# Optimization experiments

Measured on AMD Instinct MI355X. Metric: run time of the kernel, lower is better.

The kernel has to match this reference:

```python
"""One inference step of a 4-layer hybrid autoregressive decoder trunk, run for a prompt group and a
sample group that share the same weights.

Each layer: the four mixing branches run in parallel on the same input h. They are gated linear
attention (GLA), sliding-window GQA with ALiBi and attention sinks, RWKV-7 time mixing, and
cross-attention into 256 memory tokens. The branches come from one combined input projection.
Each branch is projected to D_MODEL, the branches are merged by per-channel sigmoid gates, and one
output projection follows. Then the DeepNorm post-LayerNorm residual, a SwiGLU FFN, and a second
DeepNorm post-LayerNorm.

Inputs
  x_prompt   (BATCH, SEQ, D_MODEL)          prompt tokens at positions 0..SEQ-1
  x_sample   (DEC_BATCH, DEC_SEQ, D_MODEL)  new tokens at positions PAST_LEN..PAST_LEN+DEC_SEQ-1
  mem_prompt (BATCH, MEM_TOKENS, D_MODEL)   memory tokens of the prompt requests
  cache_swa_k, cache_swa_v (DEPTH, DEC_BATCH, WINDOW, SWA_KV_HEADS, SWA_HEAD_DIM)
      the last min(WINDOW, PAST_LEN) window k/v rows
  cache_mem_k, cache_mem_v (DEPTH, DEC_BATCH, MEM_TOKENS, MEM_HEADS, MEM_HEAD_DIM)
      memory keys / values
  state_gla        (DEPTH, DEC_BATCH, GLA_HEADS, GLA_DK, GLA_DV)         GLA matrix state
  state_rwkv       (DEPTH, DEC_BATCH, RWKV_HEADS, RWKV_HEAD, RWKV_HEAD)  RWKV-7 state [value, key]
  state_rwkv_shift (DEPTH, DEC_BATCH, 1, RWKV_COLS)  previous token's RWKV projected features
  followed by the per-layer weights, stacked on a leading DEPTH axis.

Output tuple
  y_prompt (BATCH, SEQ, D_MODEL), y_sample (DEC_BATCH, DEC_SEQ, D_MODEL),
  new_swa_k_prompt, new_swa_v_prompt (DEPTH, BATCH, WINDOW, SWA_KV_HEADS, SWA_HEAD_DIM),
  new_mem_k_prompt, new_mem_v_prompt (DEPTH, BATCH, MEM_TOKENS, MEM_HEADS, MEM_HEAD_DIM),
  new_gla_prompt        (DEPTH, BATCH, GLA_HEADS, GLA_DK, GLA_DV),
  new_rwkv_prompt       (DEPTH, BATCH, RWKV_HEADS, RWKV_HEAD, RWKV_HEAD),
  new_rwkv_shift_prompt (DEPTH, BATCH, 1, RWKV_COLS),
  new_swa_k_sample, new_swa_v_sample (DEPTH, DEC_BATCH, WINDOW, SWA_KV_HEADS, SWA_HEAD_DIM),
  new_gla_sample        (DEPTH, DEC_BATCH, GLA_HEADS, GLA_DK, GLA_DV),
  new_rwkv_sample       (DEPTH, DEC_BATCH, RWKV_HEADS, RWKV_HEAD, RWKV_HEAD),
  new_rwkv_shift_sample (DEPTH, DEC_BATCH, 1, RWKV_COLS)
"""
import math
import jax
import jax.numpy as jnp
from jax import lax

D_MODEL = 2048
BATCH = 2
SEQ = 4096
DEPTH = 4
DEC_BATCH = 32
DEC_SEQ = 4
PAST_LEN = 16384

N_BRANCH = 4
BRANCH_WIDTH = D_MODEL // 2
GLA_HEADS = 4
GLA_QK = BRANCH_WIDTH // 2
GLA_V = BRANCH_WIDTH
GLA_DK = GLA_QK // GLA_HEADS
GLA_DV = GLA_V // GLA_HEADS
GLA_GATE_RANK = 16
GLA_TAU = 16.0
GLA_CHUNK = 64
SWA_HEAD_DIM = 64
SWA_Q_HEADS = BRANCH_WIDTH // SWA_HEAD_DIM
SWA_KV_HEADS = 2
WINDOW = 128
SWA_BLOCK = 128
RWKV_HEAD = 64
RWKV_HEADS = BRANCH_WIDTH // RWKV_HEAD
RWKV_DECAY_RANK = 64
RWKV_A_RANK = 64
RWKV_GATE_RANK = 128
RWKV_SIZES = (BRANCH_WIDTH, BRANCH_WIDTH, BRANCH_WIDTH, RWKV_DECAY_RANK, RWKV_A_RANK, RWKV_GATE_RANK)
RWKV_COLS = 3 * BRANCH_WIDTH + RWKV_DECAY_RANK + RWKV_A_RANK + RWKV_GATE_RANK
MEM_TOKENS = 256
MEM_HEADS = 4
MEM_HEAD_DIM = BRANCH_WIDTH // MEM_HEADS
D_FF = -(-8 * D_MODEL // (3 * 256)) * 256
DEEPNORM_ALPHA = (2 * DEPTH) ** 0.25
DEEPNORM_BETA = (8 * DEPTH) ** -0.25
NEG = -1e30
IN_SIZES = (GLA_QK, GLA_QK, GLA_V, GLA_V, GLA_GATE_RANK,
            SWA_Q_HEADS * SWA_HEAD_DIM, SWA_KV_HEADS * SWA_HEAD_DIM, SWA_KV_HEADS * SWA_HEAD_DIM,
            RWKV_COLS, MEM_HEADS * MEM_HEAD_DIM, N_BRANCH * D_MODEL)


def _split(u, sizes):
    pts, acc = [], 0
    for s in sizes[:-1]:
        acc += s
        pts.append(acc)
    return jnp.split(u, pts, axis=-1)


def _heads(t, h):
    return t.reshape(t.shape[:-1] + (h, t.shape[-1] // h))


def layer_norm(x, g, b, eps=1e-5):
    xf = x.astype(jnp.float32)
    mu = xf.mean(-1, keepdims=True)
    var = jnp.mean(jnp.square(xf - mu), -1, keepdims=True)
    return ((xf - mu) * lax.rsqrt(var + eps) * g + b).astype(x.dtype)


def head_norm(o, g, b, eps):
    of = o.astype(jnp.float32)
    mu = of.mean(-1, keepdims=True)
    var = jnp.mean(jnp.square(of - mu), -1, keepdims=True)
    n = (of - mu) * lax.rsqrt(var + eps)
    return n.reshape(o.shape[:-2] + (-1,)) * g + b


def alibi_slopes():
    return 2.0 ** (-8.0 * jnp.arange(1, SWA_Q_HEADS + 1, dtype=jnp.float32) / SWA_Q_HEADS)


def sink_softmax(s, sink):
    m = jnp.maximum(s.max(-1, keepdims=True), sink)
    p = jnp.exp(s - m)
    return p / (p.sum(-1, keepdims=True) + jnp.exp(sink - m))


def gla_chunked(q, k, v, log_a, s0):
    B, L, H, _ = q.shape
    C = math.gcd(GLA_CHUNK, L)
    n = L // C

    def to_chunks(t):
        return t.reshape(B, n, C, H, t.shape[-1]).transpose(1, 0, 3, 2, 4)

    causal = jnp.tril(jnp.ones((C, C), dtype=bool))

    def step(S, inp):
        qi, ki, vi, ai = inp
        b = jnp.cumsum(ai, axis=-2)
        q_dec = qi * jnp.exp(b)
        att = jnp.einsum('bhtk,bhsk->bhts', q_dec, ki * jnp.exp(-b))
        att = jnp.where(causal, att, 0.0)
        o = jnp.einsum('bhts,bhsv->bhtv', att, vi) + jnp.einsum('bhtk,bhkv->bhtv', q_dec, S)
        b_last = b[:, :, -1:, :]
        S = (jnp.exp(b_last[:, :, 0, :])[..., None] * S
             + jnp.einsum('bhsk,bhsv->bhkv', ki * jnp.exp(b_last - b), vi))
        return S, o

    S, o = lax.scan(step, s0, (to_chunks(q), to_chunks(k), to_chunks(v), to_chunks(log_a)))
    return o.transpose(1, 0, 3, 2, 4).reshape(B, L, H, v.shape[-1]), S


def swa_banded(q, k, v, sinks):
    B, L, HQ, D = q.shape
    KV = k.shape[2]
    G = HQ // KV
    T = SWA_BLOCK
    nb = L // T
    qb = q.reshape(B, nb, T, KV, G, D)

    def with_prev(t):
        tb = t.reshape(B, nb, T, KV, D)
        prev = jnp.concatenate([jnp.zeros_like(tb[:, :1]), tb[:, :-1]], axis=1)
        return jnp.concatenate([prev, tb], axis=2)

    k2, v2 = with_prev(k), with_prev(v)
    s = jnp.einsum('bntkgd,bnskd->bnkgts', qb, k2).astype(jnp.float32) * SWA_HEAD_DIM ** -0.5
    dist = T + jnp.arange(T)[:, None] - jnp.arange(2 * T)[None, :]
    valid = (dist >= 0) & (dist <= WINDOW)
    valid = valid[None] & ((jnp.arange(nb) > 0)[:, None, None] | (jnp.arange(2 * T) >= T)[None, None, :])
    slopes = alibi_slopes().reshape(KV, G, 1, 1)
    s = jnp.where(valid[None, :, None, None], s - slopes * dist, NEG)
    p = sink_softmax(s, sinks.astype(jnp.float32).reshape(KV, G, 1, 1))
    o = jnp.einsum('bnkgts,bnskd->bntkgd', p.astype(v.dtype), v2)
    return o.reshape(B, L, HQ, D)


def swa_with_buffer(q, k, v, kbuf, vbuf, sinks):
    B, L, HQ, D = q.shape
    KV = k.shape[2]
    G = HQ // KV
    W = kbuf.shape[1]
    kc = jnp.concatenate([kbuf.astype(k.dtype), k], axis=1)
    vc = jnp.concatenate([vbuf.astype(v.dtype), v], axis=1)
    s = jnp.einsum('btkgd,bskd->bkgts', q.reshape(B, L, KV, G, D), kc).astype(jnp.float32) * SWA_HEAD_DIM ** -0.5
    dist = W + jnp.arange(L)[:, None] - jnp.arange(W + L)[None, :]
    valid = (dist >= 0) & (dist <= WINDOW)
    slopes = alibi_slopes().reshape(KV, G, 1, 1)
    s = jnp.where(valid, s - slopes * dist, NEG)
    p = sink_softmax(s, sinks.astype(jnp.float32).reshape(KV, G, 1, 1))
    o = jnp.einsum('bkgts,bskd->btkgd', p.astype(v.dtype), vc).reshape(B, L, HQ, D)
    return o, kc[:, L:], vc[:, L:]


def rwkv7_scan(r, w, k, v, kk, a, s0):
    def step(S, inp):
        rt, wt, kt, vt, kkt, at = inp
        S = (S * wt[:, :, None, :]
             - jnp.einsum('bhvk,bhk->bhv', S, kkt)[..., None] * (kkt * at)[:, :, None, :]
             + vt[..., None] * kt[:, :, None, :])
        return S, jnp.einsum('bhvk,bhk->bhv', S, rt)

    xs = tuple(t.transpose(1, 0, 2, 3) for t in (r, w, k, v, kk, a))
    S, y = lax.scan(step, s0, xs)
    return y.transpose(1, 0, 2, 3), S


def rwkv7_branch(ru, prev, s0, p):
    B, L, _ = ru.shape
    f32 = jnp.float32
    shifted = jnp.concatenate([prev.astype(ru.dtype), ru[:, :-1]], axis=1)
    xm = (ru + (shifted - ru) * p['rwkv_mu']).astype(f32)
    r, k, v, wd, ad, gd = _split(xm, RWKV_SIZES)
    log_w = -jax.nn.softplus(-(p['rwkv_w0'] + jnp.tanh(wd) @ p['rwkv_w2'])) - 0.5
    decay = jnp.exp(-jnp.exp(log_w))
    a = jax.nn.sigmoid(p['rwkv_a0'] + ad @ p['rwkv_a2'])
    g = jax.nn.sigmoid(gd) @ p['rwkv_g2']
    kk = _heads(k * p['rwkv_k_k'], RWKV_HEADS)
    kk = kk / jnp.maximum(jnp.sqrt(jnp.sum(kk * kk, axis=-1, keepdims=True)), 1e-12)
    k = k * (1.0 + (a - 1.0) * p['rwkv_k_a'])
    rh, kh, vh, ah, wh = (_heads(t, RWKV_HEADS) for t in (r, k, v, a, decay))
    y, S = rwkv7_scan(rh, wh, kh, vh, kk, ah, s0.astype(f32))
    y = head_norm(y, p['rwkv_ln_g'], p['rwkv_ln_b'], 64e-5)
    bonus = (jnp.sum(rh * kh * p['rwkv_r_k'], axis=-1, keepdims=True) * vh).reshape(B, L, BRANCH_WIDTH)
    out = (y + bonus) * g
    return out.astype(ru.dtype), S.astype(s0.dtype), ru[:, -1:]


def mem_attend(q, mk, mv):
    s = jnp.einsum('bthd,bmhd->bhtm', q, mk.astype(q.dtype)).astype(jnp.float32) * MEM_HEAD_DIM ** -0.5
    pr = jax.nn.softmax(s, axis=-1)
    return jnp.einsum('bhtm,bmhd->bthd', pr.astype(q.dtype), mv.astype(q.dtype))


def trunk_layer(h, p, mem_k, mem_v, gla_s0, rwkv_s0, rwkv_prev, swa_kbuf, swa_vbuf):
    B, L, _ = h.shape
    f32 = jnp.float32
    u = h @ p['w_in']
    gq, gk, gv, gr, ga, sq, sk, sv, ru, mq, gpre = _split(u, IN_SIZES)

    log_a = jax.nn.log_sigmoid((ga @ p['gla_a_up'] + p['gla_a_b']).astype(f32)) / GLA_TAU
    o_a, gla_s = gla_chunked(_heads(gq, GLA_HEADS).astype(f32) * GLA_DK ** -0.5,
                             _heads(gk, GLA_HEADS).astype(f32),
                             _heads(gv, GLA_HEADS).astype(f32),
                             _heads(log_a, GLA_HEADS), gla_s0.astype(f32))
    o_a = (head_norm(o_a, p['gla_norm_g'], p['gla_norm_b'], 1e-5) * jax.nn.silu(gr.astype(f32))).astype(h.dtype)

    q_b = _heads(sq, SWA_Q_HEADS)
    k_b = _heads(sk, SWA_KV_HEADS)
    v_b = _heads(sv, SWA_KV_HEADS)
    if swa_kbuf is None:
        o_b = swa_banded(q_b, k_b, v_b, p['swa_sinks'])
        new_kbuf, new_vbuf = k_b[:, L - WINDOW:], v_b[:, L - WINDOW:]
    else:
        o_b, new_kbuf, new_vbuf = swa_with_buffer(q_b, k_b, v_b, swa_kbuf, swa_vbuf, p['swa_sinks'])
    o_b = o_b.reshape(B, L, BRANCH_WIDTH).astype(h.dtype)

    o_c, rwkv_s, rwkv_last = rwkv7_branch(ru, rwkv_prev, rwkv_s0, p)

    o_m = mem_attend(_heads(mq, MEM_HEADS), mem_k, mem_v).reshape(B, L, BRANCH_WIDTH).astype(h.dtype)

    branches = jnp.stack([o_a, o_b, o_c.astype(h.dtype), o_m], axis=2)
    gate = jax.nn.sigmoid(gpre.reshape(B, L, N_BRANCH, D_MODEL) + p['gate_b'])
    merged = jnp.einsum('btnd,btnd->btd', gate, jnp.einsum('btnw,nwd->btnd', branches, p['w_branch']))
    x = layer_norm(DEEPNORM_ALPHA * h + merged @ p['w_out'], p['ln1_g'], p['ln1_b'])

    gg, uu = jnp.split(x @ p['w_gu'], 2, axis=-1)
    x = layer_norm(DEEPNORM_ALPHA * x + (jax.nn.silu(gg) * uu) @ p['w_down'], p['ln2_g'], p['ln2_b'])
    return x, new_kbuf, new_vbuf, gla_s, rwkv_s, rwkv_last


def setup_inputs(seed: int = 0) -> dict:
    key = jax.random.key(seed)
    ks = iter(jax.random.split(key, 64))
    f32 = jnp.float32

    def nrm(shape, scale=1.0):
        return jax.random.normal(next(ks), shape, f32) * scale

    def near(shape, center, noise=0.05):
        return center + nrm(shape, noise)

    beta = DEEPNORM_BETA
    win_rows = min(WINDOW, PAST_LEN)
    n_in = sum(IN_SIZES)
    return {
        'x_prompt': nrm((BATCH, SEQ, D_MODEL)),
        'x_sample': nrm((DEC_BATCH, DEC_SEQ, D_MODEL)),
        'mem_prompt': nrm((BATCH, MEM_TOKENS, D_MODEL)),
        'cache_swa_k': nrm((DEPTH, DEC_BATCH, win_rows, SWA_KV_HEADS, SWA_HEAD_DIM)),
        'cache_swa_v': nrm((DEPTH, DEC_BATCH, win_rows, SWA_KV_HEADS, SWA_HEAD_DIM)),
        'cache_mem_k': nrm((DEPTH, DEC_BATCH, MEM_TOKENS, MEM_HEADS, MEM_HEAD_DIM)),
        'cache_mem_v': nrm((DEPTH, DEC_BATCH, MEM_TOKENS, MEM_HEADS, MEM_HEAD_DIM)),
        'state_gla': nrm((DEPTH, DEC_BATCH, GLA_HEADS, GLA_DK, GLA_DV)),
        'state_rwkv': nrm((DEPTH, DEC_BATCH, RWKV_HEADS, RWKV_HEAD, RWKV_HEAD), 0.3),
        'state_rwkv_shift': nrm((DEPTH, DEC_BATCH, 1, RWKV_COLS)),
        'w_in': nrm((DEPTH, D_MODEL, n_in), D_MODEL ** -0.5),
        'gate_b': nrm((DEPTH, N_BRANCH, D_MODEL), 0.1),
        'gla_a_up': nrm((DEPTH, GLA_GATE_RANK, GLA_QK), GLA_GATE_RANK ** -0.5),
        'gla_a_b': nrm((DEPTH, GLA_QK), 0.1),
        'gla_norm_g': near((DEPTH, GLA_V), 1.0),
        'gla_norm_b': nrm((DEPTH, GLA_V), 0.02),
        'swa_sinks': nrm((DEPTH, SWA_Q_HEADS), 0.5),
        'rwkv_mu': jax.random.uniform(next(ks), (DEPTH, RWKV_COLS), f32),
        'rwkv_w0': nrm((DEPTH, BRANCH_WIDTH), 0.5),
        'rwkv_w2': nrm((DEPTH, RWKV_DECAY_RANK, BRANCH_WIDTH), RWKV_DECAY_RANK ** -0.5),
        'rwkv_a0': nrm((DEPTH, BRANCH_WIDTH), 0.1),
        'rwkv_a2': nrm((DEPTH, RWKV_A_RANK, BRANCH_WIDTH), RWKV_A_RANK ** -0.5),
        'rwkv_g2': nrm((DEPTH, RWKV_GATE_RANK, BRANCH_WIDTH), RWKV_GATE_RANK ** -0.5),
        'rwkv_k_k': near((DEPTH, BRANCH_WIDTH), 0.85),
        'rwkv_k_a': near((DEPTH, BRANCH_WIDTH), 1.0),
        'rwkv_r_k': nrm((DEPTH, RWKV_HEADS, RWKV_HEAD), 0.1),
        'rwkv_ln_g': near((DEPTH, BRANCH_WIDTH), 1.0),
        'rwkv_ln_b': nrm((DEPTH, BRANCH_WIDTH), 0.02),
        'w_mem_kv': nrm((DEPTH, D_MODEL, 2 * MEM_HEADS * MEM_HEAD_DIM), D_MODEL ** -0.5),
        'w_branch': nrm((DEPTH, N_BRANCH, BRANCH_WIDTH, D_MODEL), BRANCH_WIDTH ** -0.5 * beta),
        'w_out': nrm((DEPTH, D_MODEL, D_MODEL), D_MODEL ** -0.5 * beta),
        'ln1_g': near((DEPTH, D_MODEL), 1.0),
        'ln1_b': nrm((DEPTH, D_MODEL), 0.02),
        'w_gu': nrm((DEPTH, D_MODEL, 2 * D_FF), D_MODEL ** -0.5),
        'w_down': nrm((DEPTH, D_FF, D_MODEL), D_FF ** -0.5 * beta),
        'ln2_g': near((DEPTH, D_MODEL), 1.0),
        'ln2_b': nrm((DEPTH, D_MODEL), 0.02),
    }


def reference(x_prompt, x_sample, mem_prompt, cache_swa_k, cache_swa_v, cache_mem_k, cache_mem_v,
              state_gla, state_rwkv, state_rwkv_shift, w_in, gate_b, gla_a_up, gla_a_b, gla_norm_g,
              gla_norm_b, swa_sinks, rwkv_mu, rwkv_w0, rwkv_w2, rwkv_a0, rwkv_a2, rwkv_g2, rwkv_k_k,
              rwkv_k_a, rwkv_r_k, rwkv_ln_g, rwkv_ln_b, w_mem_kv, w_branch, w_out, ln1_g, ln1_b,
              w_gu, w_down, ln2_g, ln2_b):
    stacked = {'w_in': w_in, 'gate_b': gate_b, 'gla_a_up': gla_a_up, 'gla_a_b': gla_a_b,
               'gla_norm_g': gla_norm_g, 'gla_norm_b': gla_norm_b, 'swa_sinks': swa_sinks,
               'rwkv_mu': rwkv_mu, 'rwkv_w0': rwkv_w0, 'rwkv_w2': rwkv_w2, 'rwkv_a0': rwkv_a0,
               'rwkv_a2': rwkv_a2, 'rwkv_g2': rwkv_g2, 'rwkv_k_k': rwkv_k_k, 'rwkv_k_a': rwkv_k_a,
               'rwkv_r_k': rwkv_r_k, 'rwkv_ln_g': rwkv_ln_g, 'rwkv_ln_b': rwkv_ln_b,
               'w_mem_kv': w_mem_kv, 'w_branch': w_branch, 'w_out': w_out, 'ln1_g': ln1_g,
               'ln1_b': ln1_b, 'w_gu': w_gu, 'w_down': w_down, 'ln2_g': ln2_g, 'ln2_b': ln2_b}
    bp = x_prompt.shape[0]
    yp, ys = x_prompt, x_sample
    p_swk, p_swv, p_mk, p_mv, p_gla, p_rw, p_rs = [], [], [], [], [], [], []
    s_swk, s_swv, s_gla, s_rw, s_rs = [], [], [], [], []
    for l in range(DEPTH):
        p = {name: arr[l] for name, arr in stacked.items()}
        mk, mv = jnp.split(mem_prompt @ p['w_mem_kv'], 2, axis=-1)
        mk, mv = _heads(mk, MEM_HEADS), _heads(mv, MEM_HEADS)
        gla0 = jnp.zeros((bp, GLA_HEADS, GLA_DK, GLA_DV), jnp.float32)
        rwkv0 = jnp.zeros((bp, RWKV_HEADS, RWKV_HEAD, RWKV_HEAD), jnp.float32)
        prev0 = jnp.zeros((bp, 1, RWKV_COLS), x_prompt.dtype)
        yp, kb, vb, gs, rs, rl = trunk_layer(yp, p, mk, mv, gla0, rwkv0, prev0, None, None)
        p_swk.append(kb); p_swv.append(vb); p_mk.append(mk); p_mv.append(mv)
        p_gla.append(gs); p_rw.append(rs); p_rs.append(rl)
        ys, kb, vb, gs, rs, rl = trunk_layer(ys, p, cache_mem_k[l], cache_mem_v[l], state_gla[l],
                                            state_rwkv[l], state_rwkv_shift[l],
                                            cache_swa_k[l], cache_swa_v[l])
        s_swk.append(kb); s_swv.append(vb); s_gla.append(gs); s_rw.append(rs); s_rs.append(rl)
    return (yp, ys,
            jnp.stack(p_swk), jnp.stack(p_swv), jnp.stack(p_mk), jnp.stack(p_mv),
            jnp.stack(p_gla), jnp.stack(p_rw), jnp.stack(p_rs),
            jnp.stack(s_swk), jnp.stack(s_swv), jnp.stack(s_gla), jnp.stack(s_rw), jnp.stack(s_rs))
```

## Files before the change

kernel.hip:

```cpp
#include <hip/hip_runtime.h>
#include <cstdio>
#include <cstdint>
#include <cstring>

#define LAS __attribute__((address_space(3)))
typedef unsigned short bf16_t;
typedef short bf16x8 __attribute__((ext_vector_type(8)));
typedef float f32x4 __attribute__((ext_vector_type(4)));
typedef float f32x2 __attribute__((ext_vector_type(2)));
typedef unsigned u32x4 __attribute__((ext_vector_type(4)));
typedef unsigned u32x2 __attribute__((ext_vector_type(2)));

constexpr int DM = 2048, NL = 4;
constexpr int PB = 2, PS = 4096, MP = PB * PS;
constexpr int SB = 32, SS = 4, MS = SB * SS;
constexpr int MT = MP + MS;
constexpr int MPAD = 8448;
constexpr int NIN = 16912, NINP = 17152;
constexpr int U_GQ = 0, U_GK = 512, U_GV = 1024, U_GR = 2048, U_GA = 3072, U_SQ = 3328, U_SK = 4352, U_SV = 4480, U_RU = 4608, U_MQ = 7936, U_GP = 8960;
constexpr int RWC = 3328, BW = 1024, DFF = 5632, MEMT = 256;
constexpr float ALPHA = 1.681792830507429f;

constexpr size_t O_YP = 0;
constexpr size_t O_YS = O_YP + (size_t)MP * DM;
// ... 135 lines not shown
                for (int n = 0; n < 2; ++n) acc[a][b][m][n] = (f32x4){0.f, 0.f, 0.f, 0.f};
    bf16x8 At[4][2], B0[2][2], B1[2][2];
    const char* cA = g.a_base(cur); const char* cB = g.b_base(cur);
    if constexpr (SP2) {
        PG8_STAGE(PG8_SB(0, 0), cB, voffB); PG8_STAGE(PG8_SB(0, 1), cB + hstepB, voffB); PG8_STAGE(PG8_SA(0, 0), cA, voffA); PG8_STAGE(PG8_SA(0, 1), cA + hstepA, voffA);
        if (wr == 1) PG8_BAR;
        PG8_WAIT_V(2); PG8_BAR;
        PG8_STAGE(PG8_SB(1, 0), cB + kstep, voffB); PG8_STAGE(PG8_SA(1, 0), cA + kstep, voffA); PG8_STAGE(PG8_SB(1, 1), cB + hstepB + kstep, voffB);
        PG8_WAIT_V(6); PG8_BAR;
    } else {
        PG8_STAGE(PG8_SB(0, 0), cB, voffB); PG8_STAGE(PG8_SA(0, 0), cA, voffA); PG8_STAGE(PG8_SB(0, 1), cB + hstepB, voffB); PG8_STAGE(PG8_SA(0, 1), cA + hstepA, voffA);
        if (wr == 1) PG8_BAR;
        PG8_WAIT_V(4); PG8_BAR;
        PG8_STAGE(PG8_SB(1, 0), cB + kstep, voffB); PG8_STAGE(PG8_SA(1, 0), cA + kstep, voffA); PG8_STAGE(PG8_SB(1, 1), cB + hstepB + kstep, voffB);
        PG8_WAIT_V(6); PG8_BAR;
    }
    for (;;) {
        const bool has_next = g.next(ui + 1, nxt);
        const char* nA = has_next ? g.a_base(nxt) : cA; const char* nB = has_next ? g.b_base(nxt) : cB;
#pragma unroll 1
        for (int t = 0; t < nt; t += 2) {
            const bool last = (t == nt - 2);
            const char* a1 = cA + (size_t)(t + 1) * kstep;
            const char* a2 = last ? nA : cA + (size_t)(t + 2) * kstep; const char* b2 = last ? nB : cB + (size_t)(t + 2) * kstep;
            const char* a3 = a2 + kstep; const char* b3 = b2 + kstep;
            if constexpr (SP2) {
            PG8_LDB(B0, 0, 0); PG8_LDB(B1, 0, 1); PG8_SCHED; PG8_LDA(At, 0, 0); PG8_STAGE(PG8_SA(1, 1), a1 + hstepA, voffA);
            PG8_WAIT_V(8); PG8_WAIT_L(0); PG8_BAR; PG8_MMA(0, 0, At, B0); PG8_MMA(0, 1, At, B1); PG8_BAR; PG8_SCHED;
            PG8_LDA(At, 0, 1); PG8_STAGE(PG8_SB(0, 0), b2, voffB); PG8_STAGE(PG8_SB(0, 1), b2 + hstepB, voffB); PG8_STAGE(PG8_SA(0, 0), a2, voffA);
            PG8_WAIT_V(8); PG8_WAIT_L(0); PG8_BAR; PG8_MMA(1, 0, At, B0); PG8_MMA(1, 1, At, B1); PG8_BAR; PG8_SCHED;
            PG8_LDB(B0, 1, 0); PG8_LDB(B1, 1, 1); PG8_SCHED; PG8_LDA(At, 1, 0); PG8_STAGE(PG8_SA(0, 1), a2 + hstepA, voffA);
            PG8_WAIT_V(8); PG8_WAIT_L(0); PG8_BAR; PG8_MMA(0, 0, At, B0); PG8_MMA(0, 1, At, B1); PG8_BAR; PG8_SCHED;
            PG8_LDA(At, 1, 1); PG8_STAGE(PG8_SB(1, 0), b3, voffB); PG8_STAGE(PG8_SB(1, 1), b3 + hstepB, voffB); PG8_STAGE(PG8_SA(1, 0), a3, voffA);
            PG8_WAIT_V(8); PG8_WAIT_L(0); PG8_BAR; PG8_MMA(1, 0, At, B0); PG8_MMA(1, 1, At, B1); PG8_BAR; PG8_SCHED;
            } else {
            PG8_LDB(B0, 0, 0); PG8_SCHED; PG8_LDA(At, 0, 0); PG8_STAGE(PG8_SA(1, 1), a1 + hstepA, voffA);
            PG8_WAIT_L(8); PG8_BAR; PG8_WAIT_L(0); PG8_MMA(0, 0, At, B0); PG8_BAR; PG8_SCHED;
            PG8_LDB(B1, 0, 1); PG8_STAGE(PG8_SB(0, 0), b2, voffB);
            PG8_BAR; PG8_WAIT_L(0); PG8_MMA(0, 1, At, B1); PG8_BAR;
            PG8_LDA(At, 0, 1); PG8_STAGE(PG8_SA(0, 0), a2, voffA);
            PG8_BAR; PG8_WAIT_L(0); PG8_MMA(1, 0, At, B0); PG8_BAR; PG8_SCHED;
            PG8_STAGE(PG8_SB(0, 1), b2 + hstepB, voffB);
            PG8_WAIT_V(6); PG8_BAR; PG8_MMA(1, 1, At, B1); PG8_BAR;
            PG8_LDB(B0, 1, 0); PG8_SCHED; PG8_LDA(At, 1, 0); PG8_STAGE(PG8_SA(0, 1), a2 + hstepA, voffA);
            PG8_WAIT_L(8); PG8_BAR; PG8_WAIT_L(0); PG8_MMA(0, 0, At, B0); PG8_BAR; PG8_SCHED;
            PG8_LDB(B1, 1, 1); PG8_STAGE(PG8_SB(1, 0), b3, voffB);
            PG8_BAR; PG8_WAIT_L(0); PG8_MMA(0, 1, At, B1); PG8_BAR;
            PG8_LDA(At, 1, 1); PG8_STAGE(PG8_SA(1, 0), a3, voffA);
            PG8_BAR; PG8_WAIT_L(0); PG8_MMA(1, 0, At, B0); PG8_BAR; PG8_SCHED;
            PG8_STAGE(PG8_SB(1, 1), b3 + hstepB, voffB);
            PG8_WAIT_V(6); PG8_BAR; PG8_MMA(1, 1, At, B1); PG8_BAR;
            }
        }
        if constexpr (ALIGN_EPI) { if (wr == 0) PG8_BAR; }
        E(acc, cur, wr, wc, fr, fq);
        if (!has_next) break;
#pragma unroll
        for (int a = 0; a < 2; ++a)
#pragma unroll
            for (int b = 0; b < 2; ++b)
#pragma unroll
                for (int m = 0; m < 4; ++m)
#pragma unroll
                    for (int n = 0; n < 2; ++n) acc[a][b][m][n] = (f32x4){0.f, 0.f, 0.f, 0.f};
        cur = nxt; cA = nA; cB = nB; ++ui;
        if constexpr (ALIGN_EPI) { if (wr == 1) PG8_BAR; }
    }
    PG8_WAIT_V(0);
    if constexpr (!ALIGN_EPI) { if (wr == 0) PG8_BAR; }
    PG8_BAR;
#undef PG8_SA
#undef PG8_SB
#undef PG8_STAGE
#undef PG8_LDA
#undef PG8_LDB
#undef PG8_MMA
#undef PG8_WAIT_V
#undef PG8_WAIT_L
#undef PG8_BAR
#undef PG8_SCHED
}

struct EpiBf16 {
    static constexpr bool PERM = true;
    bf16_t* O; long zs; int ldc, pad;
    __device__ __forceinline__ void operator()(const f32x4 (&acc)[2][2][4][2], const Unit& u, int wr, int wc, int fr, int fq) const {
        const int row0 = u.pm * BM + wr * 64 + fr, col0 = u.pn * BM + wc * 32 + 8 * fq; bf16_t* base = O + (long)u.z * zs;
#pragma unroll
        for (int ai = 0; ai < 2; ++ai)
#pragma unroll
            for (int m = 0; m < 4; ++m) { bf16_t* rowp = base + (size_t)(row0 + ai * HALF + m * 16) * ldc + col0;
#pragma unroll
                for (int bj = 0; bj < 2; ++bj) { const f32x4 v0 = acc[ai][bj][m][0], v1 = acc[ai][bj][m][1];
                    u32x4 w; w.x = pk2(v0[0], v0[1]); w.y = pk2(v0[2], v0[3]); w.z = pk2(v1[0], v1[1]); w.w = pk2(v1[2], v1[3]);
                    *(u32x4*)(rowp + bj * HALF) = w; } }
    }
};
struct EpiMem {
    static constexpr bool PERM = false;
    float* outK; float* outV; bf16_t* kb; bf16_t* vt;
    __device__ __forceinline__ void operator()(const f32x4 (&acc)[2][2][4][2], const Unit& u, int wr, int wc, int fr, int fq) const {
        const int row0 = u.pm * BM + wr * 64 + fr, col0 = u.pn * BM + wc * 32 + 4 * fq;
#pragma unroll
        for (int ai = 0; ai < 2; ++ai)
#pragma unroll
            for (int m = 0; m < 4; ++m) { const int row = row0 + ai * HALF + m * 16;
#pragma unroll
                for (int bj = 0; bj < 2; ++bj)
#pragma unroll
                    for (int n = 0; n < 2; ++n) { const int col = col0 + bj * HALF + n * 16; const f32x4 v = acc[ai][bj][m][n];
                        if (col < 1024) { *(f32x4*)(outK + ((size_t)u.z * 512 + row) * 1024 + col) = v;
                            u32x2 w; w.x = pk2(v[0], v[1]); w.y = pk2(v[2], v[3]); *(u32x2*)(kb + ((size_t)u.z * 512 + row) * 1024 + col) = w; }
                        else { const int c = col - 1024; *(f32x4*)(outV + ((size_t)u.z * 512 + row) * 1024 + c) = v;
                            const int b = row >> 8, mm = row & 255, h = c >> 8, d = c & 255; bf16_t* p = vt + ((((size_t)u.z * 2 + b) * 4 + h) * 256 + d) * 256 + mm;
                            p[0] = f2bf(v[0]); p[256] = f2bf(v[1]); p[512] = f2bf(v[2]); p[768] = f2bf(v[3]); } } }
    }
};
struct EpiMerge {
    static constexpr bool PERM = true;
    float* MG; bf16_t* MGB; const bf16_t* U; const float* gate_b;
    __device__ __forceinline__ void operator()(const f32x4 (&acc)[2][2][4][2], const Unit& u, int wr, int wc, int fr, int fq) const {
        const int row0 = u.pm * BM + wr * 64 + fr, col0 = u.pn * BM + wc * 32 + 8 * fq;
#pragma unroll
        for (int bj = 0; bj < 2; ++bj) { const int col = col0 + bj * HALF; const f32x4 gb0 = *(const f32x4*)(gate_b + u.z * DM + col), gb1 = *(const f32x4*)(gate_b + u.z * DM + col + 4);
#pragma unroll
            for (int ai = 0; ai < 2; ++ai)
#pragma unroll
                for (int m = 0; m < 4; ++m) { const int row = row0 + ai * HALF + m * 16; float gp[8], r[8];
                    unpack8(*(const u32x4*)(U + (size_t)row * NINP + U_GP + u.z * DM + col), gp);
#pragma unroll
                    for (int j = 0; j < 4; ++j) { r[j] = sigmoidf_(gp[j] + gb0[j]) * acc[ai][bj][m][0][j]; r[4 + j] = sigmoidf_(gp[4 + j] + gb1[j]) * acc[ai][bj][m][1][j]; }
                    bf16_t* mp = MGB + (size_t)row * DM + col;
                    if (u.z > 0) { float pv[8]; unpack8(*(const u32x4*)mp, pv);
#pragma unroll
                        for (int j = 0; j < 8; ++j) r[j] += pv[j]; }
                    *(u32x4*)mp = (u32x4){pk2(r[0], r[1]), pk2(r[2], r[3]), pk2(r[4], r[5]), pk2(r[6], r[7])}; } }
    }
};
struct EpiRes {
    static constexpr bool PERM = true;
    const bf16_t* R; bf16_t* Y;
    __device__ __forceinline__ void operator()(const f32x4 (&acc)[2][2][4][2], const Unit& u, int wr, int wc, int fr, int fq) const {
        const int row0 = u.pm * BM + wr * 64 + fr, col0 = u.pn * BM + wc * 32 + 8 * fq;
#pragma unroll
        for (int ai = 0; ai < 2; ++ai)
#pragma unroll
            for (int m = 0; m < 4; ++m) { const size_t ro = (size_t)(row0 + ai * HALF + m * 16) * DM + col0;
#pragma unroll
                for (int bj = 0; bj < 2; ++bj) { const size_t o = ro + bj * HALF; float rv[8]; unpack8(*(const u32x4*)(R + o), rv);
                    const f32x4 y0 = (f32x4){rv[0], rv[1], rv[2], rv[3]} * ALPHA + acc[ai][bj][m][0], y1 = (f32x4){rv[4], rv[5], rv[6], rv[7]} * ALPHA + acc[ai][bj][m][1];
                    *(u32x4*)(Y + o) = (u32x4){pk2(y0[0], y0[1]), pk2(y0[2], y0[3]), pk2(y1[0], y1[1]), pk2(y1[2], y1[3])}; } }
    }
};
struct EpiSwiGLU {
    static constexpr bool PERM = true;
    bf16_t* O;
    __device__ __forceinline__ void operator()(const f32x4 (&acc)[2][2][4][2], const Unit& u, int wr, int wc, int fr, int fq) const {
        const int row0 = u.pm * BM + wr * 64 + fr, col0 = u.pn * HALF + wc * 32 + 8 * fq;
#pragma unroll
        for (int ai = 0; ai < 2; ++ai)
#pragma unroll
            for (int m = 0; m < 4; ++m) { bf16_t* rowp = O + (size_t)(row0 + ai * HALF + m * 16) * DFF + col0;
                float r[8];
#pragma unroll
                for (int n = 0; n < 2; ++n)
#pragma unroll
                    for (int j = 0; j < 4; ++j) { const float gg = acc[ai][0][m][n][j], uu = acc[ai][1][m][n][j]; r[n * 4 + j] = gg * sigmoidf_(gg) * uu; }
                u32x4 w; w.x = pk2(r[0], r[1]); w.y = pk2(r[2], r[3]); w.z = pk2(r[4], r[5]); w.w = pk2(r[6], r[7]);
                *(u32x4*)rowp = w; }
    }
};
struct EpiScore {
    static constexpr bool PERM = false;
    float* SC;
    __device__ __forceinline__ void operator()(const f32x4 (&acc)[2][2][4][2], const Unit& u, int wr, int wc, int fr, int fq) const {
        const int row0 = u.pm * BM + wr * 64 + fr, col0 = wc * 32 + 4 * fq; float* base = SC + (size_t)u.z * 4096 * 256;
#pragma unroll
        for (int ai = 0; ai < 2; ++ai)
#pragma unroll
            for (int m = 0; m < 4; ++m) { float* rowp = base + (size_t)(row0 + ai * HALF + m * 16) * 256 + col0;
#pragma unroll
                for (int bj = 0; bj < 2; ++bj)
#pragma unroll
                    for (int n = 0; n < 2; ++n) *(f32x4*)(rowp + bj * HALF + n * 16) = acc[ai][bj][m][n] * 0.0625f; }
    }
};
struct EpiPV {
    static constexpr bool PERM = true;
    bf16_t* O;
    __device__ __forceinline__ void operator()(const f32x4 (&acc)[2][2][4][2], const Unit& u, int wr, int wc, int fr, int fq) const {
        const int b = u.z >> 2, h = u.z & 3; const int row0 = b * PS + u.pm * BM + wr * 64 + fr, col0 = h * 256 + wc * 32 + 8 * fq;
#pragma unroll
        for (int ai = 0; ai < 2; ++ai)
#pragma unroll
            for (int m = 0; m < 4; ++m) { bf16_t* rowp = O + (size_t)(row0 + ai * HALF + m * 16) * BW + col0;
#pragma unroll
                for (int bj = 0; bj < 2; ++bj) { const f32x4 v0 = acc[ai][bj][m][0], v1 = acc[ai][bj][m][1];
                    u32x4 w; w.x = pk2(v0[0], v0[1]); w.y = pk2(v0[2], v0[3]); w.z = pk2(v1[0], v1[1]); w.w = pk2(v1[2], v1[3]);
                    *(u32x4*)(rowp + bj * HALF) = w; } }
    }
};
}


#define XB_TMO      128
#define XB_XCNT(j)  (256  + 64 * (j))
#define XB_XSUB(j)  (1280 + 64 * (j))
#define XB_XGEN(j)  (2304 + 64 * (j))
#define XB_TOP      3328
#define XB_TOPGEN   3392
#define XCD_BAR_WORDS 3456
#define XB_SPIN_CAP (1u << 18)
__device__ __forceinline__ unsigned xb_ld(unsigned* p)              { return __hip_atomic_load(p, __ATOMIC_RELAXED, __HIP_MEMORY_SCOPE_AGENT); }
__device__ __forceinline__ unsigned xb_add(unsigned* p, unsigned v) { return __hip_atomic_fetch_add(p, v, __ATOMIC_RELAXED, __HIP_MEMORY_SCOPE_AGENT); }
__device__ __forceinline__ unsigned xb_xcc_id() { return (unsigned)__builtin_amdgcn_s_getreg((3 << 11) | 20) & 0xFu; }
#define XB_SPIN(cond, bar) do { unsigned _sp = 0; while (cond) { __builtin_amdgcn_s_sleep(1); \
    if ((++_sp & 255u) == 0u) { if (xb_ld(&(bar)[XB_TMO])) break; if (_sp > XB_SPIN_CAP) { atomicAdd(&(bar)[XB_TMO], 1u); break; } } } } while (0)
struct XcdBarrier { unsigned* bar; unsigned x; volatile LAS unsigned* st; };
__device__ __forceinline__ XcdBarrier xcd_barrier_post(unsigned* bar, volatile LAS unsigned* st) {
    XcdBarrier b; b.bar = bar; b.x = xb_xcc_id(); b.st = st;
    if (threadIdx.x == 0) (void)xb_add(&bar[XB_XCNT(b.x)], 1u);
    return b;
}
__device__ __forceinline__ void xcd_barrier_complete(unsigned* bar, unsigned x, unsigned& nloc, unsigned& nx) {
    const unsigned G = gridDim.x * gridDim.y * gridDim.z;
    unsigned sum, cnt, mine, sp = 0u;
    for (;;) {
        sum = 0u; cnt = 0u; mine = 0u;
#pragma unroll
        for (unsigned j = 0; j < 16; ++j) { const unsigned c = xb_ld(&bar[XB_XCNT(j)]); sum += c; cnt += (c > 0u) ? 1u : 0u; mine = (j == x) ? c : mine; }
        if (sum == G) break;
        __builtin_amdgcn_s_sleep(1);
        if ((++sp & 255u) == 0u) { if (xb_ld(&bar[XB_TMO])) break; if (sp > XB_SPIN_CAP) { atomicAdd(&bar[XB_TMO], 1u); break; } }
    }
    nloc = mine > 0u ? mine : 1u; nx = cnt > 0u ? cnt : 1u;
}
__device__ __forceinline__ void xcd_barrier(const XcdBarrier& b) {
    asm volatile("s_waitcnt vmcnt(0)" ::: "memory");
    __syncthreads();
    if (threadIdx.x == 0) {
        unsigned* bar = b.bar;
        __builtin_amdgcn_s_waitcnt(0);
        unsigned nloc = b.st[0], nx = b.st[1];
        if (nloc == 0u) { xcd_barrier_complete(bar, b.x, nloc, nx); b.st[0] = nloc; b.st[1] = nx; }
        const unsigned old = xb_add(&bar[XB_XSUB(b.x)], 1u);
        const unsigned gen = old / nloc;
        if (old + 1u == (gen + 1u) * nloc) {
            __builtin_amdgcn_fence(__ATOMIC_RELEASE, "agent");
            asm volatile("s_waitcnt vmcnt(0)" ::: "memory");
            const unsigned og = xb_add(&bar[XB_TOP], 1u);
            const unsigned tg = og / nx;
            if (og + 1u == (tg + 1u) * nx) xb_add(&bar[XB_TOPGEN], 1u);
            else XB_SPIN(xb_ld(&bar[XB_TOPGEN]) == tg, bar);
            __builtin_amdgcn_fence(__ATOMIC_ACQUIRE, "agent");
            xb_add(&bar[XB_XGEN(b.x)], 1u);
            asm volatile("s_waitcnt vmcnt(0)" ::: "memory");
        } else {
            XB_SPIN(xb_ld(&bar[XB_XGEN(b.x)]) == gen, bar);
            __builtin_amdgcn_fence(__ATOMIC_ACQUIRE, "agent");
            asm volatile("s_waitcnt vmcnt(0)" ::: "memory");
        }
    }
    __syncthreads();
}

struct Ctx { int tid, lane, wave, bid, G; LAS unsigned char* lds; };
__device__ __forceinline__ Ctx fresh(const Ctx& c0) { Ctx c; c.wave = c0.wave; c.bid = c0.bid; c.G = c0.G; c.lds = c0.lds; asm volatile("" : "+s"(c.bid), "+s"(c.G), "+s"(c.wave));
    int lane = (int)__builtin_amdgcn_mbcnt_hi(~0u, __builtin_amdgcn_mbcnt_lo(~0u, 0u)); asm volatile("" : "+v"(lane)); c.lane = lane; c.tid = c.wave * 64 + lane; return c; }

__device__ __forceinline__ int colmap(int mode, int n) {
    if (mode == 1) return n < 3088 ? n : (n < 3328 ? -1 : n - 240);
    if (mode == 2) { const int t = n >> 8, j = n & 255; return j < 128 ? t * 128 + j : DFF + t * 128 + (j - 128); }
    return n;
}
__device__ __forceinline__ void wprep_load(f32x4 (&rg)[8], const float* __restrict__ src, int K, int Nsrc, int Ndst, int mode, size_t sbs, int item, int tid) {
    const int nx = Ndst / 256, ny = K / 64; const int bx = item % nx, by = (item / nx) % ny, bz = item / (nx * ny);
    const int tx = tid & 63, ty = tid >> 6, cm = colmap(mode, bx * 256 + tx * 4); const float* s = src + (size_t)bz * sbs + (size_t)(by * 64 + ty) * Nsrc + cm;
#pragma unroll
    for (int i = 0; i < 8; ++i) rg[i] = cm >= 0 ? *(const f32x4*)(s + (size_t)(8 * i) * Nsrc) : (f32x4){0.f, 0.f, 0.f, 0.f};
}
__device__ __forceinline__ void ph_wprep(const Ctx& c, const float* __restrict__ src, bf16_t* __restrict__ dst, int K, int Nsrc, int Ndst, int mode, int nbatch, size_t sbs, size_t dbs) {
    LAS float* tile = (LAS float*)c.lds;
    const int nx = Ndst / 256, ny = K / 64, total = nx * ny * nbatch;
    const int tid = c.tid, tx = tid & 63, ty = tid >> 6, n = tid >> 1, kh = tid & 1;
    f32x4 rg[8];
    int item = c.bid;
    if (item < total) wprep_load(rg, src, K, Nsrc, Ndst, mode, sbs, item, tid);
    for (; item < total; item += c.G) {
        __syncthreads();
#pragma unroll
        for (int i = 0; i < 8; ++i) *(LAS f32x4*)(tile + (ty + 8 * i) * 260 + tx * 4) = rg[i];
        __syncthreads();
        const int bx = item % nx, by = (item / nx) % ny, bz = item / (nx * ny);
        if (item + c.G < total) wprep_load(rg, src, K, Nsrc, Ndst, mode, sbs, item + c.G, tid);
        bf16_t* d = dst + (size_t)bz * dbs + (size_t)(bx * 256 + n) * K + by * 64 + kh * 32;
#pragma unroll
        for (int g = 0; g < 4; ++g) { unsigned p[4];
#pragma unroll
            for (int e = 0; e < 4; ++e) p[e] = pk2(tile[(kh * 32 + g * 8 + 2 * e) * 260 + n], tile[(kh * 32 + g * 8 + 2 * e + 1) * 260 + n]);
            *(u32x4*)(d + g * 8) = (u32x4){p[0], p[1], p[2], p[3]}; }
    }
    __syncthreads();
}
__device__ __forceinline__ void ph_xprep(const Ctx& c, const float* __restrict__ xp, const float* __restrict__ xs, const float* __restrict__ mem, float* __restrict__ HF, bf16_t* __restrict__ HB, bf16_t* __restrict__ MEMB) {
    const size_t nH = (size_t)MPAD * DM / 4, nM = (size_t)512 * DM / 4;
    for (size_t i4 = (size_t)c.bid * 512 + c.tid; i4 < nH + nM; i4 += (size_t)c.G * 512) {
        if (i4 < nH) {
            const size_t e = i4 * 4; f32x4 v = (f32x4){0.f, 0.f, 0.f, 0.f};
            if (e < (size_t)MP * DM) v = *(const f32x4*)(xp + e); else if (e < (size_t)MT * DM) v = *(const f32x4*)(xs + (e - (size_t)MP * DM));
            if (HF != nullptr) *(f32x4*)(HF + e) = v;
            u32x2 w; w.x = pk2(v[0], v[1]); w.y = pk2(v[2], v[3]); *(u32x2*)(HB + e) = w;
        } else {
            const size_t e = (i4 - nH) * 4; const f32x4 v = *(const f32x4*)(mem + e); u32x2 w; w.x = pk2(v[0], v[1]); w.y = pk2(v[2], v[3]); *(u32x2*)(MEMB + e) = w;
        }
    }
}
__device__ __forceinline__ void ph_ln(const Ctx& c, const bf16_t* __restrict__ Y, const float* __restrict__ g, const float* __restrict__ b, float* __restrict__ XF, bf16_t* __restrict__ XB, float* __restrict__ OUT, int nrows, int nout) {
    const int lane = c.lane;
    for (int row = c.bid * 8 + c.wave; row < nrows; row += c.G * 8) {
        const bf16_t* y = Y + (size_t)row * DM; float v[4][8]; float s = 0.f;
#pragma unroll
        for (int j = 0; j < 4; ++j) { unpack8(*(const u32x4*)(y + j * 512 + lane * 8), v[j]);
#pragma unroll
            for (int e2 = 0; e2 < 8; ++e2) s += v[j][e2]; }
        const float mean = wave_sum(s) * (1.0f / DM); float q = 0.f;
#pragma unroll
        for (int j = 0; j < 4; ++j)
#pragma unroll
            for (int e2 = 0; e2 < 8; ++e2) { const float d = v[j][e2] - mean; q += d * d; }
        const float rstd = rsqrtf(wave_sum(q) * (1.0f / DM) + 1e-5f);
#pragma unroll
        for (int j = 0; j < 4; ++j) { const int cc = j * 512 + lane * 8; const f32x4 g0 = *(const f32x4*)(g + cc), g1 = *(const f32x4*)(g + cc + 4), b0 = *(const f32x4*)(b + cc), b1 = *(const f32x4*)(b + cc + 4);
            const f32x4 o0 = ((f32x4){v[j][0], v[j][1], v[j][2], v[j][3]} - mean) * rstd * g0 + b0, o1 = ((f32x4){v[j][4], v[j][5], v[j][6], v[j][7]} - mean) * rstd * g1 + b1;
            const size_t off = (size_t)row * DM + cc;
            if (XF != nullptr) { *(f32x4*)(XF + off) = o0; *(f32x4*)(XF + off + 4) = o1; }
            *(u32x4*)(XB + off) = (u32x4){pk2(o0[0], o0[1]), pk2(o0[2], o0[3]), pk2(o1[0], o1[1]), pk2(o1[2], o1[3])};
            if (OUT != nullptr && row < nout) { *(f32x4*)(OUT + off) = o0; *(f32x4*)(OUT + off + 4) = o1; } }
    }
}
__device__ __forceinline__ void ph_softmax256(const Ctx& c, const float* __restrict__ SC, bf16_t* __restrict__ P, int nrows) {
    const int lane = c.lane;
    for (int row = c.bid * 8 + c.wave; row < nrows; row += c.G * 8) {
        const f32x4 v = *(const f32x4*)(SC + (size_t)row * 256 + lane * 4);
        const float mx = wave_max(fmaxf(fmaxf(v[0], v[1]), fmaxf(v[2], v[3])));
        f32x4 e; e[0] = __expf(v[0] - mx); e[1] = __expf(v[1] - mx); e[2] = __expf(v[2] - mx); e[3] = __expf(v[3] - mx);
        const float inv = 1.0f / wave_sum((e[0] + e[1]) + (e[2] + e[3]));
        u32x2 w; w.x = pk2(e[0] * inv, e[1] * inv); w.y = pk2(e[2] * inv, e[3] * inv); *(u32x2*)(P + (size_t)row * 256 + lane * 4) = w;
    }
}
__device__ __forceinline__ void ph_copy_outs(const Ctx& c, const bf16_t* __restrict__ U, const float* __restrict__ ck, const float* __restrict__ cv, float* __restrict__ out, int layer) {
    constexpr int nA = PB * 128 * 128, nB = SB * 128 * 128, nC = PB * RWC, nD = SB * RWC;
    for (int i = c.bid * 512 + c.tid; i < nA + nB + nC + nD; i += c.G * 512) {
        if (i < nA) { const int b = i / 16384, j = (i >> 7) & 127, cc = i & 127; const size_t ur = (size_t)(b * PS + PS - 128 + j) * NINP;
            out[O_SWKP + (size_t)layer * nA + i] = bf2f(U[ur + U_SK + cc]); out[O_SWVP + (size_t)layer * nA + i] = bf2f(U[ur + U_SV + cc]); continue; }
        int k = i - nA;
        if (k < nB) { const int sq = k / 16384, j = (k >> 7) & 127, cc = k & 127; float kv, vv;
            if (j < 124) { const size_t o = ((size_t)sq * 128 + j + 4) * 128 + cc; kv = ck[o]; vv = cv[o]; }
            else { const size_t ur = (size_t)(MP + sq * SS + j - 124) * NINP; kv = bf2f(U[ur + U_SK + cc]); vv = bf2f(U[ur + U_SV + cc]); }
            out[O_SWKS + (size_t)layer * nB + k] = kv; out[O_SWVS + (size_t)layer * nB + k] = vv; continue; }
        k -= nB;
        if (k < nC) { const int b = k / RWC, cc = k - b * RWC; out[O_RSP + (size_t)layer * nC + k] = bf2f(U[(size_t)(b * PS + PS - 1) * NINP + U_RU + cc]); continue; }
        k -= nC;
        { const int sq = k / RWC, cc = k - sq * RWC; out[O_RSS + (size_t)layer * nD + k] = bf2f(U[(size_t)(MP + sq * SS + SS - 1) * NINP + U_RU + cc]); }
    }
}

__device__ __forceinline__ void seq_info(int sq, int& row0, int& L) { if (sq < PB) { row0 = sq * PS; L = PS; } else { row0 = MP + (sq - PB) * SS; L = SS; } }

__device__ __forceinline__ void ph_gla_naive(const Ctx& c, const bf16_t* __restrict__ U, const float* __restrict__ s0, const float* __restrict__ a_up, const float* __restrict__ a_b,
                                             const float* __restrict__ ng, const float* __restrict__ nb, bf16_t* __restrict__ OB, float* __restrict__ outP, float* __restrict__ outS) {
    LAS float* qs = (LAS float*)c.lds;
    LAS float* ks = qs + 16 * 128; LAS float* as = ks + 16 * 128; LAS float* os = as + 16 * 128;
    const int kh = c.tid >> 8, vt = c.tid & 255, lane = c.lane;
    for (int u = c.bid; u < (PB + SB) * 4; u += c.G) {
        const int sq = u >> 2, h = u & 3;
        int row0, L; seq_info(sq, row0, L);
        float S[64];
        if (sq >= PB) { const float* p = s0 + (((size_t)(sq - PB) * 4 + h) * 128 + kh * 64) * 256 + vt;
#pragma unroll
            for (int kk = 0; kk < 64; ++kk) S[kk] = p[(size_t)kk * 256]; }
        else {
#pragma unroll
            for (int kk = 0; kk < 64; ++kk) S[kk] = 0.f; }
        for (int t0 = 0; t0 < L; t0 += 16) {
            const int nT = (L - t0) < 16 ? (L - t0) : 16;
            for (int idx = c.tid; idx < nT * 128; idx += 512) {
                const int tt = idx >> 7, kk = idx & 127; const bf16_t* ur = U + (size_t)(row0 + t0 + tt) * NINP;
                qs[idx] = bf2f(ur[U_GQ + h * 128 + kk]) * 0.08838834764831845f; ks[idx] = bf2f(ur[U_GK + h * 128 + kk]);
                float x = a_b[h * 128 + kk];
#pragma unroll
                for (int r = 0; r < 16; ++r) x += bf2f(ur[U_GA + r]) * a_up[r * 512 + h * 128 + kk];
                const float ls = (fminf(x, 0.f) - log1pf(__expf(-fabsf(x)))) * (1.0f / 16.0f);
                as[idx] = __expf(ls);
            }
            __syncthreads();
            for (int tt = 0; tt < nT; ++tt) {
                const float v = bf2f(U[(size_t)(row0 + t0 + tt) * NINP + U_GV + h * 256 + vt]); float o = 0.f; const int lb = tt * 128 + kh * 64;
#pragma unroll
                for (int kk = 0; kk < 64; ++kk) { S[kk] = as[lb + kk] * S[kk] + ks[lb + kk] * v; o += qs[lb + kk] * S[kk]; }
                os[(kh * 16 + tt) * 256 + vt] = o;
            }
            __syncthreads();
            for (int tt = c.wave; tt < nT; tt += 8) {
                float x[4]; float s = 0.f;
#pragma unroll
                for (int j = 0; j < 4; ++j) { x[j] = os[tt * 256 + lane + 64 * j] + os[(16 + tt) * 256 + lane + 64 * j]; s += x[j]; }
                const float mean = wave_sum(s) * (1.0f / 256.0f); float q = 0.f;
#pragma unroll
                for (int j = 0; j < 4; ++j) { const float d = x[j] - mean; q += d * d; }
                const float rstd = rsqrtf(wave_sum(q) * (1.0f / 256.0f) + 1e-5f);
                const size_t row = (size_t)(row0 + t0 + tt);
#pragma unroll
                for (int j = 0; j < 4; ++j) { const int cc = h * 256 + lane + 64 * j; const float n = (x[j] - mean) * rstd * ng[cc] + nb[cc];
                    const float gr = bf2f(U[row * NINP + U_GR + cc]); OB[row * BW + cc] = f2bf(n * gr * sigmoidf_(gr)); }
            }
            __syncthreads();
        }
        float* op = (sq < PB ? outP + (((size_t)sq * 4 + h) * 128 + kh * 64) * 256 : outS + (((size_t)(sq - PB) * 4 + h) * 128 + kh * 64) * 256) + vt;
#pragma unroll
        for (int kk = 0; kk < 64; ++kk) op[(size_t)kk * 256] = S[kk];
    }
}

__device__ __forceinline__ f32x4 mma16(bf16x8 x, bf16x8 y, f32x4 c) { return __builtin_amdgcn_mfma_f32_16x16x32_bf16(x, y, c, 0, 0, 0); }
__device__ __forceinline__ bf16x8 pack_acc(const f32x4& a, const f32x4& b) {
    u32x4 p; p.x = pk2(a[0], a[1]); p.y = pk2(a[2], a[3]); p.z = pk2(b[0], b[1]); p.w = pk2(b[2], b[3]); return __builtin_bit_cast(bf16x8, p);
}
__device__ __forceinline__ void gla_chunk_info(int u, int& row0, int& ntok, int& h) {
    if (u < 512) { const int b = u >> 8; h = (u >> 6) & 3; row0 = b * PS + (u & 63) * 64; ntok = 64; }
    else { const int s = u - 512; h = s & 3; row0 = MP + (s >> 2) * SS; ntok = SS; }
}
__device__ __forceinline__ void ph_gla_pre(const Ctx& c, const bf16_t* __restrict__ U, const float* __restrict__ a_up, const float* __restrict__ a_b,
                                           bf16_t* __restrict__ QD, bf16_t* __restrict__ KHT, bf16_t* __restrict__ EE, bf16_t* __restrict__ VT, float* __restrict__ GC) {
    LAS float* ga_l = (LAS float*)c.lds;
    LAS float* tot = ga_l + 64 * 16;
    LAS bf16_t* Qd_l = (LAS bf16_t*)(tot + 4 * 128);
    LAS bf16_t* Kn_l = Qd_l + 64 * 136;
    LAS bf16_t* v_l = Kn_l + 64 * 136;
    LAS bf16_t* qr_l = v_l + 64 * 264;
    LAS bf16_t* kr_l = qr_l + 64 * 136;
    const int tid = c.tid, lane = c.lane, r = lane & 15, q = lane >> 4, w = c.wave;
    for (int u = (c.bid + c.G / 2) % c.G; u < GL_NCH; u += c.G) {
        int row0, ntok, h; gla_chunk_info(u, row0, ntok, h);
        for (int i = tid; i < 64 * 16; i += 512) { const int t = i >> 4, rr = i & 15; ga_l[i] = t < ntok ? bf2f(U[(size_t)(row0 + t) * NINP + U_GA + rr]) : 0.f; }
        for (int i = tid; i < 64 * 32; i += 512) { const int t = i >> 5, c8 = i & 31; u32x4 vv = (u32x4){0u, 0u, 0u, 0u};
            if (t < ntok) vv = *(const u32x4*)(U + (size_t)(row0 + t) * NINP + U_GV + h * 256 + c8 * 8);
            *(LAS u32x4*)(v_l + t * 264 + c8 * 8) = vv; }
        for (int i = tid; i < 64 * 16; i += 512) { const int t = i >> 4, c8 = i & 15; u32x4 qv = (u32x4){0u, 0u, 0u, 0u}, kv = qv;
            if (t < ntok) { const bf16_t* ur = U + (size_t)(row0 + t) * NINP + h * 128 + c8 * 8; qv = *(const u32x4*)(ur + U_GQ); kv = *(const u32x4*)(ur + U_GK); }
            *(LAS u32x4*)(qr_l + t * 136 + c8 * 8) = qv; *(LAS u32x4*)(kr_l + t * 136 + c8 * 8) = kv; }
        __syncthreads();
        const int kk = tid & 127, tq = tid >> 7;
        float cum[16];
        { float aup[16];
#pragma unroll
          for (int rr = 0; rr < 16; ++rr) aup[rr] = a_up[rr * 512 + h * 128 + kk];
          const float ab = a_b[h * 128 + kk]; float run = 0.f;
#pragma unroll
          for (int j = 0; j < 16; ++j) { const int t = tq * 16 + j; float x = ab;
#pragma unroll
              for (int rr = 0; rr < 16; ++rr) x += ga_l[t * 16 + rr] * aup[rr];
              const float la = t < ntok ? (fminf(x, 0.f) - __logf(1.0f + __expf(-fabsf(x)))) * (1.0f / 16.0f) : 0.f;
              run += la; cum[j] = run; }
          tot[tq * 128 + kk] = run; }
        __syncthreads();
        { float prefix = 0.f, bC = 0.f;
#pragma unroll
          for (int g = 0; g < 4; ++g) { const float tv = tot[g * 128 + kk]; bC += tv; if (g < tq) prefix += tv; }
          unsigned khp[8];
#pragma unroll
          for (int j = 0; j < 16; j += 2) { float kh2[2];
#pragma unroll
              for (int e = 0; e < 2; ++e) { const int t = tq * 16 + j + e; const float b = prefix + cum[j + e]; const float qv = bf2f(qr_l[t * 136 + kk]), kv = bf2f(kr_l[t * 136 + kk]);
                  Qd_l[t * 136 + kk] = f2bf(qv * __expf(b) * 0.08838834764831845f); Kn_l[t * 136 + kk] = f2bf(kv * __expf(-b)); kh2[e] = kv * __expf(bC - b); }
              khp[j >> 1] = pk2(kh2[0], kh2[1]); }
          bf16_t* kp = KHT + (size_t)u * 8192 + kk * 64 + tq * 16;
          *(u32x4*)kp = (u32x4){khp[0], khp[1], khp[2], khp[3]}; *(u32x4*)(kp + 8) = (u32x4){khp[4], khp[5], khp[6], khp[7]};
          if (tq == 0) GC[(size_t)u * 128 + kk] = __expf(bC); }
        __syncthreads();
        { const int tb = w >> 1;
#pragma unroll
          for (int e = 0; e < 2; ++e) { const int ib = (w & 1) * 2 + e; f32x4 d = (f32x4){0.f, 0.f, 0.f, 0.f};
              if (ib <= tb) {
                  bf16x8 kf4[4], qf4[4];
#pragma unroll
                  for (int ks = 0; ks < 4; ++ks) { kf4[ks] = *(const LAS bf16x8*)(Kn_l + (ib * 16 + r) * 136 + ks * 32 + q * 8); qf4[ks] = *(const LAS bf16x8*)(Qd_l + (tb * 16 + r) * 136 + ks * 32 + q * 8); }
                  __builtin_amdgcn_sched_barrier(0);
#pragma unroll
                  for (int ks = 0; ks < 4; ++ks) d = mma16(kf4[ks], qf4[ks], d); }
              const int t = tb * 16 + r, i0 = ib * 16 + q * 4;
#pragma unroll
              for (int jj = 0; jj < 4; ++jj) if (i0 + jj > t) d[jj] = 0.f;
              u32x2 o; o.x = pk2(d[0], d[1]); o.y = pk2(d[2], d[3]); *(u32x2*)(EE + (size_t)u * 4096 + t * 64 + i0) = o; } }
        for (int i = tid; i < 64 * 16; i += 512) { const int t = i >> 4, c8 = i & 15; *(u32x4*)(QD + (size_t)u * 8192 + t * 128 + c8 * 8) = *(const LAS u32x4*)(Qd_l + t * 136 + c8 * 8); }
        { const int val = tid & 255, th = tid >> 8;
#pragma unroll
          for (int tg = 0; tg < 4; ++tg) { const int t0 = th * 32 + tg * 8; unsigned p4[4];
#pragma unroll
              for (int e = 0; e < 4; ++e) p4[e] = (unsigned)v_l[(t0 + 2 * e) * 264 + val] | ((unsigned)v_l[(t0 + 2 * e + 1) * 264 + val] << 16);
              *(u32x4*)(VT + (size_t)u * 16384 + val * 64 + t0) = (u32x4){p4[0], p4[1], p4[2], p4[3]}; } }
        __syncthreads();
    }
}
struct GlaStage { u32x4 qd[2], kh[2], e, vt, gc; };
__device__ __forceinline__ void gla_stage_load(GlaStage& s, const bf16_t* __restrict__ QD, const bf16_t* __restrict__ KHT, const bf16_t* __restrict__ EE, const bf16_t* __restrict__ VT, const float* __restrict__ GC,
                                               int ch, int sl, int tid) {
    const bf16_t* qp = QD + (size_t)ch * 8192 + tid * 8; s.qd[0] = *(const u32x4*)qp; s.qd[1] = *(const u32x4*)(qp + 4096);
    const bf16_t* kp = KHT + (size_t)ch * 8192 + tid * 8; s.kh[0] = *(const u32x4*)kp; s.kh[1] = *(const u32x4*)(kp + 4096);
    s.e = *(const u32x4*)(EE + (size_t)ch * 4096 + tid * 8);
    s.vt = *(const u32x4*)(VT + (size_t)ch * 16384 + sl * 4096 + tid * 8);
    if (tid < 32) s.gc = *(const u32x4*)(GC + (size_t)ch * 128 + tid * 4);
}
constexpr int GS_KH = 8704, GS_E = 17920, GS_VT = 22528, GS_GC = 27136, GS_EL = 27392;
__device__ __forceinline__ void gla_stage_store(const GlaStage& s, LAS bf16_t* b, int tid) {
    *(LAS u32x4*)(b + (tid >> 4) * 136 + (tid & 15) * 8) = s.qd[0]; *(LAS u32x4*)(b + (32 + (tid >> 4)) * 136 + (tid & 15) * 8) = s.qd[1];
    *(LAS u32x4*)(b + GS_KH + (tid >> 3) * 72 + (tid & 7) * 8) = s.kh[0]; *(LAS u32x4*)(b + GS_KH + (64 + (tid >> 3)) * 72 + (tid & 7) * 8) = s.kh[1];
    *(LAS u32x4*)(b + GS_E + (tid >> 3) * 72 + (tid & 7) * 8) = s.e; *(LAS u32x4*)(b + GS_VT + (tid >> 3) * 72 + (tid & 7) * 8) = s.vt;
    if (tid < 32) *(LAS u32x4*)(b + GS_GC + tid * 8) = s.gc;
}
__device__ __forceinline__ void ph_gla_seq(const Ctx& c, int boff, const bf16_t* __restrict__ QD, const bf16_t* __restrict__ KHT, const bf16_t* __restrict__ EE, const bf16_t* __restrict__ VT, const float* __restrict__ GC,
                                           const float* __restrict__ s0, float* __restrict__ outP, float* __restrict__ outS, bf16_t* __restrict__ OB) {
    LAS bf16_t* stg = (LAS bf16_t*)c.lds;
    LAS bf16_t* T_l = stg + 2 * GS_EL;
    const int tid = c.tid, lane = c.lane, r = lane & 15, q = lane >> 4, w = c.wave;
    const int side = c.bid < 32 ? c.bid : c.bid - 64, nside = c.G - 64;
    for (int u = (c.bid >= boff && c.bid < boff + 32) ? c.bid - boff : ((c.bid < 32 || c.bid >= 96) ? 32 + side : 32 + 512); u < 32 + 512; u = u < 32 ? 32 + 512 : u + nside) {
        int h, sl, nch, ch0, row0, ntok; const float* sp = nullptr; float* op;
        if (u < 32) { const int b = u >> 4; h = (u >> 2) & 3; sl = u & 3; nch = 64; ch0 = (b * 4 + h) * 64; row0 = b * PS; ntok = 64; op = outP + (size_t)(b * 4 + h) * 32768; }
        else { const int s = u - 32, sq = s >> 4; h = (s >> 2) & 3; sl = s & 3; nch = 1; ch0 = 512 + sq * 4 + h; row0 = MP + sq * SS; ntok = SS; sp = s0 + (size_t)(sq * 4 + h) * 32768; op = outS + (size_t)(sq * 4 + h) * 32768; }
        f32x4 acc[4];
#pragma unroll
        for (int vb = 0; vb < 4; ++vb)
#pragma unroll
            for (int jj = 0; jj < 4; ++jj) acc[vb][jj] = sp ? sp[(size_t)(w * 16 + q * 4 + jj) * 256 + sl * 64 + vb * 16 + r] : 0.f;
        GlaStage R0, R1, R2;
        gla_stage_load(R0, QD, KHT, EE, VT, GC, ch0, sl, tid);
        if (1 < nch) gla_stage_load(R1, QD, KHT, EE, VT, GC, ch0 + 1, sl, tid);
        if (2 < nch) gla_stage_load(R2, QD, KHT, EE, VT, GC, ch0 + 2, sl, tid);
        __syncthreads();
        gla_stage_store(R0, stg, tid);
        if (3 < nch) gla_stage_load(R0, QD, KHT, EE, VT, GC, ch0 + 3, sl, tid);
#define GLA_STEP(ci, RN) do { \
            LAS bf16_t* Tb = T_l + ((ci) & 1) * 64 * 136; const LAS bf16_t* sb = stg + ((ci) & 1) * GS_EL; \
            _Pragma("unroll") for (int vb = 0; vb < 4; ++vb) { u32x2 o; o.x = pk2(acc[vb][0], acc[vb][1]); o.y = pk2(acc[vb][2], acc[vb][3]); *(LAS u32x2*)(Tb + (vb * 16 + r) * 136 + w * 16 + q * 4) = o; } \
            __syncthreads(); \
            if ((ci) + 1 < nch) { gla_stage_store(RN, stg + (((ci) + 1) & 1) * GS_EL, tid); if ((ci) + 4 < nch) gla_stage_load(RN, QD, KHT, EE, VT, GC, ch0 + (ci) + 4, sl, tid); } \
            { const int rb = w >> 1, t = rb * 16 + r; bf16x8 qf[4], ef[2]; \
              _Pragma("unroll") for (int ks = 0; ks < 4; ++ks) qf[ks] = *(const LAS bf16x8*)(sb + (rb * 16 + r) * 136 + ks * 32 + q * 8); \
              _Pragma("unroll") for (int ks = 0; ks < 2; ++ks) ef[ks] = *(const LAS bf16x8*)(sb + GS_E + (rb * 16 + r) * 72 + ks * 32 + q * 8); \
              bf16x8 tf[2][4], vf[2][2]; \
              _Pragma("unroll") for (int e2 = 0; e2 < 2; ++e2) { const int cb = (w & 1) * 2 + e2; \
                  _Pragma("unroll") for (int ks = 0; ks < 4; ++ks) tf[e2][ks] = *(const LAS bf16x8*)(Tb + (cb * 16 + r) * 136 + ks * 32 + q * 8); \
                  _Pragma("unroll") for (int ks = 0; ks < 2; ++ks) vf[e2][ks] = *(const LAS bf16x8*)(sb + GS_VT + (cb * 16 + r) * 72 + ks * 32 + q * 8); } \
              __builtin_amdgcn_sched_barrier(0); \
              _Pragma("unroll") for (int e2 = 0; e2 < 2; ++e2) { const int cb = (w & 1) * 2 + e2; f32x4 y = (f32x4){0.f, 0.f, 0.f, 0.f}; \
                  _Pragma("unroll") for (int ks = 0; ks < 4; ++ks) y = mma16(tf[e2][ks], qf[ks], y); \
                  _Pragma("unroll") for (int ks = 0; ks < 2; ++ks) y = mma16(vf[e2][ks], ef[ks], y); \
                  if (t < ntok) { u32x2 o; o.x = pk2(y[0], y[1]); o.y = pk2(y[2], y[3]); *(u32x2*)(OB + (size_t)(row0 + (ci) * 64 + t) * BW + h * 256 + sl * 64 + cb * 16 + q * 4) = o; } } } \
            { const f32x4 gcv = *(const LAS f32x4*)((const LAS float*)(sb + GS_GC) + w * 16 + q * 4); bf16x8 kf[2]; \
              _Pragma("unroll") for (int ks = 0; ks < 2; ++ks) kf[ks] = *(const LAS bf16x8*)(sb + GS_KH + (w * 16 + r) * 72 + ks * 32 + q * 8); \
              bf16x8 vs[4][2]; \
              _Pragma("unroll") for (int vb = 0; vb < 4; ++vb) _Pragma("unroll") for (int ks = 0; ks < 2; ++ks) vs[vb][ks] = *(const LAS bf16x8*)(sb + GS_VT + (vb * 16 + r) * 72 + ks * 32 + q * 8); \
              __builtin_amdgcn_sched_barrier(0); \
              _Pragma("unroll") for (int vb = 0; vb < 4; ++vb) { acc[vb] = acc[vb] * gcv; \
                  _Pragma("unroll") for (int ks = 0; ks < 2; ++ks) acc[vb] = mma16(kf[ks], vs[vb][ks], acc[vb]); } } \
        } while (0)
#pragma unroll 1
        for (int ci = 0; ci < nch; ci += 3) {
            GLA_STEP(ci, R1);
            if (ci + 1 < nch) GLA_STEP(ci + 1, R2);
            if (ci + 2 < nch) GLA_STEP(ci + 2, R0);
        }
#undef GLA_STEP
#pragma unroll
        for (int vb = 0; vb < 4; ++vb)
#pragma unroll
            for (int jj = 0; jj < 4; ++jj) op[(size_t)(w * 16 + q * 4 + jj) * 256 + sl * 64 + vb * 16 + r] = acc[vb][jj];
        __syncthreads();
    }
}
__device__ __forceinline__ void ph_gla_fin(const Ctx& c, const bf16_t* __restrict__ U, const float* __restrict__ ng, const float* __restrict__ nb, const bf16_t* __restrict__ RAW, bf16_t* __restrict__ OB) {
    const int lane = c.lane, hs = lane >> 5, l32 = lane & 31;
    for (int i = c.bid * 8 + c.wave; i < MT * 2; i += c.G * 8) {
        const int row = i >> 1, h = (i & 1) * 2 + hs, cc = h * 256 + l32 * 8; bf16_t* p = OB + (size_t)row * BW + cc;
        float x[8], gr[8]; unpack8(*(const u32x4*)(RAW + (size_t)row * BW + cc), x); unpack8(*(const u32x4*)(U + (size_t)row * NINP + U_GR + cc), gr);
        float s = 0.f;
#pragma unroll
        for (int j = 0; j < 8; ++j) s += x[j];
#pragma unroll
        for (int o = 16; o > 0; o >>= 1) s += __shfl_xor(s, o, 64);
        const float mean = s * (1.0f / 256.0f); float qq = 0.f;
#pragma unroll
        for (int j = 0; j < 8; ++j) { const float d = x[j] - mean; qq += d * d; }
#pragma unroll
        for (int o = 16; o > 0; o >>= 1) qq += __shfl_xor(qq, o, 64);
        const float rstd = rsqrtf(qq * (1.0f / 256.0f) + 1e-5f);
        const f32x4 g0 = *(const f32x4*)(ng + cc), g1 = *(const f32x4*)(ng + cc + 4), b0 = *(const f32x4*)(nb + cc), b1 = *(const f32x4*)(nb + cc + 4); float o8[8];
#pragma unroll
        for (int j = 0; j < 8; ++j) o8[j] = ((x[j] - mean) * rstd * (j < 4 ? g0[j] : g1[j - 4]) + (j < 4 ? b0[j] : b1[j - 4])) * gr[j] * sigmoidf_(gr[j]);
        *(u32x4*)p = (u32x4){pk2(o8[0], o8[1]), pk2(o8[2], o8[3]), pk2(o8[4], o8[5]), pk2(o8[6], o8[7])};
    }
}

template <bool ISBF> __device__ __forceinline__ void swa_step(const float (&q)[32], float (&acc)[32], float& m, float& l, const void* kp, const void* vp, float slope, float dist) {
    float s = 0.f;
#pragma unroll
    for (int j = 0; j < 4; ++j) { float x[8];
        if (ISBF) unpack8(*(const u32x4*)((const bf16_t*)kp + j * 8), x);
        else { const f32x4 a = *(const f32x4*)((const float*)kp + j * 8), b = *(const f32x4*)((const float*)kp + j * 8 + 4); x[0] = a[0]; x[1] = a[1]; x[2] = a[2]; x[3] = a[3]; x[4] = b[0]; x[5] = b[1]; x[6] = b[2]; x[7] = b[3]; }
#pragma unroll
        for (int d = 0; d < 8; ++d) s += q[j * 8 + d] * x[d]; }
    s += __shfl_xor(s, 1, 64);
    s = s * 0.125f - slope * dist;
    const float mn = fmaxf(m, s), cc = __expf(m - mn), p = __expf(s - mn);
    l = l * cc + p;
#pragma unroll
    for (int j = 0; j < 4; ++j) { float x[8];
        if (ISBF) unpack8(*(const u32x4*)((const bf16_t*)vp + j * 8), x);
        else { const f32x4 a = *(const f32x4*)((const float*)vp + j * 8), b = *(const f32x4*)((const float*)vp + j * 8 + 4); x[0] = a[0]; x[1] = a[1]; x[2] = a[2]; x[3] = a[3]; x[4] = b[0]; x[5] = b[1]; x[6] = b[2]; x[7] = b[3]; }
#pragma unroll
        for (int d = 0; d < 8; ++d) acc[j * 8 + d] = acc[j * 8 + d] * cc + p * x[d]; }
    m = mn;
}
__device__ __forceinline__ void ph_swa_naive(const Ctx& c, const bf16_t* __restrict__ U, const float* __restrict__ ck, const float* __restrict__ cv, const float* __restrict__ sinks, bf16_t* __restrict__ OB) {
    for (int gid = c.bid * 512 + c.tid; gid < MS * 32; gid += c.G * 512) {
        const int dh = gid & 1, h = (gid >> 1) & 15, row = MP + (gid >> 5), kvh = h >> 3, co = kvh * 64 + dh * 32;
        float q[32], acc[32];
#pragma unroll
        for (int j = 0; j < 4; ++j) { float x[8]; unpack8(*(const u32x4*)(U + (size_t)row * NINP + U_SQ + h * 64 + dh * 32 + j * 8), x);
#pragma unroll
            for (int d = 0; d < 8; ++d) { q[j * 8 + d] = x[d]; acc[j * 8 + d] = 0.f; } }
        const float slope = exp2f(-0.5f * (float)(h + 1)); float m = sinks[h], l = 1.0f;
        if (row < MP) {
            const int t = row % PS, base = row - t, lo = t - 128 < 0 ? 0 : t - 128;
            for (int s = lo; s <= t; ++s) { const bf16_t* ur = U + (size_t)(base + s) * NINP;
                swa_step<true>(q, acc, m, l, ur + U_SK + co, ur + U_SV + co, slope, (float)(t - s)); }
        } else {
            const int sq = (row - MP) / SS, i = (row - MP) % SS;
            for (int idx = i; idx <= 128 + i; ++idx) {
                if (idx < 128) { const size_t o = ((size_t)sq * 128 + idx) * 128 + co; swa_step<false>(q, acc, m, l, ck + o, cv + o, slope, (float)(128 + i - idx)); }
                else { const bf16_t* ur = U + (size_t)(MP + sq * SS + idx - 128) * NINP; swa_step<true>(q, acc, m, l, ur + U_SK + co, ur + U_SV + co, slope, (float)(128 + i - idx)); }
            }
        }
        const float inv = 1.0f / l; bf16_t* op = OB + (size_t)row * BW + h * 64 + dh * 32;
#pragma unroll
        for (int j = 0; j < 4; ++j) { u32x4 w; w.x = pk2(acc[j * 8] * inv, acc[j * 8 + 1] * inv); w.y = pk2(acc[j * 8 + 2] * inv, acc[j * 8 + 3] * inv);
            w.z = pk2(acc[j * 8 + 4] * inv, acc[j * 8 + 5] * inv); w.w = pk2(acc[j * 8 + 6] * inv, acc[j * 8 + 7] * inv); *(u32x4*)(op + j * 8) = w; }
    }
}

__device__ __forceinline__ void ph_rwkv_prep(const Ctx& c, const bf16_t* __restrict__ U, const float* __restrict__ shift, const float* __restrict__ mu, const float* __restrict__ w0, const float* __restrict__ w2,
                                             const float* __restrict__ a0, const float* __restrict__ a2, const float* __restrict__ g2, const float* __restrict__ k_k, const float* __restrict__ k_a,
                                             const float* __restrict__ r_k, float* __restrict__ RW) {
    LAS float* xm = (LAS float*)c.lds; LAS float* tw = xm + RWC; LAS float* ad = tw + 64; LAS float* sg = ad + 64;
    const int tid = c.tid;
    float* R = RW; float* WD = RW + (size_t)MPAD * BW; float* K2 = WD + (size_t)MPAD * BW; float* V = K2 + (size_t)MPAD * BW; float* KK = V + (size_t)MPAD * BW;
    float* BV = KK + (size_t)MPAD * BW; float* G = BV + (size_t)MPAD * BW; float* BON = G + (size_t)MPAD * BW;
    for (int row = c.bid; row < MT; row += c.G) {
        const bf16_t* ur = U + (size_t)row * NINP + U_RU; const bf16_t* pr = ur - NINP; const float* ps = nullptr; bool first;
        if (row < MP) first = (row % PS) == 0; else { first = ((row - MP) % SS) == 0; ps = shift + (size_t)((row - MP) / SS) * RWC; }
        for (int cc = tid; cc < RWC; cc += 512) { const float x = bf2f(ur[cc]); const float s = first ? (ps ? ps[cc] : 0.f) : bf2f(pr[cc]); xm[cc] = x + (s - x) * mu[cc]; }
        __syncthreads();
        if (tid < 64) { tw[tid] = tanhf(xm[3072 + tid]); ad[tid] = xm[3136 + tid]; }
        if (tid >= 128 && tid < 256) sg[tid - 128] = sigmoidf_(xm[3200 + tid - 128]);
        __syncthreads();
        for (int qd = 0; qd < 2; ++qd) {
            const int cc = qd * 512 + tid; float accw = w0[cc], acca = a0[cc], accg = 0.f;
#pragma unroll 4
            for (int j = 0; j < 64; ++j) { accw += tw[j] * w2[j * BW + cc]; acca += ad[j] * a2[j * BW + cc]; }
#pragma unroll 4
            for (int j = 0; j < 128; ++j) accg += sg[j] * g2[j * BW + cc];
            const float lw = -softplusf_(-accw) - 0.5f, decay = __expf(-__expf(lw)), a = sigmoidf_(acca);
            const float r = xm[cc], k = xm[1024 + cc], v = xm[2048 + cc];
            const float kkr = k * k_k[cc]; const float ss = wave_sum(kkr * kkr); const float kk = kkr / fmaxf(sqrtf(ss), 1e-12f);
            const float k2 = k * (1.0f + (a - 1.0f) * k_a[cc]); const float rk = wave_sum(r * k2 * r_k[cc]);
            const size_t o = (size_t)row * BW + cc;
            R[o] = r; WD[o] = decay; K2[o] = k2; V[o] = v; KK[o] = kk; BV[o] = kk * a; G[o] = accg; BON[o] = rk * v;
        }
        __syncthreads();
    }
}
__device__ __forceinline__ int kperm_pos(int k) { return (k & ~31) + 8 * ((k >> 2) & 3) + 4 * ((k >> 4) & 1) + (k & 3); }
__device__ __forceinline__ void ph_swa_prompt(const Ctx& c, const bf16_t* __restrict__ U, const float* __restrict__ sinks, bf16_t* __restrict__ OB) {
    LAS bf16_t* K_l = (LAS bf16_t*)c.lds;
    LAS bf16_t* VT_l = K_l + 192 * 72;
    const int tid = c.tid, lane = c.lane, r = lane & 15, q = lane >> 4, w = c.wave;
    for (int u = c.bid; u < PB * 64 * 2; u += c.G) {
        const int b = u >> 7, qb = (u >> 1) & 63, kvh = u & 1, h = kvh * 8 + w;
        const int tok0 = qb * 64 - 128;
        const size_t seq0 = (size_t)b * PS;
        for (int idx = tid; idx < 192 * 8; idx += 512) { const int kl = idx >> 3, c8 = idx & 7, tk = tok0 + kl; u32x4 kv = (u32x4){0u, 0u, 0u, 0u}, vv = kv;
            if (tk >= 0) { const bf16_t* ur = U + (seq0 + tk) * NINP; kv = *(const u32x4*)(ur + U_SK + kvh * 64 + c8 * 8); vv = *(const u32x4*)(ur + U_SV + kvh * 64 + c8 * 8); }
            *(LAS u32x4*)(K_l + kl * 72 + c8 * 8) = kv;
            const int kp = kperm_pos(kl); LAS bf16_t* vp = VT_l + (c8 * 8) * 200 + kp;
            vp[0] = (bf16_t)(vv.x & 0xffffu); vp[200] = (bf16_t)(vv.x >> 16); vp[400] = (bf16_t)(vv.y & 0xffffu); vp[600] = (bf16_t)(vv.y >> 16);
            vp[800] = (bf16_t)(vv.z & 0xffffu); vp[1000] = (bf16_t)(vv.z >> 16); vp[1200] = (bf16_t)(vv.w & 0xffffu); vp[1400] = (bf16_t)(vv.w >> 16); }
        __syncthreads();
        const float slope = exp2f(-0.5f * (float)(h + 1)), sink = sinks[h];
#pragma unroll 1
        for (int i = 0; i < 4; ++i) {
            const size_t qrow = seq0 + qb * 64 + i * 16 + r;
            const bf16x8 qf0 = *(const bf16x8*)(U + qrow * NINP + U_SQ + h * 64 + q * 8), qf1 = *(const bf16x8*)(U + qrow * NINP + U_SQ + h * 64 + 32 + q * 8);
            const int kt0 = i & ~1;
            f32x4 s[10]; float mx = sink; bf16x8 kfr[5][2];
#pragma unroll
            for (int kt = 0; kt < 10; ++kt) { f32x4 d;
                if (kt % 5 == 0) {
#pragma unroll
                    for (int k5 = 0; k5 < 5; ++k5) { const LAS bf16_t* kp = K_l + ((kt0 + kt + k5) * 16 + r) * 72 + q * 8; kfr[k5][0] = *(const LAS bf16x8*)kp; kfr[k5][1] = *(const LAS bf16x8*)(kp + 32); }
                    __builtin_amdgcn_sched_barrier(0); }
                d = mma16(kfr[kt % 5][0], qf0, (f32x4){0.f, 0.f, 0.f, 0.f}); d = mma16(kfr[kt % 5][1], qf1, d);
#pragma unroll
                for (int jj = 0; jj < 4; ++jj) { const int kl = (kt0 + kt) * 16 + q * 4 + jj, dist = i * 16 + r + 128 - kl;
                    const float v = (dist >= 0 && dist <= 128 && tok0 + kl >= 0) ? d[jj] * 0.125f - slope * (float)dist : -1e30f; d[jj] = v; mx = fmaxf(mx, v); }
                s[kt] = d; }
            mx = fmaxf(mx, __shfl_xor(mx, 16, 64)); mx = fmaxf(mx, __shfl_xor(mx, 32, 64));
            float sum = 0.f; bf16x8 pf[5];
#pragma unroll
            for (int kp = 0; kp < 5; ++kp) { f32x4 a = s[2 * kp], bq = s[2 * kp + 1];
#pragma unroll
                for (int jj = 0; jj < 4; ++jj) { a[jj] = __expf(a[jj] - mx); bq[jj] = __expf(bq[jj] - mx); sum += a[jj] + bq[jj]; }
                pf[kp] = pack_acc(a, bq); }
            sum += __shfl_xor(sum, 16, 64); sum += __shfl_xor(sum, 32, 64);
            const float inv = 1.0f / (sum + __expf(sink - mx));
            bf16_t* op = OB + qrow * BW + h * 64 + q * 4;
#pragma unroll
            for (int dt = 0; dt < 4; ++dt) { f32x4 o = (f32x4){0.f, 0.f, 0.f, 0.f}; bf16x8 vfr[5];
#pragma unroll
                for (int kp = 0; kp < 5; ++kp) vfr[kp] = *(const LAS bf16x8*)(VT_l + (dt * 16 + r) * 200 + (kt0 + 2 * kp) * 16 + q * 8);
                __builtin_amdgcn_sched_barrier(0);
#pragma unroll
                for (int kp = 0; kp < 5; ++kp) o = mma16(vfr[kp], pf[kp], o);
                u32x2 ov; ov.x = pk2(o[0] * inv, o[1] * inv); ov.y = pk2(o[2] * inv, o[3] * inv); *(u32x2*)(op + dt * 16) = ov; }
        }
        __syncthreads();
    }
}

__device__ __forceinline__ void ph_swa_sample(const Ctx& c, const bf16_t* __restrict__ U, const float* __restrict__ ck, const float* __restrict__ cv, const float* __restrict__ sinks, bf16_t* __restrict__ OB) {
    LAS bf16_t* K_l = (LAS bf16_t*)c.lds;
    LAS bf16_t* VT_l = K_l + 160 * 72;
    const int tid = c.tid, lane = c.lane, r = lane & 15, q = lane >> 4, w = c.wave;
    for (int u = c.bid; u < SB * 2; u += c.G) {
        const int sq = u >> 1, kvh = u & 1;
        for (int idx = tid; idx < 160 * 8; idx += 512) { const int kl = idx >> 3, c8 = idx & 7; float kx[8], vx[8];
#pragma unroll
            for (int e = 0; e < 8; ++e) { kx[e] = 0.f; vx[e] = 0.f; }
            if (kl < 128) { const size_t o = ((size_t)sq * 128 + kl) * 128 + kvh * 64 + c8 * 8; const f32x4 a = *(const f32x4*)(ck + o), b2 = *(const f32x4*)(ck + o + 4), c2 = *(const f32x4*)(cv + o), d2 = *(const f32x4*)(cv + o + 4);
                kx[0] = a[0]; kx[1] = a[1]; kx[2] = a[2]; kx[3] = a[3]; kx[4] = b2[0]; kx[5] = b2[1]; kx[6] = b2[2]; kx[7] = b2[3];
                vx[0] = c2[0]; vx[1] = c2[1]; vx[2] = c2[2]; vx[3] = c2[3]; vx[4] = d2[0]; vx[5] = d2[1]; vx[6] = d2[2]; vx[7] = d2[3]; }
            else if (kl < 132) { const bf16_t* ur = U + (size_t)(MP + sq * SS + kl - 128) * NINP; unpack8(*(const u32x4*)(ur + U_SK + kvh * 64 + c8 * 8), kx); unpack8(*(const u32x4*)(ur + U_SV + kvh * 64 + c8 * 8), vx); }
            *(LAS u32x4*)(K_l + kl * 72 + c8 * 8) = (u32x4){pk2(kx[0], kx[1]), pk2(kx[2], kx[3]), pk2(kx[4], kx[5]), pk2(kx[6], kx[7])};
            LAS bf16_t* vp = VT_l + (c8 * 8) * 168 + kperm_pos(kl);
#pragma unroll
            for (int e = 0; e < 8; ++e) vp[e * 168] = f2bf(vx[e]); }
        __syncthreads();
        if (w < 2) {
            const int h = kvh * 8 + w * 4 + (r >> 2), tk = r & 3; const size_t qrow = (size_t)(MP + sq * SS + tk);
            const float slope = exp2f(-0.5f * (float)(h + 1)), sink = sinks[h];
            const bf16x8 qf0 = *(const bf16x8*)(U + qrow * NINP + U_SQ + h * 64 + q * 8), qf1 = *(const bf16x8*)(U + qrow * NINP + U_SQ + h * 64 + 32 + q * 8);
            f32x4 s[10]; float mx = sink;
#pragma unroll
            for (int kt = 0; kt < 10; ++kt) { const LAS bf16_t* kp = K_l + (kt * 16 + r) * 72 + q * 8;
                f32x4 d = mma16(*(const LAS bf16x8*)kp, qf0, (f32x4){0.f, 0.f, 0.f, 0.f}); d = mma16(*(const LAS bf16x8*)(kp + 32), qf1, d);
#pragma unroll
                for (int jj = 0; jj < 4; ++jj) { const int kl = kt * 16 + q * 4 + jj, dist = 128 + tk - kl;
                    const float v = (dist >= 0 && dist <= 128) ? d[jj] * 0.125f - slope * (float)dist : -1e30f; d[jj] = v; mx = fmaxf(mx, v); }
                s[kt] = d; }
            mx = fmaxf(mx, __shfl_xor(mx, 16, 64)); mx = fmaxf(mx, __shfl_xor(mx, 32, 64));
            float sum = 0.f; bf16x8 pf[5];
#pragma unroll
            for (int kp = 0; kp < 5; ++kp) { f32x4 a = s[2 * kp], bq = s[2 * kp + 1];
#pragma unroll
                for (int jj = 0; jj < 4; ++jj) { a[jj] = __expf(a[jj] - mx); bq[jj] = __expf(bq[jj] - mx); sum += a[jj] + bq[jj]; }
                pf[kp] = pack_acc(a, bq); }
            sum += __shfl_xor(sum, 16, 64); sum += __shfl_xor(sum, 32, 64);
            const float inv = 1.0f / (sum + __expf(sink - mx));
            bf16_t* op = OB + qrow * BW + h * 64 + q * 4;
#pragma unroll
            for (int dt = 0; dt < 4; ++dt) { f32x4 o = (f32x4){0.f, 0.f, 0.f, 0.f};
#pragma unroll
                for (int kp = 0; kp < 5; ++kp) o = mma16(*(const LAS bf16x8*)(VT_l + (dt * 16 + r) * 168 + kp * 32 + q * 8), pf[kp], o);
                u32x2 ov; ov.x = pk2(o[0] * inv, o[1] * inv); ov.y = pk2(o[2] * inv, o[3] * inv); *(u32x2*)(op + dt * 16) = ov; }
        }
        __syncthreads();
    }
}

__device__ __forceinline__ void ph_memattn_prompt(const Ctx& c, const bf16_t* __restrict__ U, const bf16_t* __restrict__ MKB, const bf16_t* __restrict__ MVT, bf16_t* __restrict__ OB) {
    LAS bf16_t* buf = (LAS bf16_t*)c.lds;
    const int tid = c.tid, lane = c.lane, r = lane & 15, q = lane >> 4, w = c.wave;
    for (int u = c.bid; u < PB * 4 * 32; u += c.G) {
        const int b = u >> 7, h = (u >> 5) & 3, qb = u & 31;
        const size_t qrow = (size_t)b * PS + qb * 128 + w * 16 + r;
        const bf16_t* kg = MKB + (size_t)(b * 256) * 1024 + h * 256;
        const bf16_t* vg = MVT + (size_t)(b * 4 + h) * 65536;
        const bf16_t* qg = U + qrow * NINP + U_MQ + h * 256 + q * 8;
        bf16x8 qn0 = *(const bf16x8*)qg, qn1 = *(const bf16x8*)(qg + 32);
        u32x4 st[4];
#pragma unroll
        for (int i = 0; i < 4; ++i) { const int p = tid + 512 * i; st[i] = *(const u32x4*)(kg + (size_t)(p >> 3) * 1024 + (p & 7) * 8); }
        f32x4 s[16];
#pragma unroll
        for (int mt = 0; mt < 16; ++mt) s[mt] = (f32x4){0.f, 0.f, 0.f, 0.f};
        __syncthreads();
#pragma unroll 1
        for (int ck = 0; ck < 4; ++ck) {
            LAS bf16_t* kb = buf + (ck & 1) * 18432;
#pragma unroll
            for (int i = 0; i < 4; ++i) { const int p = tid + 512 * i; *(LAS u32x4*)(kb + (p >> 3) * 72 + (p & 7) * 8) = st[i]; }
            __syncthreads();
            const bf16x8 qc0 = qn0, qc1 = qn1;
            if (ck < 3) { qn0 = *(const bf16x8*)(qg + (ck + 1) * 64); qn1 = *(const bf16x8*)(qg + (ck + 1) * 64 + 32);
#pragma unroll
                for (int i = 0; i < 4; ++i) { const int p = tid + 512 * i; st[i] = *(const u32x4*)(kg + (size_t)(p >> 3) * 1024 + (ck + 1) * 64 + (p & 7) * 8); } }
#pragma unroll
            for (int m2 = 0; m2 < 16; m2 += 2) { bf16x8 kf[2][2];
#pragma unroll
                for (int j = 0; j < 2; ++j) { kf[j][0] = *(const LAS bf16x8*)(kb + ((m2 + j) * 16 + r) * 72 + q * 8); kf[j][1] = *(const LAS bf16x8*)(kb + ((m2 + j) * 16 + r) * 72 + 32 + q * 8); }
                __builtin_amdgcn_sched_barrier(0);
#pragma unroll
                for (int j = 0; j < 2; ++j) { s[m2 + j] = mma16(kf[j][0], qc0, s[m2 + j]); s[m2 + j] = mma16(kf[j][1], qc1, s[m2 + j]); } }
        }
#pragma unroll
        for (int i = 0; i < 4; ++i) { const int p = tid + 512 * i; st[i] = *(const u32x4*)(vg + (size_t)(p >> 5) * 256 + (p & 31) * 8); }
        float mx = -3.0e38f;
#pragma unroll
        for (int mt = 0; mt < 16; ++mt)
#pragma unroll
            for (int jj = 0; jj < 4; ++jj) { s[mt][jj] *= 0.0625f; mx = fmaxf(mx, s[mt][jj]); }
        mx = fmaxf(mx, __shfl_xor(mx, 16, 64)); mx = fmaxf(mx, __shfl_xor(mx, 32, 64));
        float sum = 0.f; bf16x8 pf[8];
#pragma unroll
        for (int kp = 0; kp < 8; ++kp) { f32x4 a = s[2 * kp], b2 = s[2 * kp + 1];
#pragma unroll
            for (int jj = 0; jj < 4; ++jj) { a[jj] = __expf(a[jj] - mx); b2[jj] = __expf(b2[jj] - mx); sum += a[jj] + b2[jj]; }
            pf[kp] = pack_acc(a, b2); }
        sum += __shfl_xor(sum, 16, 64); sum += __shfl_xor(sum, 32, 64);
        const float inv = 1.0f / sum;
        bf16_t* op = OB + qrow * BW + h * 256 + q * 4;
#pragma unroll 1
        for (int cv = 0; cv < 4; ++cv) {
            LAS bf16_t* vb = buf + (cv & 1) * 18432;
#pragma unroll
            for (int i = 0; i < 4; ++i) { const int p = tid + 512 * i, m0 = (p & 31) * 8; LAS bf16_t* d0 = vb + (p >> 5) * 264;
                *(LAS u32x2*)(d0 + kperm_pos(m0)) = (u32x2){st[i].x, st[i].y}; *(LAS u32x2*)(d0 + kperm_pos(m0 + 4)) = (u32x2){st[i].z, st[i].w}; }
            __syncthreads();
            if (cv < 3) {
#pragma unroll
                for (int i = 0; i < 4; ++i) { const int p = tid + 512 * i; st[i] = *(const u32x4*)(vg + (size_t)((cv + 1) * 64 + (p >> 5)) * 256 + (p & 31) * 8); } }
#pragma unroll
            for (int dt = 0; dt < 4; ++dt) { bf16x8 vf[8];
#pragma unroll
                for (int kp = 0; kp < 8; ++kp) vf[kp] = *(const LAS bf16x8*)(vb + (dt * 16 + r) * 264 + kp * 32 + q * 8);
                __builtin_amdgcn_sched_barrier(0);
                f32x4 o = (f32x4){0.f, 0.f, 0.f, 0.f};
#pragma unroll
                for (int kp = 0; kp < 8; ++kp) o = mma16(vf[kp], pf[kp], o);
                u32x2 ov; ov.x = pk2(o[0] * inv, o[1] * inv); ov.y = pk2(o[2] * inv, o[3] * inv); *(u32x2*)(op + (cv * 4 + dt) * 16) = ov; }
        }
        __syncthreads();
    }
}

__device__ __forceinline__ void ph_lrw(const Ctx& c, const float* __restrict__ w2, const float* __restrict__ a2, const float* __restrict__ g2, bf16_t* __restrict__ LRW) {
    for (int idx = c.bid * 512 + c.tid; idx < NL * 256 * 1024; idx += c.G * 512) {
        const int ch = idx & 1023, j = (idx >> 10) & 255, l = idx >> 18;
        const float v = j < 64 ? w2[((size_t)l * 64 + j) * BW + ch] : (j < 128 ? a2[((size_t)l * 64 + j - 64) * BW + ch] : g2[((size_t)l * 128 + j - 128) * BW + ch]);
        LRW[((size_t)l * 1024 + ch) * 256 + j] = f2bf(v);
    }
}
constexpr int RWP_UNITS = (MP / 64) * 4 + SB * 4;
__device__ __forceinline__ void rwp_unit_info(int u, int& row0, int& ntok, int& hg, int& sq, bool& seq_first) {
    if (u < (MP / 64) * 4) { const int blk = u >> 2; hg = u & 3; row0 = blk * 64; ntok = 64; sq = -1; seq_first = (row0 % PS) == 0; }
    else { const int s = u - (MP / 64) * 4; sq = s >> 2; hg = s & 3; row0 = MP + sq * SS; ntok = SS; seq_first = true; }
}
__device__ __forceinline__ void ph_rwkv_pre(const Ctx& c, const bf16_t* __restrict__ U, const float* __restrict__ shift, const float* __restrict__ mu, const float* __restrict__ w0, const float* __restrict__ w2,
                                            const float* __restrict__ a0, const float* __restrict__ a2, const float* __restrict__ g2, const float* __restrict__ k_k, const float* __restrict__ k_a,
                                            const float* __restrict__ r_k, float* __restrict__ RW, bf16_t* __restrict__ RB, const bf16_t* __restrict__ LRW) {
    LAS bf16_t* P_l = (LAS bf16_t*)c.lds; LAS bf16_t* Kn_l = P_l + 4608; LAS bf16_t* Bn_l = Kn_l + 4608; LAS bf16_t* Q_l = Bn_l + 4608;
    LAS bf16_t* PT_l = Q_l + 4608; LAS bf16_t* BhT_l = PT_l + 4608; LAS bf16_t* KhT_l = BhT_l + 4608; LAS bf16_t* VT_l = KhT_l + 4608;
    LAS float* A_l = (LAS float*)(c.lds + 73728);
    LAS bf16_t* BmT_l = (LAS bf16_t*)(c.lds + 78848); LAS bf16_t* F_l = (LAS bf16_t*)(c.lds + 81920); LAS bf16_t* Tinv_l = (LAS bf16_t*)(c.lds + 84992);
    LAS bf16_t* PpT_l = (LAS bf16_t*)(c.lds + 88064);
    LAS bf16_t* BmpT_l = (LAS bf16_t*)(c.lds + 97280);
    LAS float* GC_l = (LAS float*)(c.lds + 100352);
    LAS float* lg_l = (LAS float*)(c.lds + 125952);
    LAS bf16_t* act_l = (LAS bf16_t*)c.lds;
    LAS bf16_t* wT_l = act_l + 64 * 264;
    LAS bf16_t* aT_l = wT_l + 64 * 72;
    LAS bf16_t* gT_l = aT_l + 64 * 72;
    LAS float* pre_l = (LAS float*)(c.lds + 73728);
    const int tid = c.tid, lane = c.lane, r = lane & 15, q = lane >> 4, w = c.wave;
    bf16_t* Gg = (bf16_t*)(RW + 6 * (size_t)MPAD * BW); bf16_t* BON = (bf16_t*)(RW + 7 * (size_t)MPAD * BW);
    for (int u = c.bid; u < RWP_UNITS; u += c.G) {
        int row0, ntok, hg, sq; bool seq_first; rwp_unit_info(u, row0, ntok, hg, sq, seq_first);
        const float* sh = sq >= 0 ? shift + (size_t)sq * RWC : nullptr;
        const int nstage = ntok == 64 ? 64 : 16;
        for (int idx = tid; idx < nstage * 32; idx += 512) {
            const int t = idx >> 5, c8 = idx & 31, cc = 3072 + c8 * 8; float val[8];
#pragma unroll
            for (int e2 = 0; e2 < 8; ++e2) val[e2] = 0.f;
            if (t < ntok) { const bf16_t* ur = U + (size_t)(row0 + t) * NINP + U_RU; float x[8], p[8];
                unpack8(*(const u32x4*)(ur + cc), x);
                if (!(t == 0 && seq_first)) unpack8(*(const u32x4*)(ur + cc - NINP), p);
                else if (sh) { const f32x4 s0v = *(const f32x4*)(sh + cc), s1v = *(const f32x4*)(sh + cc + 4); p[0] = s0v[0]; p[1] = s0v[1]; p[2] = s0v[2]; p[3] = s0v[3]; p[4] = s1v[0]; p[5] = s1v[1]; p[6] = s1v[2]; p[7] = s1v[3]; }
                else {
#pragma unroll
                    for (int e2 = 0; e2 < 8; ++e2) p[e2] = 0.f; }
                const f32x4 m0 = *(const f32x4*)(mu + cc), m1 = *(const f32x4*)(mu + cc + 4);
#pragma unroll
                for (int e2 = 0; e2 < 8; ++e2) { const float xm = x[e2] + (p[e2] - x[e2]) * (e2 < 4 ? m0[e2] : m1[e2 - 4]); val[e2] = c8 < 8 ? tanh_fast(xm) : (c8 < 16 ? xm : sigmoidf_(xm)); } }
            *(LAS u32x4*)(act_l + t * 264 + c8 * 8) = (u32x4){pk2(val[0], val[1]), pk2(val[2], val[3]), pk2(val[4], val[5]), pk2(val[6], val[7])};
        }
        __syncthreads();
        bf16x8 af[8];
        { const int tb = w & 3;
#pragma unroll
          for (int ks = 0; ks < 8; ++ks) af[ks] = *(const LAS bf16x8*)(act_l + (tb * 16 + r) * 264 + ks * 32 + q * 8); }
        __syncthreads();
#pragma unroll 1
        for (int hh = 0; hh < 4; ++hh) { const int h = hg * 4 + hh;
        { const int tb = w & 3, chf = w >> 2;
          if (tb * 16 < nstage) {
#pragma unroll
            for (int e2 = 0; e2 < 2; ++e2) { const int cb = chf * 2 + e2; f32x4 dw = (f32x4){0.f, 0.f, 0.f, 0.f}, da = dw, dg = dw;
                const bf16_t* wr = LRW + ((size_t)h * 64 + cb * 16 + r) * 256 + q * 8; bf16x8 wf[8];
#pragma unroll
                for (int ks = 0; ks < 8; ++ks) wf[ks] = *(const bf16x8*)(wr + ks * 32);
                __builtin_amdgcn_sched_barrier(0);
#pragma unroll
                for (int ks = 0; ks < 2; ++ks) { dw = mma16(wf[ks], af[ks], dw); da = mma16(wf[2 + ks], af[2 + ks], da); }
#pragma unroll
                for (int ks = 0; ks < 4; ++ks) dg = mma16(wf[4 + ks], af[4 + ks], dg);
                const int o = (tb * 16 + r) * 68 + cb * 16 + q * 4;
                *(LAS f32x4*)(pre_l + o) = dw; *(LAS f32x4*)(pre_l + 64 * 68 + o) = da; *(LAS f32x4*)(pre_l + 2 * 64 * 68 + o) = dg; } } }
        __syncthreads();
        const int t = tid >> 3, cg = tid & 7, c0 = h * 64 + cg * 8, sc = t >> 4;
        float rr[8], k2[8], kap[8], bet[8], nlw[8];
        { float vx[8], gg[8], kkr[8]; float ss = 0.f, rk = 0.f;
          if (t < ntok) {
            const size_t row = (size_t)(row0 + t); const bf16_t* ur = U + row * NINP + U_RU; const bool fst = (t == 0 && seq_first);
            float kx[8];
#pragma unroll
            for (int part = 0; part < 3; ++part) { const int cc = part * 1024 + c0; float x[8], p[8];
                unpack8(*(const u32x4*)(ur + cc), x);
                if (!fst) unpack8(*(const u32x4*)(ur + cc - NINP), p);
                else {
#pragma unroll
                    for (int j = 0; j < 8; ++j) p[j] = sh ? sh[cc + j] : 0.f; }
                const f32x4 mA = *(const f32x4*)(mu + cc), mB = *(const f32x4*)(mu + cc + 4);
#pragma unroll
                for (int j = 0; j < 8; ++j) { const float xm = x[j] + (p[j] - x[j]) * (j < 4 ? mA[j] : mB[j - 4]); if (part == 0) rr[j] = xm; else if (part == 1) kx[j] = xm; else vx[j] = xm; } }
            float pw[8], pa[8], pkk[8], pka[8], prk[8];
#pragma unroll
            for (int hf = 0; hf < 2; ++hf) { const f32x4 v0 = *(const f32x4*)(w0 + c0 + hf * 4), v1 = *(const f32x4*)(a0 + c0 + hf * 4), v2 = *(const f32x4*)(k_k + c0 + hf * 4), v3 = *(const f32x4*)(k_a + c0 + hf * 4), v4 = *(const f32x4*)(r_k + c0 + hf * 4);
#pragma unroll
                for (int j = 0; j < 4; ++j) { pw[hf * 4 + j] = v0[j]; pa[hf * 4 + j] = v1[j]; pkk[hf * 4 + j] = v2[j]; pka[hf * 4 + j] = v3[j]; prk[hf * 4 + j] = v4[j]; } }
            float lwp[8], app[8];
#pragma unroll
            for (int hf = 0; hf < 2; ++hf) { const f32x4 v0 = *(const LAS f32x4*)(pre_l + t * 68 + cg * 8 + hf * 4), v1 = *(const LAS f32x4*)(pre_l + 64 * 68 + t * 68 + cg * 8 + hf * 4), v2 = *(const LAS f32x4*)(pre_l + 2 * 64 * 68 + t * 68 + cg * 8 + hf * 4);
#pragma unroll
                for (int j = 0; j < 4; ++j) { lwp[hf * 4 + j] = v0[j]; app[hf * 4 + j] = v1[j]; gg[hf * 4 + j] = v2[j]; } }
#pragma unroll
            for (int j = 0; j < 8; ++j) {
                const float lw = -softplus_fast(-(pw[j] + lwp[j])) - 0.5f; nlw[j] = -__expf(lw); const float av = sigmoidf_(pa[j] + app[j]);
                kkr[j] = kx[j] * pkk[j]; ss += kkr[j] * kkr[j]; k2[j] = kx[j] * (1.0f + (av - 1.0f) * pka[j]); rk += rr[j] * k2[j] * prk[j]; bet[j] = av; }
          } else {
#pragma unroll
            for (int j = 0; j < 8; ++j) { rr[j] = 0.f; k2[j] = 0.f; kkr[j] = 0.f; bet[j] = 0.f; nlw[j] = 0.f; vx[j] = 0.f; gg[j] = 0.f; }
          }
          ss += __shfl_xor(ss, 1, 64); ss += __shfl_xor(ss, 2, 64); ss += __shfl_xor(ss, 4, 64);
          rk += __shfl_xor(rk, 1, 64); rk += __shfl_xor(rk, 2, 64); rk += __shfl_xor(rk, 4, 64);
          const float inv = 1.0f / fmaxf(sqrtf(ss), 1e-12f);
#pragma unroll
          for (int j = 0; j < 8; ++j) { kap[j] = kkr[j] * inv; bet[j] = kap[j] * bet[j]; }
          if (t < ntok) { const size_t o = (size_t)(row0 + t) * BW + c0;
              *(u32x4*)(Gg + o) = (u32x4){pk2(gg[0], gg[1]), pk2(gg[2], gg[3]), pk2(gg[4], gg[5]), pk2(gg[6], gg[7])};
              *(u32x4*)(BON + o) = (u32x4){pk2(rk * vx[0], rk * vx[1]), pk2(rk * vx[2], rk * vx[3]), pk2(rk * vx[4], rk * vx[5]), pk2(rk * vx[6], rk * vx[7])}; }
          *(LAS f32x4*)(lg_l + t * 68 + cg * 8) = (f32x4){nlw[0], nlw[1], nlw[2], nlw[3]}; *(LAS f32x4*)(lg_l + t * 68 + cg * 8 + 4) = (f32x4){nlw[4], nlw[5], nlw[6], nlw[7]};
#pragma unroll
          for (int j = 0; j < 8; ++j) VT_l[(cg * 8 + j) * 72 + t] = f2bf(vx[j]);
        }
        __syncthreads();
        if (tid < 256) { const int cc = tid & 63, s4 = tid >> 6; float run = 0.f;
#pragma unroll
            for (int i = 0; i < 16; ++i) { const int o = (s4 * 16 + i) * 68 + cc; run += lg_l[o]; lg_l[o] = run; } }
        __syncthreads();
        { unsigned pp[4], pq[4], pk[4], pb[4];
#pragma unroll
          for (int j = 0; j < 8; j += 2) { float vP[2], vQ[2], vK[2], vB[2];
#pragma unroll
              for (int e = 0; e < 2; ++e) { const int jj = j + e, cc = cg * 8 + jj; const float ci = lg_l[t * 68 + cc], cC = lg_l[(sc * 16 + 15) * 68 + cc];
                  const float ei = __expf(-ci), eh = __expf(cC - ci);
                  vP[e] = kap[jj] * __expf(ci - nlw[jj]); vQ[e] = rr[jj] * __expf(ci); vK[e] = k2[jj] * ei; vB[e] = bet[jj] * ei;
                  PT_l[cc * 72 + t] = f2bf(vP[e]); BhT_l[cc * 72 + t] = f2bf(bet[jj] * eh); KhT_l[cc * 72 + t] = f2bf(k2[jj] * eh); }
              pp[j >> 1] = pk2(vP[0], vP[1]); pq[j >> 1] = pk2(vQ[0], vQ[1]); pk[j >> 1] = pk2(vK[0], vK[1]); pb[j >> 1] = pk2(vB[0], vB[1]); }
          const int o = t * 72 + cg * 8;
          *(LAS u32x4*)(P_l + o) = (u32x4){pp[0], pp[1], pp[2], pp[3]}; *(LAS u32x4*)(Q_l + o) = (u32x4){pq[0], pq[1], pq[2], pq[3]};
          *(LAS u32x4*)(Kn_l + o) = (u32x4){pk[0], pk[1], pk[2], pk[3]}; *(LAS u32x4*)(Bn_l + o) = (u32x4){pb[0], pb[1], pb[2], pb[3]};
          if ((t & 15) == 15) {
#pragma unroll
              for (int j = 0; j < 8; ++j) GC_l[sc * 64 + cg * 8 + j] = __expf(lg_l[t * 68 + cg * 8 + j]); } }
        __syncthreads();
        const int nsub = ntok == 64 ? 4 : 1;
        const bf16x8 zfrag = (bf16x8){0, 0, 0, 0, 0, 0, 0, 0};
        for (int id = w; id < nsub * 3; id += 8) { const int s4 = id / 3, prod = id - s4 * 3; f32x4 d = (f32x4){0.f, 0.f, 0.f, 0.f};
            const LAS bf16_t* X = (prod == 1 ? P_l : Bn_l) + (s4 * 16 + r) * 72 + q * 8; const LAS bf16_t* Y = (prod == 0 ? P_l : (prod == 1 ? Kn_l : Q_l)) + (s4 * 16 + r) * 72 + q * 8;
            { const bf16x8 x0 = *(const LAS bf16x8*)X, x1 = *(const LAS bf16x8*)(X + 32), y0 = *(const LAS bf16x8*)Y, y1 = *(const LAS bf16x8*)(Y + 32);
              __builtin_amdgcn_sched_barrier(0); d = mma16(x0, y0, d); d = mma16(x1, y1, d); }
            if (prod == 0) { f32x4 o4;
#pragma unroll
                for (int jj = 0; jj < 4; ++jj) o4[jj] = (q * 4 + jj < r) ? d[jj] : 0.f;
                *(LAS f32x4*)(A_l + s4 * 320 + r * 20 + q * 4) = o4; }
            else { float o4[4];
#pragma unroll
                for (int jj = 0; jj < 4; ++jj) o4[jj] = (prod == 1 ? (r < q * 4 + jj) : (q * 4 + jj <= r)) ? d[jj] : 0.f;
                u32x2 o; o.x = pk2(o4[0], o4[1]); o.y = pk2(o4[2], o4[3]); *(LAS u32x2*)((prod == 1 ? BmT_l : F_l) + s4 * 384 + r * 24 + q * 4) = o; } }
        __syncthreads();
        if (w == 0 && (lane >> 4) < nsub) { const int s4 = lane >> 4, jc = lane & 15; float x[16];
#pragma unroll
            for (int tt = 0; tt < 16; ++tt) { float s = (tt == jc) ? 1.f : 0.f;
#pragma unroll
                for (int i = 0; i < tt; ++i) s -= A_l[s4 * 320 + tt * 20 + i] * x[i];
                x[tt] = s; }
#pragma unroll
            for (int tt = 0; tt < 16; ++tt) Tinv_l[s4 * 384 + tt * 24 + jc] = f2bf(x[tt]); }
        __syncthreads();
        for (int id = w; id < nsub * 5; id += 8) { const int s4 = id / 5, rem = id - s4 * 5;
            const bf16x8 xf = q < 2 ? *(const LAS bf16x8*)(Tinv_l + s4 * 384 + r * 24 + q * 8) : zfrag;
            const bf16x8 yf = q < 2 ? (rem < 4 ? *(const LAS bf16x8*)(PT_l + (rem * 16 + r) * 72 + s4 * 16 + q * 8) : *(const LAS bf16x8*)(BmT_l + s4 * 384 + r * 24 + q * 8)) : zfrag;
            const f32x4 d = mma16(xf, yf, (f32x4){0.f, 0.f, 0.f, 0.f});
            u32x2 o; o.x = pk2(d[0], d[1]); o.y = pk2(d[2], d[3]);
            if (rem < 4) *(LAS u32x2*)(PpT_l + (rem * 16 + r) * 72 + s4 * 16 + q * 4) = o; else *(LAS u32x2*)(BmpT_l + s4 * 384 + r * 24 + q * 4) = o; }
        __syncthreads();
        { const int chunk0 = sq >= 0 ? PB * 16 * 256 + sq * 16 + h : ((row0 / PS) * 16 + h) * 256 + ((row0 % PS) >> 4);
          for (int id = w; id < nsub * 25; id += 8) { const int s4 = id / 25, rem = id - s4 * 25; bf16_t* blob = RB + (size_t)(chunk0 + s4) * RB_EL;
            const bf16x8 fF = q < 2 ? *(const LAS bf16x8*)(F_l + s4 * 384 + r * 24 + q * 8) : zfrag;
            if (rem < 4) {
                const bf16x8 xf = q < 2 ? *(const LAS bf16x8*)(PpT_l + (rem * 16 + r) * 72 + s4 * 16 + q * 8) : zfrag;
                const f32x4 d = mma16(xf, fF, (f32x4){0.f, 0.f, 0.f, 0.f});
                const u32x2 qv = *(const LAS u32x2*)(Q_l + (s4 * 16 + r) * 72 + rem * 16 + q * 4);
                u32x2 o; o.x = pk2(__uint_as_float(qv.x << 16) - d[0], __uint_as_float(qv.x & 0xffff0000u) - d[1]); o.y = pk2(__uint_as_float(qv.y << 16) - d[2], __uint_as_float(qv.y & 0xffff0000u) - d[3]);
                *(u32x2*)(blob + RB_QP + r * 72 + 32 * (rem >> 1) + 8 * q + 4 * (rem & 1)) = o;
            } else if (rem == 4) {
                f32x4 d2 = (f32x4){0.f, 0.f, 0.f, 0.f};
#pragma unroll
                for (int ks = 0; ks < 2; ++ks) d2 = mma16(*(const LAS bf16x8*)(Kn_l + (s4 * 16 + r) * 72 + ks * 32 + q * 8), *(const LAS bf16x8*)(Q_l + (s4 * 16 + r) * 72 + ks * 32 + q * 8), d2);
                const bf16x8 xf = q < 2 ? *(const LAS bf16x8*)(BmpT_l + s4 * 384 + r * 24 + q * 8) : zfrag;
                const f32x4 d1 = mma16(xf, fF, (f32x4){0.f, 0.f, 0.f, 0.f});
                float o4[4];
#pragma unroll
                for (int jj = 0; jj < 4; ++jj) o4[jj] = ((q * 4 + jj <= r) ? d2[jj] : 0.f) - d1[jj];
                u32x2 o; o.x = pk2(o4[0], o4[1]); o.y = pk2(o4[2], o4[3]); *(u32x2*)(blob + RB_EP + r * 24 + q * 4) = o;
            } else if (rem < 21) {
                const int cib = (rem - 5) >> 2, cob = (rem - 5) & 3;
                const bf16x8 xf = q < 2 ? *(const LAS bf16x8*)(PpT_l + (cib * 16 + r) * 72 + s4 * 16 + q * 8) : zfrag;
                const bf16x8 yf = q < 2 ? *(const LAS bf16x8*)(BhT_l + (cob * 16 + r) * 72 + s4 * 16 + q * 8) : zfrag;
                const f32x4 d = mma16(xf, yf, (f32x4){0.f, 0.f, 0.f, 0.f});
                const float gc = GC_l[s4 * 64 + cob * 16 + r]; float o4[4];
#pragma unroll
                for (int jj = 0; jj < 4; ++jj) o4[jj] = ((cib == cob && q * 4 + jj == r) ? gc : 0.f) - d[jj];
                u32x2 o; o.x = pk2(o4[0], o4[1]); o.y = pk2(o4[2], o4[3]); *(u32x2*)(blob + (cob * 16 + r) * 72 + 32 * (cib >> 1) + 8 * q + 4 * (cib & 1)) = o;
            } else {
                const int cb = rem - 21;
                const bf16x8 xf = q < 2 ? *(const LAS bf16x8*)(BmpT_l + s4 * 384 + r * 24 + q * 8) : zfrag;
                const bf16x8 yf = q < 2 ? *(const LAS bf16x8*)(BhT_l + (cb * 16 + r) * 72 + s4 * 16 + q * 8) : zfrag;
                const f32x4 d = mma16(xf, yf, (f32x4){0.f, 0.f, 0.f, 0.f});
                const u32x2 kv = *(const LAS u32x2*)(KhT_l + (cb * 16 + r) * 72 + s4 * 16 + q * 4);
                u32x2 o; o.x = pk2(__uint_as_float(kv.x << 16) - d[0], __uint_as_float(kv.x & 0xffff0000u) - d[1]); o.y = pk2(__uint_as_float(kv.y << 16) - d[2], __uint_as_float(kv.y & 0xffff0000u) - d[3]);
                *(u32x2*)(blob + RB_KHP + (cb * 16 + r) * 24 + q * 4) = o;
            } }
          for (int idx = tid; idx < nsub * 128; idx += 512) { const int s4 = idx >> 7, cc = (idx >> 1) & 63, hf = idx & 1;
              *(u32x4*)(RB + (size_t)(chunk0 + s4) * RB_EL + RB_VT + cc * 24 + hf * 8) = *(const LAS u32x4*)(VT_l + cc * 72 + s4 * 16 + hf * 8); } }
        __syncthreads();
        }
    }
}

__device__ __forceinline__ void ph_rwkv_scan_naive(const Ctx& c, const float* __restrict__ RW, const float* __restrict__ s0, const float* __restrict__ lng, const float* __restrict__ lnb, bf16_t* __restrict__ OB,
                                                   float* __restrict__ outP, float* __restrict__ outS) {
    const float* R = RW; const float* WD = RW + (size_t)MPAD * BW; const float* K2 = WD + (size_t)MPAD * BW; const float* V = K2 + (size_t)MPAD * BW; const float* KK = V + (size_t)MPAD * BW;
    const float* BV = KK + (size_t)MPAD * BW; const float* G = BV + (size_t)MPAD * BW; const float* BON = G + (size_t)MPAD * BW;
    const int lane = c.lane;
    for (int it = 0;; ++it) {
        const int u = (it * 8 + c.wave) * c.G + c.bid;
        if (u >= (PB + SB) * 16) break;
        const int sq = u >> 4, h = u & 15;
        int row0, L; seq_info(sq, row0, L);
        float S[64];
        if (sq >= PB) { const float* p = s0 + (((size_t)(sq - PB) * 16 + h) * 64 + lane) * 64;
#pragma unroll
            for (int j = 0; j < 64; ++j) S[j] = p[j]; }
        else {
#pragma unroll
            for (int j = 0; j < 64; ++j) S[j] = 0.f; }
        const float lg = lng[h * 64 + lane], lb = lnb[h * 64 + lane];
        for (int t = 0; t < L; ++t) {
            const size_t base = (size_t)(row0 + t) * BW + h * 64; const float v = V[base + lane];
            float d = 0.f;
#pragma unroll
            for (int j = 0; j < 64; ++j) d += S[j] * KK[base + j];
            float y = 0.f;
#pragma unroll
            for (int j = 0; j < 64; ++j) { S[j] = S[j] * WD[base + j] - d * BV[base + j] + v * K2[base + j]; y += S[j] * R[base + j]; }
            const float mean = wave_sum(y) * (1.0f / 64.0f), dy = y - mean, var = wave_sum(dy * dy) * (1.0f / 64.0f);
            const float yn = dy * rsqrtf(var + 64e-5f) * lg + lb;
            OB[base + lane] = f2bf((yn + BON[base + lane]) * G[base + lane]);
        }
        float* op = (sq < PB ? outP + (((size_t)sq * 16 + h) * 64 + lane) * 64 : outS + (((size_t)(sq - PB) * 16 + h) * 64 + lane) * 64);
#pragma unroll
        for (int j = 0; j < 64; ++j) op[j] = S[j];
    }
}
__device__ __forceinline__ void ph_rwkv_scan2(const Ctx& c, int boff, const float* __restrict__ RW, const float* __restrict__ s0, const float* __restrict__ lng, const float* __restrict__ lnb, bf16_t* __restrict__ OB,
                                              float* __restrict__ outP, float* __restrict__ outS) {
    LAS float* opb = (LAS float*)c.lds;
    LAS float* yb = opb + 2 * 16 * 384;
    const int tid = c.tid, lane = c.lane, w = c.wave, rl = lane >> 3, cg = lane & 7, vrow = w * 8 + rl;
    const float* G = RW + 6 * (size_t)MPAD * BW; const float* BON = RW + 7 * (size_t)MPAD * BW;
    for (int u = (c.bid - boff + c.G) % c.G; u < (PB + SB) * 16; u += c.G) {
        const int sq = u >> 4, h = u & 15;
        int row0, L; seq_info(sq, row0, L);
        float S[8];
        if (sq >= PB) { const float* p = s0 + (((size_t)(sq - PB) * 16 + h) * 64 + vrow) * 64 + cg * 8;
#pragma unroll
            for (int j = 0; j < 8; ++j) S[j] = p[j]; }
        else {
#pragma unroll
            for (int j = 0; j < 8; ++j) S[j] = 0.f; }
        const float lg = lng[h * 64 + lane], lb = lnb[h * 64 + lane];
        const int nb = (L + 15) >> 4;
#define RW_STAGE(bi_) do { const int t0_ = (bi_) * 16, nT_ = (L - t0_) < 16 ? (L - t0_) : 16; LAS float* dst_ = opb + ((bi_) & 1) * 16 * 384; \
        for (int idx = tid; idx < nT_ * 96; idx += 512) { const int t = idx / 96, rem = idx - t * 96, slot = rem >> 4, c4 = rem & 15; \
            const int arr = slot == 0 ? 1 : slot == 1 ? 4 : slot == 2 ? 5 : slot == 3 ? 2 : slot == 4 ? 0 : 3; \
            *(LAS f32x4*)(dst_ + t * 384 + slot * 64 + c4 * 4) = *(const f32x4*)(RW + (size_t)arr * MPAD * BW + (size_t)(row0 + t0_ + t) * BW + h * 64 + c4 * 4); } } while (0)
        RW_STAGE(0);
        for (int bi = 0; bi < nb; ++bi) {
            __syncthreads();
            if (bi + 1 < nb) RW_STAGE(bi + 1);
            const int t0 = bi * 16, nT = (L - t0) < 16 ? (L - t0) : 16; const LAS float* src = opb + (bi & 1) * 16 * 384;
            for (int tt = 0; tt < nT; ++tt) {
                const LAS float* b = src + tt * 384 + cg * 8;
                const f32x4 w0 = *(const LAS f32x4*)(b), w1 = *(const LAS f32x4*)(b + 4), k0 = *(const LAS f32x4*)(b + 64), k1 = *(const LAS f32x4*)(b + 68);
                const f32x4 b0 = *(const LAS f32x4*)(b + 128), b1 = *(const LAS f32x4*)(b + 132), q0 = *(const LAS f32x4*)(b + 192), q1 = *(const LAS f32x4*)(b + 196);
                const f32x4 r0 = *(const LAS f32x4*)(b + 256), r1 = *(const LAS f32x4*)(b + 260); const float v = src[tt * 384 + 320 + vrow];
                float d = (S[0] * k0[0] + S[1] * k0[1]) + (S[2] * k0[2] + S[3] * k0[3]) + (S[4] * k1[0] + S[5] * k1[1]) + (S[6] * k1[2] + S[7] * k1[3]);
                d += __shfl_xor(d, 1, 64); d += __shfl_xor(d, 2, 64); d += __shfl_xor(d, 4, 64);
                float y = 0.f;
#pragma unroll
                for (int j = 0; j < 4; ++j) { S[j] = S[j] * w0[j] - d * b0[j] + v * q0[j]; y += S[j] * r0[j]; S[4 + j] = S[4 + j] * w1[j] - d * b1[j] + v * q1[j]; y += S[4 + j] * r1[j]; }
                y += __shfl_xor(y, 1, 64); y += __shfl_xor(y, 2, 64); y += __shfl_xor(y, 4, 64);
                if (cg == 0) yb[tt * 64 + vrow] = y;
            }
            __syncthreads();
            for (int tt = w; tt < nT; tt += 8) {
                const float y = yb[tt * 64 + lane]; const float mean = wave_sum(y) * (1.0f / 64.0f), dy = y - mean, var = wave_sum(dy * dy) * (1.0f / 64.0f);
                const float yn = dy * rsqrtf(var + 64e-5f) * lg + lb; const size_t o = (size_t)(row0 + t0 + tt) * BW + h * 64 + lane;
                OB[o] = f2bf((yn + BON[o]) * G[o]);
            }
        }
#undef RW_STAGE
        float* op = (sq < PB ? outP + (((size_t)sq * 16 + h) * 64 + vrow) * 64 : outS + (((size_t)(sq - PB) * 16 + h) * 64 + vrow) * 64) + cg * 8;
#pragma unroll
        for (int j = 0; j < 8; ++j) op[j] = S[j];
        __syncthreads();
    }
}
constexpr int RS_SLOTS = 8, RS_SLOT_B = RB_EL * 2;
__device__ __forceinline__ void ph_rwkv_seq(const Ctx& c, int boff, const bf16_t* __restrict__ RB, const float* __restrict__ s0, float* __restrict__ outP, float* __restrict__ outS, bf16_t* __restrict__ OB) {
    const int lane = c.lane, r = lane & 15, q = lane >> 4, w = c.wave;
    LAS unsigned char* ring = c.lds;
    const int side = c.bid < 32 ? c.bid : c.bid - 64, nside = c.G - 64;
    for (int u = (c.bid >= boff && c.bid < boff + 32) ? c.bid - boff : ((c.bid < 32 || c.bid >= 96) ? 32 + side : (PB + SB) * 16); u < (PB + SB) * 16; u = u < 32 ? (PB + SB) * 16 : u + nside) {
        const int sq = u >> 4, h = u & 15;
        int nch, ch0, row0, ntok; const float* sp = nullptr; float* op;
        if (sq < PB) { nch = 256; ch0 = (sq * 16 + h) * 256; row0 = sq * PS; ntok = 16; op = outP + (size_t)(sq * 16 + h) * 4096; }
        else { nch = 1; ch0 = PB * 16 * 256 + (sq - PB) * 16 + h; row0 = MP + (sq - PB) * SS; ntok = SS; sp = s0 + (size_t)((sq - PB) * 16 + h) * 4096; op = outS + (size_t)((sq - PB) * 16 + h) * 4096; }
        if (w >= 4) {
            const int lw = w - 4, p0 = lw < 2 ? lw * 5 : 10 + (lw - 2) * 4, np = lw < 2 ? 5 : 4;
#define RS_ISSUE(ci_) do { const int cc_ = (ci_) < nch ? (ci_) : nch - 1; const char* g_ = (const char*)(RB + (size_t)(ch0 + cc_) * RB_EL) + p0 * 1024 + lane * 16; \
            LAS unsigned char* d_ = ring + ((ci_) % RS_SLOTS) * RS_SLOT_B + p0 * 1024; \
            _Pragma("unroll") for (int p_ = 0; p_ < 5; ++p_) if (p_ < np) __builtin_amdgcn_global_load_lds((const unsigned*)(g_ + p_ * 1024), (LAS unsigned*)(d_ + p_ * 1024), 16, 0, 0); } while (0)
            for (int ci = 0; ci < RS_SLOTS - 1; ++ci) RS_ISSUE(ci);
            if (lw < 2) asm volatile("s_waitcnt vmcnt(30)" ::: "memory"); else asm volatile("s_waitcnt vmcnt(24)" ::: "memory");
            __builtin_amdgcn_s_barrier();
            for (int ci = 0; ci < nch; ++ci) {
                RS_ISSUE(ci + RS_SLOTS - 1);
                if (lw < 2) asm volatile("s_waitcnt vmcnt(30)" ::: "memory"); else asm volatile("s_waitcnt vmcnt(24)" ::: "memory");
                __builtin_amdgcn_s_barrier();
            }
#undef RS_ISSUE
            asm volatile("s_waitcnt vmcnt(0)" ::: "memory");
        } else {
            const int vb = w; f32x4 acc[4];
#pragma unroll
            for (int kb = 0; kb < 4; ++kb) acc[kb] = sp ? *(const f32x4*)(sp + (size_t)(vb * 16 + r) * 64 + kb * 16 + q * 4) : (f32x4){0.f, 0.f, 0.f, 0.f};
            const bf16x8 zfrag = (bf16x8){0, 0, 0, 0, 0, 0, 0, 0};
            __builtin_amdgcn_s_barrier();
            for (int ci = 0; ci < nch; ++ci) {
                const LAS bf16_t* blob = (const LAS bf16_t*)(ring + (ci % RS_SLOTS) * RS_SLOT_B);
                bf16x8 mf[4][2], khf[4], qpf[2];
#pragma unroll
                for (int kb = 0; kb < 4; ++kb) { mf[kb][0] = *(const LAS bf16x8*)(blob + (kb * 16 + r) * 72 + q * 8); mf[kb][1] = *(const LAS bf16x8*)(blob + (kb * 16 + r) * 72 + 32 + q * 8);
                    khf[kb] = q < 2 ? *(const LAS bf16x8*)(blob + RB_KHP + (kb * 16 + r) * 24 + q * 8) : zfrag; }
                qpf[0] = *(const LAS bf16x8*)(blob + RB_QP + r * 72 + q * 8); qpf[1] = *(const LAS bf16x8*)(blob + RB_QP + r * 72 + 32 + q * 8);
                const bf16x8 vt = q < 2 ? *(const LAS bf16x8*)(blob + RB_VT + (vb * 16 + r) * 24 + q * 8) : zfrag;
                const bf16x8 ep = q < 2 ? *(const LAS bf16x8*)(blob + RB_EP + r * 24 + q * 8) : zfrag;
                const bf16x8 t0 = pack_acc(acc[0], acc[1]), t1 = pack_acc(acc[2], acc[3]);
                __builtin_amdgcn_sched_barrier(0);
#pragma unroll
                for (int kb = 0; kb < 4; ++kb) acc[kb] = mma16(mf[kb][0], t0, (f32x4){0.f, 0.f, 0.f, 0.f});
#pragma unroll
                for (int kb = 0; kb < 4; ++kb) acc[kb] = mma16(mf[kb][1], t1, acc[kb]);
#pragma unroll
                for (int kb = 0; kb < 4; ++kb) acc[kb] = mma16(khf[kb], vt, acc[kb]);
                f32x4 y = mma16(t0, qpf[0], (f32x4){0.f, 0.f, 0.f, 0.f}); y = mma16(t1, qpf[1], y); y = mma16(vt, ep, y);
                if (r < ntok) { u32x2 o; o.x = pk2(y[0], y[1]); o.y = pk2(y[2], y[3]); *(u32x2*)(OB + (size_t)(row0 + ci * 16 + r) * BW + h * 64 + vb * 16 + q * 4) = o; }
                asm volatile("s_waitcnt lgkmcnt(0)" ::: "memory");
                __builtin_amdgcn_s_barrier();
            }
#pragma unroll
            for (int kb = 0; kb < 4; ++kb) *(f32x4*)(op + (size_t)(vb * 16 + r) * 64 + kb * 16 + q * 4) = acc[kb];
        }
        __syncthreads();
    }
}
__device__ __forceinline__ void ph_rwkv_fin(const Ctx& c, const float* __restrict__ RW, const float* __restrict__ lng, const float* __restrict__ lnb, const bf16_t* __restrict__ RAW, bf16_t* __restrict__ OB) {
    const int lane = c.lane; const bf16_t* G = (const bf16_t*)(RW + 6 * (size_t)MPAD * BW); const bf16_t* BON = (const bf16_t*)(RW + 7 * (size_t)MPAD * BW);
    for (int i = c.bid * 8 + c.wave; i < MT * 2; i += c.G * 8) {
        const int row = i >> 1, cc = (i & 1) * 512 + lane * 8; const size_t o = (size_t)row * BW + cc;
        float x[8], bo[8], gt[8]; unpack8(*(const u32x4*)(RAW + o), x); unpack8(*(const u32x4*)(BON + o), bo); unpack8(*(const u32x4*)(G + o), gt);
        float s = 0.f;
#pragma unroll
        for (int j = 0; j < 8; ++j) s += x[j];
        s += __shfl_xor(s, 1, 64); s += __shfl_xor(s, 2, 64); s += __shfl_xor(s, 4, 64);
        const float mean = s * (1.0f / 64.0f); float qq = 0.f;
#pragma unroll
        for (int j = 0; j < 8; ++j) { const float d = x[j] - mean; qq += d * d; }
        qq += __shfl_xor(qq, 1, 64); qq += __shfl_xor(qq, 2, 64); qq += __shfl_xor(qq, 4, 64);
        const float rstd = rsqrtf(qq * (1.0f / 64.0f) + 64e-5f);
        const f32x4 g0 = *(const f32x4*)(lng + cc), g1 = *(const f32x4*)(lng + cc + 4), b0 = *(const f32x4*)(lnb + cc), b1 = *(const f32x4*)(lnb + cc + 4); float ov[8];
#pragma unroll
        for (int j = 0; j < 8; ++j) ov[j] = ((x[j] - mean) * rstd * (j < 4 ? g0[j] : g1[j - 4]) + (j < 4 ? b0[j] : b1[j - 4]) + bo[j]) * gt[j];
        *(u32x4*)(OB + o) = (u32x4){pk2(ov[0], ov[1]), pk2(ov[2], ov[3]), pk2(ov[4], ov[5]), pk2(ov[6], ov[7])};
    }
}

__device__ __forceinline__ void ph_memattn_sample(const Ctx& c, int boff, const bf16_t* __restrict__ U, const float* __restrict__ mk, const float* __restrict__ mv, bf16_t* __restrict__ OB) {
    LAS float* ps = (LAS float*)c.lds;
    const int hh = c.tid >> 8, vt = c.tid & 255, lane = c.lane, r = lane & 15, q = lane >> 4, w4 = c.wave & 3;
    for (int u = (c.bid - boff + c.G) % c.G; u < SB * 2; u += c.G) {
        const int sq = u >> 1, h = (u & 1) * 2 + hh;
        bf16x8 qf[8];
#pragma unroll
        for (int ks = 0; ks < 8; ++ks) { u32x4 raw = (u32x4){0u, 0u, 0u, 0u};
            if (r < 4) raw = *(const u32x4*)(U + (size_t)(MP + sq * SS + r) * NINP + U_MQ + h * 256 + ks * 32 + q * 8);
            qf[ks] = __builtin_bit_cast(bf16x8, raw); }
#pragma unroll 1
        for (int mt = 0; mt < 4; ++mt) { const float* kr = mk + (((size_t)sq * MEMT + (w4 * 4 + mt) * 16 + r) * 4 + h) * 256 + q * 8; f32x4 ka[8], kb2[8];
#pragma unroll
            for (int ks = 0; ks < 8; ++ks) { ka[ks] = *(const f32x4*)(kr + ks * 32); kb2[ks] = *(const f32x4*)(kr + ks * 32 + 4); }
            __builtin_amdgcn_sched_barrier(0);
            f32x4 d = (f32x4){0.f, 0.f, 0.f, 0.f};
#pragma unroll
            for (int ks = 0; ks < 8; ++ks) { u32x4 p; p.x = pk2(ka[ks][0], ka[ks][1]); p.y = pk2(ka[ks][2], ka[ks][3]); p.z = pk2(kb2[ks][0], kb2[ks][1]); p.w = pk2(kb2[ks][2], kb2[ks][3]);
                d = mma16(__builtin_bit_cast(bf16x8, p), qf[ks], d); }
            if (r < 4) *(LAS f32x4*)(ps + (hh * 4 + r) * 256 + (w4 * 4 + mt) * 16 + q * 4) = d * 0.0625f; }
        __syncthreads();
        { LAS float* pr = ps + c.wave * 256; float x[4]; float mx = -3.0e38f;
#pragma unroll
            for (int j = 0; j < 4; ++j) { x[j] = pr[lane + 64 * j]; mx = fmaxf(mx, x[j]); }
            mx = wave_max(mx); float s = 0.f;
#pragma unroll
            for (int j = 0; j < 4; ++j) { x[j] = __expf(x[j] - mx); s += x[j]; }
            const float inv = 1.0f / wave_sum(s);
#pragma unroll
            for (int j = 0; j < 4; ++j) pr[lane + 64 * j] = x[j] * inv; }
        __syncthreads();
        { float o[4] = {0.f, 0.f, 0.f, 0.f}; const float* vr = mv + ((size_t)sq * MEMT * 4 + h) * 256 + vt;
#pragma unroll 8
            for (int m = 0; m < MEMT; ++m) { const float vv = vr[(size_t)m * 1024];
#pragma unroll
                for (int t = 0; t < 4; ++t) o[t] += ps[(hh * 4 + t) * 256 + m] * vv; }
#pragma unroll
            for (int t = 0; t < 4; ++t) OB[(size_t)(MP + sq * SS + t) * BW + h * 256 + vt] = f2bf(o[t]); }
        __syncthreads();
    }
}

template <int K, int LDA, int LDB> __device__ __forceinline__ void skinny_pair(const Ctx& c, const bf16_t* __restrict__ A, const bf16_t* __restrict__ B0, const bf16_t* __restrict__ B1, f32x4 (&out)[2], int rot) {
    LAS f32x4* red = (LAS f32x4*)c.lds;
    const int lane = c.lane, r = lane & 15, q = lane >> 4, w = c.wave;
    constexpr int KS = K / 8;
    const bf16_t* ap = A + (size_t)r * LDA + w * KS + q * 8; const bf16_t* b0 = B0 + (size_t)r * LDB + w * KS + q * 8; const bf16_t* b1 = B1 + (size_t)r * LDB + w * KS + q * 8;
    f32x4 acc[2][8];
#pragma unroll
    for (int n = 0; n < 2; ++n)
#pragma unroll
        for (int m = 0; m < 8; ++m) acc[n][m] = (f32x4){0.f, 0.f, 0.f, 0.f};
    int kk = (int)((unsigned)rot % (unsigned)(KS / 32));
#pragma unroll 2
    for (int it = 0; it < KS / 32; ++it) { const int ks = kk; kk = kk + 1 == KS / 32 ? 0 : kk + 1;
        const bf16x8 f0 = *(const bf16x8*)(b0 + ks * 32), f1 = *(const bf16x8*)(b1 + ks * 32); bf16x8 af[8];
#pragma unroll
        for (int m = 0; m < 8; ++m) af[m] = *(const bf16x8*)(ap + (size_t)(m * 16) * LDA + ks * 32);
        __builtin_amdgcn_sched_barrier(0);
#pragma unroll
        for (int m = 0; m < 8; ++m) { acc[0][m] = mma16(f0, af[m], acc[0][m]); acc[1][m] = mma16(f1, af[m], acc[1][m]); } }
    __syncthreads();
#pragma unroll
    for (int n = 0; n < 2; ++n)
#pragma unroll
        for (int m = 0; m < 8; ++m) red[(w * 16 + n * 8 + m) * 64 + lane] = acc[n][m];
    __syncthreads();
#pragma unroll
    for (int n = 0; n < 2; ++n) { f32x4 s = red[(n * 8 + w) * 64 + lane];
#pragma unroll
        for (int ww = 1; ww < 8; ++ww) s += red[(ww * 16 + n * 8 + w) * 64 + lane];
        out[n] = s; }
}
template <int K, int LDA, int LDB> __device__ __forceinline__ f32x4 skinny_one(const Ctx& c, const bf16_t* __restrict__ A, const bf16_t* __restrict__ B0, int rot) {
    LAS f32x4* red = (LAS f32x4*)c.lds;
    const int lane = c.lane, r = lane & 15, q = lane >> 4, w = c.wave;
    constexpr int KS = K / 8, NK = KS / 32;
    const bf16_t* ap = A + (size_t)r * LDA + w * KS + q * 8; const bf16_t* b0 = B0 + (size_t)r * LDB + w * KS + q * 8;
    f32x4 acc[8];
#pragma unroll
    for (int m = 0; m < 8; ++m) acc[m] = (f32x4){0.f, 0.f, 0.f, 0.f};
    int kk = (int)((unsigned)rot % (unsigned)NK);
#pragma unroll 4
    for (int it = 0; it < NK; ++it) { const int ks = kk; kk = kk + 1 == NK ? 0 : kk + 1;
        const bf16x8 f0 = *(const bf16x8*)(b0 + ks * 32); bf16x8 af[8];
#pragma unroll
        for (int m = 0; m < 8; ++m) af[m] = *(const bf16x8*)(ap + (size_t)(m * 16) * LDA + ks * 32);
        __builtin_amdgcn_sched_barrier(0);
#pragma unroll
        for (int m = 0; m < 8; ++m) acc[m] = mma16(f0, af[m], acc[m]); }
    __syncthreads();
#pragma unroll
    for (int m = 0; m < 8; ++m) red[(w * 8 + m) * 64 + lane] = acc[m];
    __syncthreads();
    f32x4 s = red[w * 64 + lane];
#pragma unroll
    for (int ww = 1; ww < 8; ++ww) s += red[(ww * 8 + w) * 64 + lane];
    return s;
}
template <int K, int LDA, int LDB> __device__ __forceinline__ f32x4 skinny_half(const Ctx& c, const bf16_t* __restrict__ A, const bf16_t* __restrict__ B0) {
    LAS f32x4* red = (LAS f32x4*)c.lds;
    const int lane = c.lane, r = lane & 15, q = lane >> 4, w = c.wave;
    constexpr int KS = K / 8, NK = KS / 32;
    const bf16_t* ap = A + (size_t)r * LDA + w * KS + q * 8; const bf16_t* b0 = B0 + (size_t)r * LDB + w * KS + q * 8;
    f32x4 acc[4];
#pragma unroll
    for (int m = 0; m < 4; ++m) acc[m] = (f32x4){0.f, 0.f, 0.f, 0.f};
#pragma unroll 4
    for (int ks = 0; ks < NK; ++ks) {
        const bf16x8 f0 = *(const bf16x8*)(b0 + ks * 32); bf16x8 af[4];
#pragma unroll
        for (int m = 0; m < 4; ++m) af[m] = *(const bf16x8*)(ap + (size_t)(m * 16) * LDA + ks * 32);
        __builtin_amdgcn_sched_barrier(0);
#pragma unroll
        for (int m = 0; m < 4; ++m) acc[m] = mma16(f0, af[m], acc[m]); }
    __syncthreads();
#pragma unroll
    for (int m = 0; m < 4; ++m) red[(w * 4 + m) * 64 + lane] = acc[m];
    __syncthreads();
    f32x4 s = (f32x4){0.f, 0.f, 0.f, 0.f};
    if (w < 4) { s = red[w * 64 + lane];
#pragma unroll
        for (int ww = 1; ww < 8; ++ww) s += red[(ww * 4 + w) * 64 + lane]; }
    return s;
}
__device__ __forceinline__ u32x2 pk4(const f32x4 v) { u32x2 o; o.x = pk2(v[0], v[1]); o.y = pk2(v[2], v[3]); return o; }
#define SKINNY_LOOP(total_) for (int s = c.bid - base; s >= 0 && s < (total_); s += ncu)
__device__ __forceinline__ void ph_sk_in(const Ctx& c, int base, int ncu, const bf16_t* __restrict__ HB, const bf16_t* __restrict__ W, bf16_t* __restrict__ U) {
    const int r = c.lane & 15, q = c.lane >> 4, w = c.wave;
    SKINNY_LOOP(NINP / 32) { f32x4 o[2]; skinny_pair<DM, DM, DM>(c, HB + (size_t)MP * DM, W + (size_t)(s * 32) * DM, W + (size_t)(s * 32 + 16) * DM, o, s);
        bf16_t* up = U + (size_t)(MP + w * 16 + r) * NINP + s * 32 + q * 4; *(u32x2*)up = pk4(o[0]); *(u32x2*)(up + 16) = pk4(o[1]); }
}
__device__ __forceinline__ void ph_sk_merge(const Ctx& c, int base, int ncu, const bf16_t* __restrict__ BR, const bf16_t* __restrict__ W, const bf16_t* __restrict__ U, const float* __restrict__ gate_b, bf16_t* __restrict__ MGB) {
    const int r = c.lane & 15, q = c.lane >> 4, w = c.wave;
    SKINNY_LOOP(DM / 8) { const int ct = s >> 1, hf = s & 1; const size_t row = (size_t)(MP + hf * 64 + (w & 3) * 16 + r); const int col = ct * 16 + q * 4; f32x4 tot = (f32x4){0.f, 0.f, 0.f, 0.f};
#pragma unroll 1
        for (int z = 0; z < 4; ++z) { const f32x4 o = skinny_half<BW, BW, BW>(c, BR + ((size_t)z * MPAD + MP + hf * 64) * BW, W + ((size_t)z * DM + ct * 16) * BW);
            if (w < 4) { const u32x2 gp = *(const u32x2*)(U + row * NINP + U_GP + z * DM + col); const f32x4 gb = *(const f32x4*)(gate_b + z * DM + col);
            tot[0] += sigmoidf_(__uint_as_float(gp.x << 16) + gb[0]) * o[0]; tot[1] += sigmoidf_(__uint_as_float(gp.x & 0xffff0000u) + gb[1]) * o[1];
            tot[2] += sigmoidf_(__uint_as_float(gp.y << 16) + gb[2]) * o[2]; tot[3] += sigmoidf_(__uint_as_float(gp.y & 0xffff0000u) + gb[3]) * o[3]; } }
        if (w < 4) *(u32x2*)(MGB + row * DM + col) = pk4(tot); }
}
template <int K> __device__ __forceinline__ void ph_sk_res(const Ctx& c, int base, int ncu, const bf16_t* __restrict__ A, const bf16_t* __restrict__ W, const bf16_t* __restrict__ R, bf16_t* __restrict__ Y) {
    const int r = c.lane & 15, q = c.lane >> 4, w = c.wave;
    SKINNY_LOOP(DM / 8) { const int ct = s >> 1, hf = s & 1; const f32x4 o = skinny_half<K, K, K>(c, A + (size_t)(MP + hf * 64) * K, W + (size_t)(ct * 16) * K);
        if (w < 4) { const size_t off = (size_t)(MP + hf * 64 + w * 16 + r) * DM + ct * 16 + q * 4; const u32x2 rr = *(const u32x2*)(R + off);
        const f32x4 rv = (f32x4){__uint_as_float(rr.x << 16), __uint_as_float(rr.x & 0xffff0000u), __uint_as_float(rr.y << 16), __uint_as_float(rr.y & 0xffff0000u)};
        *(u32x2*)(Y + off) = pk4(rv * ALPHA + o); } }
}
__device__ __forceinline__ void ph_sk_gu(const Ctx& c, int base, int ncu, const bf16_t* __restrict__ X1B, const bf16_t* __restrict__ W, bf16_t* __restrict__ ACT) {
    const int r = c.lane & 15, q = c.lane >> 4, w = c.wave;
    SKINNY_LOOP(DFF / 16) { const int t = s >> 3, j0 = (s & 7) * 16; f32x4 o[2];
        skinny_pair<DM, DM, DM>(c, X1B + (size_t)MP * DM, W + (size_t)(t * 256 + j0) * DM, W + (size_t)(t * 256 + 128 + j0) * DM, o, s);
        f32x4 v;
#pragma unroll
        for (int j = 0; j < 4; ++j) v[j] = o[0][j] * sigmoidf_(o[0][j]) * o[1][j];
        *(u32x2*)(ACT + (size_t)(MP + w * 16 + r) * DFF + t * 128 + j0 + q * 4) = pk4(v); }
}
#undef SKINNY_LOOP

constexpr int LDS_BAR_OFF = 147456;
constexpr int LDS_BYTES = LDS_BAR_OFF + 64;
struct Args { const float* in[37]; float* out; unsigned char* ws; };

typedef pg8::Gemm<DM, DM, DM, 2, 8, NL, 1, false, 0, 0, (long)DM * DM, 0> GemmMem;
typedef pg8::Gemm<DM, DM, DM, MP / 256, NINP / 256> GemmIn;
typedef pg8::Gemm<NINP, 1024, 256, PS / 256, 1, 8, 4, false, (long)PS * NINP, 256, 256 * 1024, 256> GemmScore;
typedef pg8::Gemm<256, 256, 256, PS / 256, 1, 8, 4, false, (long)4 * 4096 * 256, (long)4096 * 256, 4 * 65536, 65536> GemmPV;
typedef pg8::Gemm<BW, BW, BW, MP / 256, DM / 256, 4, 1, true, (long)MPAD * BW, 0, (long)DM * BW, 0> GemmBranch;
typedef pg8::Gemm<DM, DM, DM, MP / 256, DM / 256> GemmOut;
typedef pg8::Gemm<DM, DM, DM, MP / 256, 2 * DFF / 256> GemmGU;
typedef pg8::Gemm<DFF, DFF, DFF, MP / 256, DM / 256> GemmDown;
template <class GT> __device__ __forceinline__ GT mk_gemm(const Ctx& c, const bf16_t* A, const bf16_t* B) { GT g; g.A = A; g.B = B; g.G = c.G; g.c = c.bid; return g; }

template <int OFF> __device__ __forceinline__ unsigned long long karg_u64(unsigned long long kargs) {
    unsigned long long p; asm volatile("s_load_dwordx2 %0, %1, %2\n\ts_waitcnt lgkmcnt(0)" : "=s"(p) : "s"(kargs), "n"(OFF) : "memory"); return p;
}
#define GPTR(T, x) ((T*)(__attribute__((address_space(1))) T*)(x))
#define INP(k) GPTR(const float, karg_u64<(k) * 8>(kargs))
#define OUTP() GPTR(float, karg_u64<37 * 8>(kargs))
#define WSP() GPTR(unsigned char, karg_u64<38 * 8>(kargs))

__global__ void __launch_bounds__(512, 2) mega_fwd(Args a_unused) {
    extern __shared__ __attribute__((aligned(16))) unsigned char lds_raw[];
    const unsigned long long kargs = (unsigned long long)__builtin_amdgcn_kernarg_segment_ptr();
    Ctx c0; c0.tid = threadIdx.x; c0.lane = c0.tid & 63; c0.wave = __builtin_amdgcn_readfirstlane(c0.tid >> 6); c0.bid = blockIdx.x; c0.G = gridDim.x; c0.lds = (LAS unsigned char*)lds_raw;
    if (c0.tid < 4) ((LAS unsigned*)(c0.lds + LDS_BAR_OFF))[c0.tid] = 0u;
    __syncthreads();
    const XcdBarrier bar = xcd_barrier_post((unsigned*)(WSP() + WS_CTL), (volatile LAS unsigned*)(c0.lds + LDS_BAR_OFF));

#define WPREP_WIN(cc_, L_) do { unsigned char* ws_ = WSP(); \
      ph_wprep(cc_, INP(10) + (size_t)(L_) * DM * NIN, (bf16_t*)(ws_ + WS_WIN) + (size_t)(L_) * NINP * DM, DM, NIN, NINP, 1, 1, 0, 0); } while (0)
#define WPREP_LAYER(cc_, L_) do { WPREP_WIN(cc_, L_); WPREP_REST(cc_, L_); } while (0)
#define WPREP_REST(cc_, L_) do { unsigned char* ws_ = WSP(); \
      ph_wprep(cc_, INP(29) + (size_t)(L_) * 4 * BW * DM, (bf16_t*)(ws_ + WS_WBR) + (size_t)(L_) * 4 * DM * BW, BW, DM, DM, 0, 4, (size_t)BW * DM, (size_t)DM * BW); \
      ph_wprep(cc_, INP(30) + (size_t)(L_) * DM * DM, (bf16_t*)(ws_ + WS_WOUT) + (size_t)(L_) * DM * DM, DM, DM, DM, 0, 1, 0, 0); \
      ph_wprep(cc_, INP(33) + (size_t)(L_) * DM * 2 * DFF, (bf16_t*)(ws_ + WS_WGU) + (size_t)(L_) * 2 * DFF * DM, DM, 2 * DFF, 2 * DFF, 2, 1, 0, 0); \
      ph_wprep(cc_, INP(34) + (size_t)(L_) * DFF * DM, (bf16_t*)(ws_ + WS_WDN) + (size_t)(L_) * DM * DFF, DFF, DM, DM, 0, 1, 0, 0); } while (0)
    { const Ctx c = fresh(c0); unsigned char* ws = WSP();
      ph_wprep(c, INP(28), (bf16_t*)(ws + WS_WMEM), DM, DM, DM, 0, NL, (size_t)DM * DM, (size_t)DM * DM);
      WPREP_WIN(c, 0);
      ph_lrw(c, INP(19), INP(21), INP(22), (bf16_t*)(ws + WS_LRW));
      ph_xprep(c, INP(0), INP(1), INP(2), (float*)nullptr, (bf16_t*)(ws + WS_HB), (bf16_t*)(ws + WS_MEMB)); }
    xcd_barrier(bar);
    if (c0.bid >= 64) { Ctx c = fresh(c0); c.bid -= 64; c.G -= 64; WPREP_REST(c, 0); }
    { const Ctx c = fresh(c0); unsigned char* ws = WSP(); float* out = OUTP();
      GemmMem g = mk_gemm<GemmMem>(c, (const bf16_t*)(ws + WS_MEMB), (const bf16_t*)(ws + WS_WMEM));
      pg8::EpiMem E; E.outK = out + O_MKP; E.outV = out + O_MVP; E.kb = (bf16_t*)(ws + WS_MKB); E.vt = (bf16_t*)(ws + WS_MVT); pg8::gemm_phase<GemmMem, pg8::EpiMem, true, true>(c.lds, c.tid, g, E); }

    for (int l = 0; l < NL; ++l) {
        { const Ctx c = fresh(c0); unsigned char* ws = WSP();
          GemmIn g = mk_gemm<GemmIn>(c, (const bf16_t*)(ws + WS_HB), (const bf16_t*)(ws + WS_WIN) + (size_t)l * NINP * DM);
          pg8::EpiBf16 E; E.O = (bf16_t*)(ws + WS_U); E.zs = 0; E.ldc = NINP; E.pad = 0; pg8::gemm_phase<GemmIn, pg8::EpiBf16, true, true>(c.lds, c.tid, g, E); }
        { const Ctx c = fresh(c0); unsigned char* ws = WSP(); ph_sk_in(c, c.G > 192 ? 96 : 0, c.G > 192 ? c.G - 96 : c.G, (const bf16_t*)(ws + WS_HB), (const bf16_t*)(ws + WS_WIN) + (size_t)l * NINP * DM, (bf16_t*)(ws + WS_U)); }
        xcd_barrier(bar);
        { const Ctx c = fresh(c0); unsigned char* ws = WSP(); float* out = OUTP(); const bf16_t* U = (const bf16_t*)(ws + WS_U); bf16_t* BR = (bf16_t*)(ws + WS_BR);
          (void)out; (void)BR;
          ph_gla_pre(c, U, INP(12) + (size_t)l * 16 * 512, INP(13) + (size_t)l * 512, (bf16_t*)(ws + WS_GLQD), (bf16_t*)(ws + WS_GLKH), (bf16_t*)(ws + WS_GLE), (bf16_t*)(ws + WS_GLVT), (float*)(ws + WS_GLGC)); }
        { const Ctx c = fresh(c0); unsigned char* ws = WSP();
          ph_rwkv_pre(c, (const bf16_t*)(ws + WS_U), INP(9) + (size_t)l * SB * RWC, INP(17) + (size_t)l * RWC, INP(18) + (size_t)l * BW, INP(19) + (size_t)l * 64 * BW, INP(20) + (size_t)l * BW, INP(21) + (size_t)l * 64 * BW,
                       INP(22) + (size_t)l * 128 * BW, INP(23) + (size_t)l * BW, INP(24) + (size_t)l * BW, INP(25) + (size_t)l * BW, (float*)(ws + WS_RW), (bf16_t*)(ws + WS_RB), (const bf16_t*)(ws + WS_LRW) + (size_t)l * 1024 * 256); }
        { const Ctx c = fresh(c0); unsigned char* ws = WSP(); ph_memattn_prompt(c, (const bf16_t*)(ws + WS_U), (const bf16_t*)(ws + WS_MKB) + (size_t)l * 512 * 1024, (const bf16_t*)(ws + WS_MVT) + (size_t)l * 8 * 65536, (bf16_t*)(ws + WS_BR) + (size_t)3 * MPAD * BW); }
        xcd_barrier(bar);
        { const Ctx c = fresh(c0); unsigned char* ws = WSP(); float* out = OUTP();
          ph_rwkv_seq(c, 64, (const bf16_t*)(ws + WS_RB), INP(8) + (size_t)l * SB * 16 * 4096, out + O_RWP + (size_t)l * PB * 16 * 4096, out + O_RWS + (size_t)l * SB * 16 * 4096,
                      (bf16_t*)(ws + WS_RAW) + (size_t)MPAD * BW); }
        { const Ctx c = fresh(c0); unsigned char* ws = WSP(); float* out = OUTP();
          ph_gla_seq(c, 32, (const bf16_t*)(ws + WS_GLQD), (const bf16_t*)(ws + WS_GLKH), (const bf16_t*)(ws + WS_GLE), (const bf16_t*)(ws + WS_GLVT), (const float*)(ws + WS_GLGC),
                     INP(7) + (size_t)l * SB * 4 * 32768, out + O_GLAP + (size_t)l * PB * 4 * 32768, out + O_GLAS + (size_t)l * SB * 4 * 32768, (bf16_t*)(ws + WS_RAW)); }
        if ((c0.bid < 32 || c0.bid >= 96) && c0.G > 96) {
        { Ctx c = fresh(c0); c.bid = c.bid < 32 ? c.bid : c.bid - 64; c.G = c.G - 64; unsigned char* ws = WSP(); ph_swa_prompt(c, (const bf16_t*)(ws + WS_U), INP(16) + (size_t)l * 16, (bf16_t*)(ws + WS_BR) + (size_t)MPAD * BW); }
        { Ctx c = fresh(c0); c.bid = c.bid < 32 ? c.bid : c.bid - 64; c.G = c.G - 64; unsigned char* ws = WSP();
          ph_swa_sample(c, (const bf16_t*)(ws + WS_U), INP(3) + (size_t)l * SB * 16384, INP(4) + (size_t)l * SB * 16384, INP(16) + (size_t)l * 16, (bf16_t*)(ws + WS_BR) + (size_t)MPAD * BW); }
        { Ctx c = fresh(c0); c.bid = c.bid < 32 ? c.bid : c.bid - 64; c.G = c.G - 64; unsigned char* ws = WSP();
          ph_memattn_sample(c, 64, (const bf16_t*)(ws + WS_U), INP(5) + (size_t)l * SB * MEMT * 1024, INP(6) + (size_t)l * SB * MEMT * 1024, (bf16_t*)(ws + WS_BR) + (size_t)3 * MPAD * BW); }
        { Ctx c = fresh(c0); c.bid = c.bid < 32 ? c.bid : c.bid - 64; c.G = c.G - 64; unsigned char* ws = WSP();
          ph_copy_outs(c, (const bf16_t*)(ws + WS_U), INP(3) + (size_t)l * SB * 16384, INP(4) + (size_t)l * SB * 16384, OUTP(), l); }
          if (l + 1 < NL) { Ctx c = fresh(c0); const int sd = c.bid < 32 ? c.bid : c.bid - 64; c.G = 2 * (c.G - 64) + 96;
            c.bid = 2 * sd; WPREP_LAYER(c, l + 1); c.bid = 2 * sd + 1; WPREP_LAYER(c, l + 1); }
        } else if (l + 1 < NL && c0.G > 96) { Ctx c = fresh(c0); const int nside2 = 2 * (c.G - 64); c.G = nside2 + 96;
          if (c0.bid < 64) { c.bid = nside2 + 2 * (c0.bid - 32); WPREP_LAYER(c, l + 1); c.bid = nside2 + 2 * (c0.bid - 32) + 1; WPREP_LAYER(c, l + 1); }
          else { c.bid = nside2 + 64 + (c0.bid - 64); WPREP_LAYER(c, l + 1); }
        }
        xcd_barrier(bar);
        { const Ctx c = fresh(c0); unsigned char* ws = WSP(); ph_rwkv_fin(c, (const float*)(ws + WS_RW), INP(26) + (size_t)l * BW, INP(27) + (size_t)l * BW, (const bf16_t*)(ws + WS_RAW) + (size_t)MPAD * BW, (bf16_t*)(ws + WS_BR) + (size_t)2 * MPAD * BW); }
        { const Ctx c = fresh(c0); unsigned char* ws = WSP(); ph_gla_fin(c, (const bf16_t*)(ws + WS_U), INP(14) + (size_t)l * BW, INP(15) + (size_t)l * BW, (const bf16_t*)(ws + WS_RAW), (bf16_t*)(ws + WS_BR)); }
        xcd_barrier(bar);
        { const Ctx c = fresh(c0); unsigned char* ws = WSP();
          GemmBranch g = mk_gemm<GemmBranch>(c, (const bf16_t*)(ws + WS_BR), (const bf16_t*)(ws + WS_WBR) + (size_t)l * 4 * DM * BW);
          pg8::EpiMerge E; E.MG = (float*)(ws + WS_MG); E.MGB = (bf16_t*)(ws + WS_MGB); E.U = (const bf16_t*)(ws + WS_U); E.gate_b = INP(11) + (size_t)l * 4 * DM; pg8::gemm_phase<GemmBranch, pg8::EpiMerge, true, true>(c.lds, c.tid, g, E); }
        { const Ctx c = fresh(c0); unsigned char* ws = WSP(); ph_sk_merge(c, 0, c.G, (const bf16_t*)(ws + WS_BR), (const bf16_t*)(ws + WS_WBR) + (size_t)l * 4 * DM * BW, (const bf16_t*)(ws + WS_U), INP(11) + (size_t)l * 4 * DM, (bf16_t*)(ws + WS_MGB)); }
        xcd_barrier(bar);
        { const Ctx c = fresh(c0); unsigned char* ws = WSP();
          GemmOut g = mk_gemm<GemmOut>(c, (const bf16_t*)(ws + WS_MGB), (const bf16_t*)(ws + WS_WOUT) + (size_t)l * DM * DM);
          pg8::EpiRes E; E.R = (const bf16_t*)(ws + WS_HB); E.Y = (bf16_t*)(ws + WS_Y); pg8::gemm_phase<GemmOut, pg8::EpiRes, true, true>(c.lds, c.tid, g, E); }
        { const Ctx c = fresh(c0); unsigned char* ws = WSP(); ph_sk_res<DM>(c, 0, c.G, (const bf16_t*)(ws + WS_MGB), (const bf16_t*)(ws + WS_WOUT) + (size_t)l * DM * DM, (const bf16_t*)(ws + WS_HB), (bf16_t*)(ws + WS_Y)); }
        xcd_barrier(bar);
        { const Ctx c = fresh(c0); unsigned char* ws = WSP(); ph_ln(c, (const bf16_t*)(ws + WS_Y), INP(31) + (size_t)l * DM, INP(32) + (size_t)l * DM, (float*)nullptr, (bf16_t*)(ws + WS_X1B), nullptr, MT, 0); }
        xcd_barrier(bar);
        { const Ctx c = fresh(c0); unsigned char* ws = WSP();
          GemmGU g = mk_gemm<GemmGU>(c, (const bf16_t*)(ws + WS_X1B), (const bf16_t*)(ws + WS_WGU) + (size_t)l * 2 * DFF * DM);
          pg8::EpiSwiGLU E; E.O = (bf16_t*)(ws + WS_ACT); pg8::gemm_phase<GemmGU, pg8::EpiSwiGLU, true, true>(c.lds, c.tid, g, E); }
        { const Ctx c = fresh(c0); unsigned char* ws = WSP(); ph_sk_gu(c, c.G > 192 ? 128 : 0, c.G > 192 ? c.G - 128 : c.G, (const bf16_t*)(ws + WS_X1B), (const bf16_t*)(ws + WS_WGU) + (size_t)l * 2 * DFF * DM, (bf16_t*)(ws + WS_ACT)); }
        xcd_barrier(bar);
        { const Ctx c = fresh(c0); unsigned char* ws = WSP();
          GemmDown g = mk_gemm<GemmDown>(c, (const bf16_t*)(ws + WS_ACT), (const bf16_t*)(ws + WS_WDN) + (size_t)l * DM * DFF);
          pg8::EpiRes E; E.R = (const bf16_t*)(ws + WS_X1B); E.Y = (bf16_t*)(ws + WS_Y); pg8::gemm_phase<GemmDown, pg8::EpiRes, true, true>(c.lds, c.tid, g, E); }
        { const Ctx c = fresh(c0); unsigned char* ws = WSP(); ph_sk_res<DFF>(c, 0, c.G, (const bf16_t*)(ws + WS_ACT), (const bf16_t*)(ws + WS_WDN) + (size_t)l * DM * DFF, (const bf16_t*)(ws + WS_X1B), (bf16_t*)(ws + WS_Y)); }
        xcd_barrier(bar);
        { const Ctx c = fresh(c0); unsigned char* ws = WSP(); float* out = OUTP(); ph_ln(c, (const bf16_t*)(ws + WS_Y), INP(35) + (size_t)l * DM, INP(36) + (size_t)l * DM, (float*)nullptr, (bf16_t*)(ws + WS_HB), l == NL - 1 ? out : nullptr, MT, MT); }
        xcd_barrier(bar);
    }
}

extern "C" void kernel_launch(void* const* d_in, const int* in_sizes, int n_in, void* d_out, int out_size, void* d_ws, size_t ws_size, hipStream_t stream) {
    static int grid = 0;
    if (grid == 0) {
        if (n_in != 37 || (size_t)out_size != O_END || ws_size < WS_END) { fprintf(stderr, "kernel_launch: unexpected sizes (n_in %d out %d ws %zu need %zu)\n", n_in, out_size, ws_size, (size_t)WS_END); grid = -1; return; }
        int dev = 0, cus = 0;
        if (hipGetDevice(&dev) != hipSuccess || hipDeviceGetAttribute(&cus, hipDeviceAttributeMultiprocessorCount, dev) != hipSuccess) { grid = -1; return; }
        if (hipFuncSetAttribute((const void*)mega_fwd, hipFuncAttributeMaxDynamicSharedMemorySize, LDS_BYTES) != hipSuccess) { fprintf(stderr, "kernel_launch: hipFuncSetAttribute failed\n"); grid = -1; return; }
        int per_cu = 0;
        if (hipOccupancyMaxActiveBlocksPerMultiprocessor(&per_cu, (const void*)mega_fwd, 512, LDS_BYTES) != hipSuccess || per_cu < 1) { fprintf(stderr, "kernel_launch: occupancy query says %d\n", per_cu); }
        (void)hipGetLastError();
        grid = cus;
    }
    if (grid < 0) return;
    (void)hipMemsetAsync((unsigned char*)d_ws + WS_CTL, 0, XCD_BAR_WORDS * sizeof(unsigned), stream);
    Args a; memset(&a, 0, sizeof a);
    for (int i = 0; i < 37; ++i) a.in[i] = (const float*)d_in[i];
    a.out = (float*)d_out; a.ws = (unsigned char*)d_ws;
    hipLaunchKernelGGL(mega_fwd, dim3(grid), dim3(512), LDS_BYTES, stream, a);
}
```

Baseline: 7.660 ms.

## Dynamic atomic work-queue for weight prep, plus prefetching and wave rebalancing in attention phases

Replaces the static split of next-layer weight conversion across blocks with a dynamic queue: blocks claim chunks of transpose/convert items through an atomic counter, so all blocks that finish their branch work early can take part. Several attention and RWKV phases also gain register prefetching (next Q rows, K/V staging, RWKV inputs and weight fragments). Small-matrix MMA work is redistributed across waves, and the memory-attention PV product moves to a vectorized split-M reduction through LDS. The workspace control region cleared per launch grows to hold the counters. The cost is more register pressure and atomic traffic, and the chance that weight prep now delays blocks that previously skipped it.

```diff
diff --git a/kernel.hip b/kernel.hip
--- a/kernel.hip
+++ b/kernel.hip
@@ -461,6 +461,49 @@
     }
     __syncthreads();
 }
+constexpr int WD_CH = 4, WD_N0 = (NINP / 256) * (DM / 64), WD_N1 = 4 * (DM / 256) * (BW / 64), WD_N2 = (DM / 256) * (DM / 64), WD_N3 = (2 * DFF / 256) * (DM / 64), WD_N4 = (DM / 256) * (DFF / 64);
+constexpr int WD_TOTAL = WD_N0 + WD_N1 + WD_N2 + WD_N3 + WD_N4;
+struct WDesc { const float* src; bf16_t* dst; int K, Nsrc, Ndst, mode, item; size_t sbs, dbs; };
+__device__ __forceinline__ WDesc wd_decode(int it, const float* s0, const float* s1, const float* s2, const float* s3, const float* s4, bf16_t* d0, bf16_t* d1, bf16_t* d2, bf16_t* d3, bf16_t* d4) {
+    WDesc d;
+    if (it < WD_N0) { d.src = s0; d.dst = d0; d.K = DM; d.Nsrc = NIN; d.Ndst = NINP; d.mode = 1; d.item = it; d.sbs = 0; d.dbs = 0; }
+    else if (it < WD_N0 + WD_N1) { d.src = s1; d.dst = d1; d.K = BW; d.Nsrc = DM; d.Ndst = DM; d.mode = 0; d.item = it - WD_N0; d.sbs = (size_t)BW * DM; d.dbs = (size_t)DM * BW; }
+    else if (it < WD_N0 + WD_N1 + WD_N2) { d.src = s2; d.dst = d2; d.K = DM; d.Nsrc = DM; d.Ndst = DM; d.mode = 0; d.item = it - WD_N0 - WD_N1; d.sbs = 0; d.dbs = 0; }
+    else if (it < WD_N0 + WD_N1 + WD_N2 + WD_N3) { d.src = s3; d.dst = d3; d.K = DM; d.Nsrc = 2 * DFF; d.Ndst = 2 * DFF; d.mode = 2; d.item = it - WD_N0 - WD_N1 - WD_N2; d.sbs = 0; d.dbs = 0; }
+    else { d.src = s4; d.dst = d4; d.K = DFF; d.Nsrc = DM; d.Ndst = DM; d.mode = 0; d.item = it - WD_N0 - WD_N1 - WD_N2 - WD_N3; d.sbs = 0; d.dbs = 0; }
+    return d;
+}
+__device__ __forceinline__ void ph_wprep_dyn(const Ctx& c, unsigned* ctr, const float* s0, const float* s1, const float* s2, const float* s3, const float* s4, bf16_t* d0, bf16_t* d1, bf16_t* d2, bf16_t* d3, bf16_t* d4) {
+    LAS float* tile = (LAS float*)c.lds;
+    LAS int* slot = (LAS int*)(c.lds + 64 * 260 * 4 + 64);
+    const int tid = c.tid, n = tid >> 1, kh = tid & 1, tx = tid & 63, ty = tid >> 6;
+    __syncthreads();
+    if (tid == 0) slot[0] = (int)__hip_atomic_fetch_add(ctr, 1u, __ATOMIC_RELAXED, __HIP_MEMORY_SCOPE_AGENT);
+    __syncthreads();
+    int it = slot[0] * WD_CH, pos = 0; unsigned nxt_chunk = 0u;
+    f32x4 rg[8];
+    if (it < WD_TOTAL) { const WDesc d = wd_decode(it, s0, s1, s2, s3, s4, d0, d1, d2, d3, d4); wprep_load(rg, d.src, d.K, d.Nsrc, d.Ndst, d.mode, d.sbs, d.item, tid); }
+    while (it < WD_TOTAL) {
+        __syncthreads();
+        if (tid == 0) { if (pos == 0) nxt_chunk = __hip_atomic_fetch_add(ctr, 1u, __ATOMIC_RELAXED, __HIP_MEMORY_SCOPE_AGENT); else if (pos == 1) slot[1] = (int)nxt_chunk; }
+#pragma unroll
+        for (int i = 0; i < 8; ++i) *(LAS f32x4*)(tile + (ty + 8 * i) * 260 + tx * 4) = rg[i];
+        __syncthreads();
+        const WDesc d = wd_decode(it, s0, s1, s2, s3, s4, d0, d1, d2, d3, d4);
+        int nit, npos;
+        if (pos + 1 < WD_CH) { nit = it + 1; npos = pos + 1; } else { nit = slot[1] * WD_CH; npos = 0; }
+        if (nit < WD_TOTAL) { const WDesc dn = wd_decode(nit, s0, s1, s2, s3, s4, d0, d1, d2, d3, d4); wprep_load(rg, dn.src, dn.K, dn.Nsrc, dn.Ndst, dn.mode, dn.sbs, dn.item, tid); }
+        { const int nx = d.Ndst / 256, ny = d.K / 64; const int bx = d.item % nx, by = (d.item / nx) % ny, bz = d.item / (nx * ny);
+          bf16_t* dp = d.dst + (size_t)bz * d.dbs + (size_t)(bx * 256 + n) * d.K + by * 64 + kh * 32;
+#pragma unroll
+          for (int g = 0; g < 4; ++g) { unsigned p[4];
+#pragma unroll
+              for (int e = 0; e < 4; ++e) p[e] = pk2(tile[(kh * 32 + g * 8 + 2 * e) * 260 + n], tile[(kh * 32 + g * 8 + 2 * e + 1) * 260 + n]);
+              *(u32x4*)(dp + g * 8) = (u32x4){p[0], p[1], p[2], p[3]}; } }
+        it = nit; pos = npos;
+    }
+    __syncthreads();
+}
 __device__ __forceinline__ void ph_xprep(const Ctx& c, const float* __restrict__ xp, const float* __restrict__ xs, const float* __restrict__ mem, float* __restrict__ HF, bf16_t* __restrict__ HB, bf16_t* __restrict__ MEMB) {
     const size_t nH = (size_t)MPAD * DM / 4, nM = (size_t)512 * DM / 4;
     for (size_t i4 = (size_t)c.bid * 512 + c.tid; i4 < nH + nM; i4 += (size_t)c.G * 512) {
@@ -848,18 +891,25 @@
         const int b = u >> 7, qb = (u >> 1) & 63, kvh = u & 1, h = kvh * 8 + w;
         const int tok0 = qb * 64 - 128;
         const size_t seq0 = (size_t)b * PS;
-        for (int idx = tid; idx < 192 * 8; idx += 512) { const int kl = idx >> 3, c8 = idx & 7, tk = tok0 + kl; u32x4 kv = (u32x4){0u, 0u, 0u, 0u}, vv = kv;
-            if (tk >= 0) { const bf16_t* ur = U + (seq0 + tk) * NINP; kv = *(const u32x4*)(ur + U_SK + kvh * 64 + c8 * 8); vv = *(const u32x4*)(ur + U_SV + kvh * 64 + c8 * 8); }
-            *(LAS u32x4*)(K_l + kl * 72 + c8 * 8) = kv;
+        const bf16_t* qbase = U + (seq0 + qb * 64 + r) * NINP + U_SQ + h * 64 + q * 8;
+        bf16x8 qn0 = *(const bf16x8*)qbase, qn1 = *(const bf16x8*)(qbase + 32);
+        { u32x4 kv3[3], vv3[3];
+#pragma unroll
+          for (int k3 = 0; k3 < 3; ++k3) { const int idx = tid + 512 * k3, kl = idx >> 3, c8 = idx & 7, tk = tok0 + kl; kv3[k3] = (u32x4){0u, 0u, 0u, 0u}; vv3[k3] = kv3[k3];
+            if (tk >= 0) { const bf16_t* ur = U + (seq0 + tk) * NINP; kv3[k3] = *(const u32x4*)(ur + U_SK + kvh * 64 + c8 * 8); vv3[k3] = *(const u32x4*)(ur + U_SV + kvh * 64 + c8 * 8); } }
+#pragma unroll
+          for (int k3 = 0; k3 < 3; ++k3) { const int idx = tid + 512 * k3, kl = idx >> 3, c8 = idx & 7; const u32x4 vv = vv3[k3];
+            *(LAS u32x4*)(K_l + kl * 72 + c8 * 8) = kv3[k3];
             const int kp = kperm_pos(kl); LAS bf16_t* vp = VT_l + (c8 * 8) * 200 + kp;
             vp[0] = (bf16_t)(vv.x & 0xffffu); vp[200] = (bf16_t)(vv.x >> 16); vp[400] = (bf16_t)(vv.y & 0xffffu); vp[600] = (bf16_t)(vv.y >> 16);
-            vp[800] = (bf16_t)(vv.z & 0xffffu); vp[1000] = (bf16_t)(vv.z >> 16); vp[1200] = (bf16_t)(vv.w & 0xffffu); vp[1400] = (bf16_t)(vv.w >> 16); }
+            vp[800] = (bf16_t)(vv.z & 0xffffu); vp[1000] = (bf16_t)(vv.z >> 16); vp[1200] = (bf16_t)(vv.w & 0xffffu); vp[1400] = (bf16_t)(vv.w >> 16); } }
         __syncthreads();
         const float slope = exp2f(-0.5f * (float)(h + 1)), sink = sinks[h];
 #pragma unroll 1
         for (int i = 0; i < 4; ++i) {
             const size_t qrow = seq0 + qb * 64 + i * 16 + r;
-            const bf16x8 qf0 = *(const bf16x8*)(U + qrow * NINP + U_SQ + h * 64 + q * 8), qf1 = *(const bf16x8*)(U + qrow * NINP + U_SQ + h * 64 + 32 + q * 8);
+            const bf16x8 qf0 = qn0, qf1 = qn1;
+            { const bf16_t* qp = qbase + (size_t)((i < 3 ? i + 1 : 3) * 16) * NINP; qn0 = *(const bf16x8*)qp; qn1 = *(const bf16x8*)(qp + 32); }
             const int kt0 = i & ~1;
             f32x4 s[10]; float mx = sink; bf16x8 kfr[5][2];
 #pragma unroll
@@ -1080,22 +1130,28 @@
         __syncthreads();
 #pragma unroll 1
         for (int hh = 0; hh < 4; ++hh) { const int h = hg * 4 + hh;
+        const int t = tid >> 3, cg = tid & 7, c0 = h * 64 + cg * 8, sc = t >> 4;
+        u32x4 ux[3], upv[3];
+        if (t < ntok) { const bf16_t* ur = U + (size_t)(row0 + t) * NINP + U_RU; const bool fst = (t == 0 && seq_first);
+#pragma unroll
+            for (int part = 0; part < 3; ++part) { ux[part] = *(const u32x4*)(ur + part * 1024 + c0); if (!fst) upv[part] = *(const u32x4*)(ur + part * 1024 + c0 - NINP); } }
         { const int tb = w & 3, chf = w >> 2;
           if (tb * 16 < nstage) {
+            bf16x8 wf[2][8];
+#pragma unroll
+            for (int e2 = 0; e2 < 2; ++e2) { const bf16_t* wr = LRW + ((size_t)h * 64 + (chf * 2 + e2) * 16 + r) * 256 + q * 8;
+#pragma unroll
+                for (int ks = 0; ks < 8; ++ks) wf[e2][ks] = *(const bf16x8*)(wr + ks * 32); }
+            __builtin_amdgcn_sched_barrier(0);
 #pragma unroll
             for (int e2 = 0; e2 < 2; ++e2) { const int cb = chf * 2 + e2; f32x4 dw = (f32x4){0.f, 0.f, 0.f, 0.f}, da = dw, dg = dw;
-                const bf16_t* wr = LRW + ((size_t)h * 64 + cb * 16 + r) * 256 + q * 8; bf16x8 wf[8];
-#pragma unroll
-                for (int ks = 0; ks < 8; ++ks) wf[ks] = *(const bf16x8*)(wr + ks * 32);
-                __builtin_amdgcn_sched_barrier(0);
-#pragma unroll
-                for (int ks = 0; ks < 2; ++ks) { dw = mma16(wf[ks], af[ks], dw); da = mma16(wf[2 + ks], af[2 + ks], da); }
-#pragma unroll
-                for (int ks = 0; ks < 4; ++ks) dg = mma16(wf[4 + ks], af[4 + ks], dg);
+#pragma unroll
+                for (int ks = 0; ks < 2; ++ks) { dw = mma16(wf[e2][ks], af[ks], dw); da = mma16(wf[e2][2 + ks], af[2 + ks], da); }
+#pragma unroll
+                for (int ks = 0; ks < 4; ++ks) dg = mma16(wf[e2][4 + ks], af[4 + ks], dg);
                 const int o = (tb * 16 + r) * 68 + cb * 16 + q * 4;
                 *(LAS f32x4*)(pre_l + o) = dw; *(LAS f32x4*)(pre_l + 64 * 68 + o) = da; *(LAS f32x4*)(pre_l + 2 * 64 * 68 + o) = dg; } } }
         __syncthreads();
-        const int t = tid >> 3, cg = tid & 7, c0 = h * 64 + cg * 8, sc = t >> 4;
         float rr[8], k2[8], kap[8], bet[8], nlw[8];
         { float vx[8], gg[8], kkr[8]; float ss = 0.f, rk = 0.f;
           if (t < ntok) {
@@ -1103,8 +1159,8 @@
             float kx[8];
 #pragma unroll
             for (int part = 0; part < 3; ++part) { const int cc = part * 1024 + c0; float x[8], p[8];
-                unpack8(*(const u32x4*)(ur + cc), x);
-                if (!fst) unpack8(*(const u32x4*)(ur + cc - NINP), p);
+                unpack8(ux[part], x);
+                if (!fst) unpack8(upv[part], p);
                 else {
 #pragma unroll
                     for (int j = 0; j < 8; ++j) p[j] = sh ? sh[cc + j] : 0.f; }
@@ -1142,9 +1198,12 @@
           for (int j = 0; j < 8; ++j) VT_l[(cg * 8 + j) * 72 + t] = f2bf(vx[j]);
         }
         __syncthreads();
-        if (tid < 256) { const int cc = tid & 63, s4 = tid >> 6; float run = 0.f;
-#pragma unroll
-            for (int i = 0; i < 16; ++i) { const int o = (s4 * 16 + i) * 68 + cc; run += lg_l[o]; lg_l[o] = run; } }
+        if (tid < 256) { const int cc = tid & 63, s4 = tid >> 6; float vv[16];
+#pragma unroll
+            for (int i = 0; i < 16; ++i) vv[i] = lg_l[(s4 * 16 + i) * 68 + cc];
+            float run = 0.f;
+#pragma unroll
+            for (int i = 0; i < 16; ++i) { run += vv[i]; lg_l[(s4 * 16 + i) * 68 + cc] = run; } }
         __syncthreads();
         { unsigned pp[4], pq[4], pk[4], pb[4];
 #pragma unroll
@@ -1164,18 +1223,27 @@
         __syncthreads();
         const int nsub = ntok == 64 ? 4 : 1;
         const bf16x8 zfrag = (bf16x8){0, 0, 0, 0, 0, 0, 0, 0};
-        for (int id = w; id < nsub * 3; id += 8) { const int s4 = id / 3, prod = id - s4 * 3; f32x4 d = (f32x4){0.f, 0.f, 0.f, 0.f};
-            const LAS bf16_t* X = (prod == 1 ? P_l : Bn_l) + (s4 * 16 + r) * 72 + q * 8; const LAS bf16_t* Y = (prod == 0 ? P_l : (prod == 1 ? Kn_l : Q_l)) + (s4 * 16 + r) * 72 + q * 8;
-            { const bf16x8 x0 = *(const LAS bf16x8*)X, x1 = *(const LAS bf16x8*)(X + 32), y0 = *(const LAS bf16x8*)Y, y1 = *(const LAS bf16x8*)(Y + 32);
-              __builtin_amdgcn_sched_barrier(0); d = mma16(x0, y0, d); d = mma16(x1, y1, d); }
-            if (prod == 0) { f32x4 o4;
-#pragma unroll
-                for (int jj = 0; jj < 4; ++jj) o4[jj] = (q * 4 + jj < r) ? d[jj] : 0.f;
-                *(LAS f32x4*)(A_l + s4 * 320 + r * 20 + q * 4) = o4; }
-            else { float o4[4];
-#pragma unroll
-                for (int jj = 0; jj < 4; ++jj) o4[jj] = (prod == 1 ? (r < q * 4 + jj) : (q * 4 + jj <= r)) ? d[jj] : 0.f;
-                u32x2 o; o.x = pk2(o4[0], o4[1]); o.y = pk2(o4[2], o4[3]); *(LAS u32x2*)((prod == 1 ? BmT_l : F_l) + s4 * 384 + r * 24 + q * 4) = o; } }
+        { const int s4 = w & 3, hf = w >> 2;
+          if (s4 < nsub) { const int ro = (s4 * 16 + r) * 72 + q * 8;
+            if (hf == 0) {
+                const bf16x8 b0 = *(const LAS bf16x8*)(Bn_l + ro), b1 = *(const LAS bf16x8*)(Bn_l + ro + 32), p0 = *(const LAS bf16x8*)(P_l + ro), p1 = *(const LAS bf16x8*)(P_l + ro + 32),
+                             q0 = *(const LAS bf16x8*)(Q_l + ro), q1 = *(const LAS bf16x8*)(Q_l + ro + 32);
+                __builtin_amdgcn_sched_barrier(0);
+                f32x4 da = (f32x4){0.f, 0.f, 0.f, 0.f}, df = da; da = mma16(b0, p0, da); df = mma16(b0, q0, df); da = mma16(b1, p1, da); df = mma16(b1, q1, df);
+                f32x4 o4; float f4[4];
+#pragma unroll
+                for (int jj = 0; jj < 4; ++jj) { o4[jj] = (q * 4 + jj < r) ? da[jj] : 0.f; f4[jj] = (q * 4 + jj <= r) ? df[jj] : 0.f; }
+                *(LAS f32x4*)(A_l + s4 * 320 + r * 20 + q * 4) = o4;
+                u32x2 o; o.x = pk2(f4[0], f4[1]); o.y = pk2(f4[2], f4[3]); *(LAS u32x2*)(F_l + s4 * 384 + r * 24 + q * 4) = o;
+            } else {
+                const bf16x8 p0 = *(const LAS bf16x8*)(P_l + ro), p1 = *(const LAS bf16x8*)(P_l + ro + 32), k0 = *(const LAS bf16x8*)(Kn_l + ro), k1 = *(const LAS bf16x8*)(Kn_l + ro + 32);
+                __builtin_amdgcn_sched_barrier(0);
+                f32x4 d = (f32x4){0.f, 0.f, 0.f, 0.f}; d = mma16(p0, k0, d); d = mma16(p1, k1, d);
+                float o4[4];
+#pragma unroll
+                for (int jj = 0; jj < 4; ++jj) o4[jj] = (r < q * 4 + jj) ? d[jj] : 0.f;
+                u32x2 o; o.x = pk2(o4[0], o4[1]); o.y = pk2(o4[2], o4[3]); *(LAS u32x2*)(BmT_l + s4 * 384 + r * 24 + q * 4) = o;
+            } } }
         __syncthreads();
         if (w == 0 && (lane >> 4) < nsub) { const int s4 = lane >> 4, jc = lane & 15; float x[16];
 #pragma unroll
@@ -1186,50 +1254,80 @@
 #pragma unroll
             for (int tt = 0; tt < 16; ++tt) Tinv_l[s4 * 384 + tt * 24 + jc] = f2bf(x[tt]); }
         __syncthreads();
-        for (int id = w; id < nsub * 5; id += 8) { const int s4 = id / 5, rem = id - s4 * 5;
+        { const int s4 = w & 3, hf = w >> 2;
+          if (s4 < nsub) {
             const bf16x8 xf = q < 2 ? *(const LAS bf16x8*)(Tinv_l + s4 * 384 + r * 24 + q * 8) : zfrag;
-            const bf16x8 yf = q < 2 ? (rem < 4 ? *(const LAS bf16x8*)(PT_l + (rem * 16 + r) * 72 + s4 * 16 + q * 8) : *(const LAS bf16x8*)(BmT_l + s4 * 384 + r * 24 + q * 8)) : zfrag;
-            const f32x4 d = mma16(xf, yf, (f32x4){0.f, 0.f, 0.f, 0.f});
-            u32x2 o; o.x = pk2(d[0], d[1]); o.y = pk2(d[2], d[3]);
-            if (rem < 4) *(LAS u32x2*)(PpT_l + (rem * 16 + r) * 72 + s4 * 16 + q * 4) = o; else *(LAS u32x2*)(BmpT_l + s4 * 384 + r * 24 + q * 4) = o; }
+            const bf16x8 y0 = q < 2 ? *(const LAS bf16x8*)(PT_l + ((hf * 2) * 16 + r) * 72 + s4 * 16 + q * 8) : zfrag, y1 = q < 2 ? *(const LAS bf16x8*)(PT_l + ((hf * 2 + 1) * 16 + r) * 72 + s4 * 16 + q * 8) : zfrag;
+            const bf16x8 y2 = (q < 2 && hf == 0) ? *(const LAS bf16x8*)(BmT_l + s4 * 384 + r * 24 + q * 8) : zfrag;
+            __builtin_amdgcn_sched_barrier(0);
+            const f32x4 z4 = (f32x4){0.f, 0.f, 0.f, 0.f};
+            const f32x4 d0 = mma16(xf, y0, z4), d1 = mma16(xf, y1, z4);
+            u32x2 o; o.x = pk2(d0[0], d0[1]); o.y = pk2(d0[2], d0[3]); *(LAS u32x2*)(PpT_l + ((hf * 2) * 16 + r) * 72 + s4 * 16 + q * 4) = o;
+            o.x = pk2(d1[0], d1[1]); o.y = pk2(d1[2], d1[3]); *(LAS u32x2*)(PpT_l + ((hf * 2 + 1) * 16 + r) * 72 + s4 * 16 + q * 4) = o;
+            if (hf == 0) { const f32x4 d2 = mma16(xf, y2, z4); o.x = pk2(d2[0], d2[1]); o.y = pk2(d2[2], d2[3]); *(LAS u32x2*)(BmpT_l + s4 * 384 + r * 24 + q * 4) = o; } } }
         __syncthreads();
         { const int chunk0 = sq >= 0 ? PB * 16 * 256 + sq * 16 + h : ((row0 / PS) * 16 + h) * 256 + ((row0 % PS) >> 4);
-          for (int id = w; id < nsub * 25; id += 8) { const int s4 = id / 25, rem = id - s4 * 25; bf16_t* blob = RB + (size_t)(chunk0 + s4) * RB_EL;
-            const bf16x8 fF = q < 2 ? *(const LAS bf16x8*)(F_l + s4 * 384 + r * 24 + q * 8) : zfrag;
-            if (rem < 4) {
-                const bf16x8 xf = q < 2 ? *(const LAS bf16x8*)(PpT_l + (rem * 16 + r) * 72 + s4 * 16 + q * 8) : zfrag;
-                const f32x4 d = mma16(xf, fF, (f32x4){0.f, 0.f, 0.f, 0.f});
-                const u32x2 qv = *(const LAS u32x2*)(Q_l + (s4 * 16 + r) * 72 + rem * 16 + q * 4);
-                u32x2 o; o.x = pk2(__uint_as_float(qv.x << 16) - d[0], __uint_as_float(qv.x & 0xffff0000u) - d[1]); o.y = pk2(__uint_as_float(qv.y << 16) - d[2], __uint_as_float(qv.y & 0xffff0000u) - d[3]);
-                *(u32x2*)(blob + RB_QP + r * 72 + 32 * (rem >> 1) + 8 * q + 4 * (rem & 1)) = o;
-            } else if (rem == 4) {
-                f32x4 d2 = (f32x4){0.f, 0.f, 0.f, 0.f};
-#pragma unroll
-                for (int ks = 0; ks < 2; ++ks) d2 = mma16(*(const LAS bf16x8*)(Kn_l + (s4 * 16 + r) * 72 + ks * 32 + q * 8), *(const LAS bf16x8*)(Q_l + (s4 * 16 + r) * 72 + ks * 32 + q * 8), d2);
-                const bf16x8 xf = q < 2 ? *(const LAS bf16x8*)(BmpT_l + s4 * 384 + r * 24 + q * 8) : zfrag;
-                const f32x4 d1 = mma16(xf, fF, (f32x4){0.f, 0.f, 0.f, 0.f});
-                float o4[4];
-#pragma unroll
-                for (int jj = 0; jj < 4; ++jj) o4[jj] = ((q * 4 + jj <= r) ? d2[jj] : 0.f) - d1[jj];
-                u32x2 o; o.x = pk2(o4[0], o4[1]); o.y = pk2(o4[2], o4[3]); *(u32x2*)(blob + RB_EP + r * 24 + q * 4) = o;
-            } else if (rem < 21) {
-                const int cib = (rem - 5) >> 2, cob = (rem - 5) & 3;
-                const bf16x8 xf = q < 2 ? *(const LAS bf16x8*)(PpT_l + (cib * 16 + r) * 72 + s4 * 16 + q * 8) : zfrag;
-                const bf16x8 yf = q < 2 ? *(const LAS bf16x8*)(BhT_l + (cob * 16 + r) * 72 + s4 * 16 + q * 8) : zfrag;
-                const f32x4 d = mma16(xf, yf, (f32x4){0.f, 0.f, 0.f, 0.f});
-                const float gc = GC_l[s4 * 64 + cob * 16 + r]; float o4[4];
-#pragma unroll
-                for (int jj = 0; jj < 4; ++jj) o4[jj] = ((cib == cob && q * 4 + jj == r) ? gc : 0.f) - d[jj];
-                u32x2 o; o.x = pk2(o4[0], o4[1]); o.y = pk2(o4[2], o4[3]); *(u32x2*)(blob + (cob * 16 + r) * 72 + 32 * (cib >> 1) + 8 * q + 4 * (cib & 1)) = o;
-            } else {
-                const int cb = rem - 21;
-                const bf16x8 xf = q < 2 ? *(const LAS bf16x8*)(BmpT_l + s4 * 384 + r * 24 + q * 8) : zfrag;
-                const bf16x8 yf = q < 2 ? *(const LAS bf16x8*)(BhT_l + (cb * 16 + r) * 72 + s4 * 16 + q * 8) : zfrag;
-                const f32x4 d = mma16(xf, yf, (f32x4){0.f, 0.f, 0.f, 0.f});
-                const u32x2 kv = *(const LAS u32x2*)(KhT_l + (cb * 16 + r) * 72 + s4 * 16 + q * 4);
-                u32x2 o; o.x = pk2(__uint_as_float(kv.x << 16) - d[0], __uint_as_float(kv.x & 0xffff0000u) - d[1]); o.y = pk2(__uint_as_float(kv.y << 16) - d[2], __uint_as_float(kv.y & 0xffff0000u) - d[3]);
-                *(u32x2*)(blob + RB_KHP + (cb * 16 + r) * 24 + q * 4) = o;
-            } }
+          { const int s4 = w & 3, hf = w >> 2;
+            if (s4 < nsub) { bf16_t* blob = RB + (size_t)(chunk0 + s4) * RB_EL;
+              bf16x8 pp[4], bhm[2], fF = zfrag, bmp = zfrag, x4[4];
+#pragma unroll
+              for (int i = 0; i < 4; ++i) pp[i] = zfrag;
+              bhm[0] = zfrag; bhm[1] = zfrag;
+              if (q < 2) {
+#pragma unroll
+                  for (int i = 0; i < 4; ++i) pp[i] = *(const LAS bf16x8*)(PpT_l + (i * 16 + r) * 72 + s4 * 16 + q * 8);
+#pragma unroll
+                  for (int i = 0; i < 2; ++i) bhm[i] = *(const LAS bf16x8*)(BhT_l + ((hf * 2 + i) * 16 + r) * 72 + s4 * 16 + q * 8);
+                  fF = *(const LAS bf16x8*)(F_l + s4 * 384 + r * 24 + q * 8); bmp = *(const LAS bf16x8*)(BmpT_l + s4 * 384 + r * 24 + q * 8); }
+              if (hf == 0) {
+#pragma unroll
+                  for (int ks = 0; ks < 2; ++ks) { x4[ks] = *(const LAS bf16x8*)(Kn_l + (s4 * 16 + r) * 72 + ks * 32 + q * 8); x4[2 + ks] = *(const LAS bf16x8*)(Q_l + (s4 * 16 + r) * 72 + ks * 32 + q * 8); }
+              } else {
+#pragma unroll
+                  for (int i = 0; i < 4; ++i) x4[i] = q < 2 ? *(const LAS bf16x8*)(BhT_l + (i * 16 + r) * 72 + s4 * 16 + q * 8) : zfrag;
+              }
+              __builtin_amdgcn_sched_barrier(0);
+              const f32x4 z4 = (f32x4){0.f, 0.f, 0.f, 0.f};
+              f32x4 dx[4];
+              f32x4 d2 = z4, d1 = z4;
+              if (hf == 0) {
+#pragma unroll
+                  for (int j = 0; j < 4; ++j) dx[j] = mma16(pp[j], fF, z4);
+                  d2 = mma16(x4[0], x4[2], d2); d2 = mma16(x4[1], x4[3], d2);
+                  d1 = mma16(bmp, fF, z4);
+              } else {
+#pragma unroll
+                  for (int j = 0; j < 4; ++j) dx[j] = mma16(bmp, x4[j], z4);
+              }
+#pragma unroll
+              for (int i = 0; i < 2; ++i) { const int cob = hf * 2 + i; const float gc = GC_l[s4 * 64 + cob * 16 + r]; f32x4 dm[4];
+#pragma unroll
+                  for (int j = 0; j < 4; ++j) dm[j] = mma16(pp[j], bhm[i], z4);
+#pragma unroll
+                  for (int cp = 0; cp < 2; ++cp) { float o8[8];
+#pragma unroll
+                      for (int e2 = 0; e2 < 2; ++e2) { const int cib = cp * 2 + e2;
+#pragma unroll
+                          for (int jj = 0; jj < 4; ++jj) o8[e2 * 4 + jj] = ((cib == cob && q * 4 + jj == r) ? gc : 0.f) - dm[cib][jj]; }
+                      *(u32x4*)(blob + (cob * 16 + r) * 72 + 32 * cp + 8 * q) = (u32x4){pk2(o8[0], o8[1]), pk2(o8[2], o8[3]), pk2(o8[4], o8[5]), pk2(o8[6], o8[7])}; } }
+              if (hf == 0) {
+#pragma unroll
+                  for (int cp = 0; cp < 2; ++cp) {
+                      const u32x2 qa = *(const LAS u32x2*)(Q_l + (s4 * 16 + r) * 72 + (cp * 2) * 16 + q * 4), qb = *(const LAS u32x2*)(Q_l + (s4 * 16 + r) * 72 + (cp * 2 + 1) * 16 + q * 4);
+                      const f32x4 da = dx[cp * 2], db = dx[cp * 2 + 1];
+                      *(u32x4*)(blob + RB_QP + r * 72 + 32 * cp + 8 * q) = (u32x4){
+                          pk2(__uint_as_float(qa.x << 16) - da[0], __uint_as_float(qa.x & 0xffff0000u) - da[1]), pk2(__uint_as_float(qa.y << 16) - da[2], __uint_as_float(qa.y & 0xffff0000u) - da[3]),
+                          pk2(__uint_as_float(qb.x << 16) - db[0], __uint_as_float(qb.x & 0xffff0000u) - db[1]), pk2(__uint_as_float(qb.y << 16) - db[2], __uint_as_float(qb.y & 0xffff0000u) - db[3])}; }
+                  float o4[4];
+#pragma unroll
+                  for (int jj = 0; jj < 4; ++jj) o4[jj] = ((q * 4 + jj <= r) ? d2[jj] : 0.f) - d1[jj];
+                  u32x2 o; o.x = pk2(o4[0], o4[1]); o.y = pk2(o4[2], o4[3]); *(u32x2*)(blob + RB_EP + r * 24 + q * 4) = o;
+              } else {
+#pragma unroll
+                  for (int cb = 0; cb < 4; ++cb) { const u32x2 kv = *(const LAS u32x2*)(KhT_l + (cb * 16 + r) * 72 + s4 * 16 + q * 4); const f32x4 d = dx[cb];
+                      u32x2 o; o.x = pk2(__uint_as_float(kv.x << 16) - d[0], __uint_as_float(kv.x & 0xffff0000u) - d[1]); o.y = pk2(__uint_as_float(kv.y << 16) - d[2], __uint_as_float(kv.y & 0xffff0000u) - d[3]);
+                      *(u32x2*)(blob + RB_KHP + (cb * 16 + r) * 24 + q * 4) = o; }
+              } } }
           for (int idx = tid; idx < nsub * 128; idx += 512) { const int s4 = idx >> 7, cc = (idx >> 1) & 63, hf = idx & 1;
               *(u32x4*)(RB + (size_t)(chunk0 + s4) * RB_EL + RB_VT + cc * 24 + hf * 8) = *(const LAS u32x4*)(VT_l + cc * 72 + s4 * 16 + hf * 8); } }
         __syncthreads();
@@ -1408,26 +1506,30 @@
 
 __device__ __forceinline__ void ph_memattn_sample(const Ctx& c, int boff, const bf16_t* __restrict__ U, const float* __restrict__ mk, const float* __restrict__ mv, bf16_t* __restrict__ OB) {
     LAS float* ps = (LAS float*)c.lds;
-    const int hh = c.tid >> 8, vt = c.tid & 255, lane = c.lane, r = lane & 15, q = lane >> 4, w4 = c.wave & 3;
-    for (int u = (c.bid - boff + c.G) % c.G; u < SB * 2; u += c.G) {
-        const int sq = u >> 1, h = (u & 1) * 2 + hh;
+    LAS float* pT = ps + 1024;
+    LAS float* red = pT + 1024;
+    const int tid = c.tid, lane = c.lane, r = lane & 15, q = lane >> 4, w = c.wave;
+    for (int u = (c.bid - boff + c.G) % c.G; u < SB * 4; u += c.G) {
+        const int sq = u >> 2, h = u & 3;
         bf16x8 qf[8];
 #pragma unroll
         for (int ks = 0; ks < 8; ++ks) { u32x4 raw = (u32x4){0u, 0u, 0u, 0u};
             if (r < 4) raw = *(const u32x4*)(U + (size_t)(MP + sq * SS + r) * NINP + U_MQ + h * 256 + ks * 32 + q * 8);
             qf[ks] = __builtin_bit_cast(bf16x8, raw); }
-#pragma unroll 1
-        for (int mt = 0; mt < 4; ++mt) { const float* kr = mk + (((size_t)sq * MEMT + (w4 * 4 + mt) * 16 + r) * 4 + h) * 256 + q * 8; f32x4 ka[8], kb2[8];
-#pragma unroll
-            for (int ks = 0; ks < 8; ++ks) { ka[ks] = *(const f32x4*)(kr + ks * 32); kb2[ks] = *(const f32x4*)(kr + ks * 32 + 4); }
-            __builtin_amdgcn_sched_barrier(0);
-            f32x4 d = (f32x4){0.f, 0.f, 0.f, 0.f};
-#pragma unroll
-            for (int ks = 0; ks < 8; ++ks) { u32x4 p; p.x = pk2(ka[ks][0], ka[ks][1]); p.y = pk2(ka[ks][2], ka[ks][3]); p.z = pk2(kb2[ks][0], kb2[ks][1]); p.w = pk2(kb2[ks][2], kb2[ks][3]);
+        { f32x4 ka[2][8], kb2[2][8];
+#pragma unroll
+          for (int mt = 0; mt < 2; ++mt) { const float* kr = mk + (((size_t)sq * MEMT + (w * 2 + mt) * 16 + r) * 4 + h) * 256 + q * 8;
+#pragma unroll
+            for (int ks = 0; ks < 8; ++ks) { ka[mt][ks] = *(const f32x4*)(kr + ks * 32); kb2[mt][ks] = *(const f32x4*)(kr + ks * 32 + 4); } }
+          __builtin_amdgcn_sched_barrier(0);
+#pragma unroll
+          for (int mt = 0; mt < 2; ++mt) { f32x4 d = (f32x4){0.f, 0.f, 0.f, 0.f};
+#pragma unroll
+            for (int ks = 0; ks < 8; ++ks) { u32x4 p; p.x = pk2(ka[mt][ks][0], ka[mt][ks][1]); p.y = pk2(ka[mt][ks][2], ka[mt][ks][3]); p.z = pk2(kb2[mt][ks][0], kb2[mt][ks][1]); p.w = pk2(kb2[mt][ks][2], kb2[mt][ks][3]);
                 d = mma16(__builtin_bit_cast(bf16x8, p), qf[ks], d); }
-            if (r < 4) *(LAS f32x4*)(ps + (hh * 4 + r) * 256 + (w4 * 4 + mt) * 16 + q * 4) = d * 0.0625f; }
-        __syncthreads();
-        { LAS float* pr = ps + c.wave * 256; float x[4]; float mx = -3.0e38f;
+            if (r < 4) *(LAS f32x4*)(ps + r * 256 + (w * 2 + mt) * 16 + q * 4) = d * 0.0625f; } }
+        __syncthreads();
+        if (w < 4) { LAS float* pr = ps + w * 256; float x[4]; float mx = -3.0e38f;
 #pragma unroll
             for (int j = 0; j < 4; ++j) { x[j] = pr[lane + 64 * j]; mx = fmaxf(mx, x[j]); }
             mx = wave_max(mx); float s = 0.f;
@@ -1435,15 +1537,27 @@
             for (int j = 0; j < 4; ++j) { x[j] = __expf(x[j] - mx); s += x[j]; }
             const float inv = 1.0f / wave_sum(s);
 #pragma unroll
-            for (int j = 0; j < 4; ++j) pr[lane + 64 * j] = x[j] * inv; }
-        __syncthreads();
-        { float o[4] = {0.f, 0.f, 0.f, 0.f}; const float* vr = mv + ((size_t)sq * MEMT * 4 + h) * 256 + vt;
-#pragma unroll 8
-            for (int m = 0; m < MEMT; ++m) { const float vv = vr[(size_t)m * 1024];
-#pragma unroll
-                for (int t = 0; t < 4; ++t) o[t] += ps[(hh * 4 + t) * 256 + m] * vv; }
-#pragma unroll
-            for (int t = 0; t < 4; ++t) OB[(size_t)(MP + sq * SS + t) * BW + h * 256 + vt] = f2bf(o[t]); }
+            for (int j = 0; j < 4; ++j) pT[(lane + 64 * j) * 4 + w] = x[j] * inv; }
+        __syncthreads();
+        { const int vq = tid & 63, ms = w; f32x4 o[4];
+#pragma unroll
+          for (int t = 0; t < 4; ++t) o[t] = (f32x4){0.f, 0.f, 0.f, 0.f};
+          const float* vr = mv + (((size_t)sq * MEMT + ms * 32) * 4 + h) * 256 + vq * 4;
+#pragma unroll 1
+          for (int m0 = 0; m0 < 32; m0 += 16) { f32x4 vv[16];
+#pragma unroll
+              for (int m = 0; m < 16; ++m) vv[m] = *(const f32x4*)(vr + (size_t)(m0 + m) * 1024);
+#pragma unroll
+              for (int m = 0; m < 16; ++m) { const f32x4 p = *(const LAS f32x4*)(pT + (ms * 32 + m0 + m) * 4);
+#pragma unroll
+                  for (int t = 0; t < 4; ++t) o[t] += vv[m] * p[t]; } }
+#pragma unroll
+          for (int t = 0; t < 4; ++t) *(LAS f32x4*)(red + (ms * 4 + t) * 256 + vq * 4) = o[t]; }
+        __syncthreads();
+        { const int t = tid >> 7, v2 = (tid & 127) * 2; float a0 = 0.f, a1 = 0.f;
+#pragma unroll
+          for (int sl = 0; sl < 8; ++sl) { const f32x2 x = *(const LAS f32x2*)(red + (sl * 4 + t) * 256 + v2); a0 += x[0]; a1 += x[1]; }
+          *(unsigned*)(OB + (size_t)(MP + sq * SS + t) * BW + h * 256 + v2) = pk2(a0, a1); }
         __syncthreads();
     }
 }
@@ -1596,6 +1710,9 @@
     __syncthreads();
     const XcdBarrier bar = xcd_barrier_post((unsigned*)(WSP() + WS_CTL), (volatile LAS unsigned*)(c0.lds + LDS_BAR_OFF));
 
+#define WP_SIDE 2
+#define WP_GLA 3
+#define WP_RW 2
 #define WPREP_WIN(cc_, L_) do { unsigned char* ws_ = WSP(); \
       ph_wprep(cc_, INP(10) + (size_t)(L_) * DM * NIN, (bf16_t*)(ws_ + WS_WIN) + (size_t)(L_) * NINP * DM, DM, NIN, NINP, 1, 1, 0, 0); } while (0)
 #define WPREP_LAYER(cc_, L_) do { WPREP_WIN(cc_, L_); WPREP_REST(cc_, L_); } while (0)
@@ -1637,18 +1754,19 @@
                      INP(7) + (size_t)l * SB * 4 * 32768, out + O_GLAP + (size_t)l * PB * 4 * 32768, out + O_GLAS + (size_t)l * SB * 4 * 32768, (bf16_t*)(ws + WS_RAW)); }
         if ((c0.bid < 32 || c0.bid >= 96) && c0.G > 96) {
         { Ctx c = fresh(c0); c.bid = c.bid < 32 ? c.bid : c.bid - 64; c.G = c.G - 64; unsigned char* ws = WSP(); ph_swa_prompt(c, (const bf16_t*)(ws + WS_U), INP(16) + (size_t)l * 16, (bf16_t*)(ws + WS_BR) + (size_t)MPAD * BW); }
-        { Ctx c = fresh(c0); c.bid = c.bid < 32 ? c.bid : c.bid - 64; c.G = c.G - 64; unsigned char* ws = WSP();
+        { Ctx c = fresh(c0); c.bid = c.bid < 32 ? c.bid : c.bid - 64; c.G = c.G - 64;
+          unsigned char* ws = WSP();
           ph_swa_sample(c, (const bf16_t*)(ws + WS_U), INP(3) + (size_t)l * SB * 16384, INP(4) + (size_t)l * SB * 16384, INP(16) + (size_t)l * 16, (bf16_t*)(ws + WS_BR) + (size_t)MPAD * BW); }
         { Ctx c = fresh(c0); c.bid = c.bid < 32 ? c.bid : c.bid - 64; c.G = c.G - 64; unsigned char* ws = WSP();
           ph_memattn_sample(c, 64, (const bf16_t*)(ws + WS_U), INP(5) + (size_t)l * SB * MEMT * 1024, INP(6) + (size_t)l * SB * MEMT * 1024, (bf16_t*)(ws + WS_BR) + (size_t)3 * MPAD * BW); }
         { Ctx c = fresh(c0); c.bid = c.bid < 32 ? c.bid : c.bid - 64; c.G = c.G - 64; unsigned char* ws = WSP();
           ph_copy_outs(c, (const bf16_t*)(ws + WS_U), INP(3) + (size_t)l * SB * 16384, INP(4) + (size_t)l * SB * 16384, OUTP(), l); }
-          if (l + 1 < NL) { Ctx c = fresh(c0); const int sd = c.bid < 32 ? c.bid : c.bid - 64; c.G = 2 * (c.G - 64) + 96;
-            c.bid = 2 * sd; WPREP_LAYER(c, l + 1); c.bid = 2 * sd + 1; WPREP_LAYER(c, l + 1); }
-        } else if (l + 1 < NL && c0.G > 96) { Ctx c = fresh(c0); const int nside2 = 2 * (c.G - 64); c.G = nside2 + 96;
-          if (c0.bid < 64) { c.bid = nside2 + 2 * (c0.bid - 32); WPREP_LAYER(c, l + 1); c.bid = nside2 + 2 * (c0.bid - 32) + 1; WPREP_LAYER(c, l + 1); }
-          else { c.bid = nside2 + 64 + (c0.bid - 64); WPREP_LAYER(c, l + 1); }
         }
+        if (l + 1 < NL) { const Ctx c = fresh(c0); unsigned char* ws = WSP(); const int L = l + 1;
+          ph_wprep_dyn(c, (unsigned*)(ws + WS_CTL + 16384) + 64 * L,
+                       INP(10) + (size_t)L * DM * NIN, INP(29) + (size_t)L * 4 * BW * DM, INP(30) + (size_t)L * DM * DM, INP(33) + (size_t)L * DM * 2 * DFF, INP(34) + (size_t)L * DFF * DM,
+                       (bf16_t*)(ws + WS_WIN) + (size_t)L * NINP * DM, (bf16_t*)(ws + WS_WBR) + (size_t)L * 4 * DM * BW, (bf16_t*)(ws + WS_WOUT) + (size_t)L * DM * DM,
+                       (bf16_t*)(ws + WS_WGU) + (size_t)L * 2 * DFF * DM, (bf16_t*)(ws + WS_WDN) + (size_t)L * DM * DFF); }
         xcd_barrier(bar);
         { const Ctx c = fresh(c0); unsigned char* ws = WSP(); ph_rwkv_fin(c, (const float*)(ws + WS_RW), INP(26) + (size_t)l * BW, INP(27) + (size_t)l * BW, (const bf16_t*)(ws + WS_RAW) + (size_t)MPAD * BW, (bf16_t*)(ws + WS_BR) + (size_t)2 * MPAD * BW); }
         { const Ctx c = fresh(c0); unsigned char* ws = WSP(); ph_gla_fin(c, (const bf16_t*)(ws + WS_U), INP(14) + (size_t)l * BW, INP(15) + (size_t)l * BW, (const bf16_t*)(ws + WS_RAW), (bf16_t*)(ws + WS_BR)); }
@@ -1693,7 +1811,7 @@
         grid = cus;
     }
     if (grid < 0) return;
-    (void)hipMemsetAsync((unsigned char*)d_ws + WS_CTL, 0, XCD_BAR_WORDS * sizeof(unsigned), stream);
+    (void)hipMemsetAsync((unsigned char*)d_ws + WS_CTL, 0, 16384 + 1024, stream);
     Args a; memset(&a, 0, sizeof a);
     for (int i = 0; i < 37; ++i) a.in[i] = (const float*)d_in[i];
     a.out = (float*)d_out; a.ws = (unsigned char*)d_ws;
```

After: 7.522 ms. No clear change (-1.8%).
